# Optimization experiments

Measured on AMD Instinct MI355X. Metric: run time of the kernel, lower is better.

## Reference

```python
"""One inference step (1 trunk layer) of a hybrid causal decoder with two parallel token mixers.

Layer: x -> RMSNorm -> ONE combined input projection whose columns are partitioned into
  [retention q | retention k | retention v | retention SiLU gate |
   dilated-attn q | dilated-attn k | dilated-attn v | dilated-attn SiLU gate |
   merge gate A | merge gate B]
  branch A: multi-scale retention (RetNet, chunkwise recurrent, rotary on q/k, per-head GroupNorm),
            times SiLU gate, projected to D_MODEL
  branch B: LongNet-style dilated sliding-window attention, 3 head groups with (window, dilation)
            (128,1), (512,4), (2048,16); keys gathered by stride; QK-RMSNorm; T5 relative-position
            bias (32 log buckets, table shared by all layers); per head slot the 3 group outputs are
            combined with weights proportional to their softmax denominators; times SiLU gate,
            projected to D_MODEL
  merge: sigmoid(gate_A) * A + sigmoid(gate_B) * B, one output projection, residual add.

Inputs:
  x_prompt (BATCH, SEQ, D_MODEL)              positions 0..SEQ-1
  x_sample (DEC_BATCH, DEC_SEQ, D_MODEL)      positions PAST_LEN..PAST_LEN+DEC_SEQ-1
  cache_kv_w128  (DEPTH, DEC_BATCH, min(128, PAST_LEN), 2, 8, 64)   last rows of k/v for group (128,1)
  cache_kv_w512  (DEPTH, DEC_BATCH, min(512, PAST_LEN), 2, 8, 64)   group (512,4)
  cache_kv_w2048 (DEPTH, DEC_BATCH, min(2048, PAST_LEN), 2, 8, 64)  group (2048,16)
  state_retention (DEPTH, DEC_BATCH, 4, 128, 256)                   retention recurrent state
  weights (per-layer ones with a leading DEPTH axis; rel_bias shared).
Outputs (tuple):
  y_prompt (BATCH, SEQ, D_MODEL), y_sample (DEC_BATCH, DEC_SEQ, D_MODEL),
  ret_state_prompt (DEPTH, BATCH, 4, 128, 256), ret_state_sample (DEPTH, DEC_BATCH, 4, 128, 256),
  kv_w128_prompt (DEPTH, BATCH, min(128,SEQ), 2, 8, 64), kv_w512_prompt (DEPTH, BATCH, min(512,SEQ), 2, 8, 64),
  kv_w2048_prompt (DEPTH, BATCH, min(2048,SEQ), 2, 8, 64),
  kv_w128_sample, kv_w512_sample, kv_w2048_sample: each (DEPTH, DEC_BATCH, DEC_SEQ, 2, 8, 64) new rows.
"""
import math
import jax, jax.numpy as jnp
from jax import lax

D_MODEL = 1024
BATCH = 2
SEQ = 8192
DEPTH = 1
DEC_BATCH = 32
DEC_SEQ = 4
PAST_LEN = 16384

RET_HEADS = 4
RET_DK = 128
RET_DV = 256
RET_CHUNK = 128
ROPE_BASE = 10000.0
ATT_GROUPS = ((128, 1), (512, 4), (2048, 16))
N_GROUPS = 3
ATT_HEADS = 8
ATT_DH = 64
Q_BLOCK = 128
REL_BUCKETS = 32
REL_MAX_DIST = 2048
EPS = 1e-6

RET_QK_W = RET_HEADS * RET_DK
RET_V_W = RET_HEADS * RET_DV
ATT_W = N_GROUPS * ATT_HEADS * ATT_DH
ATT_OUT_W = ATT_HEADS * ATT_DH
IN_SPLITS = (RET_QK_W, RET_QK_W, RET_V_W, RET_V_W, ATT_W, ATT_W, ATT_W, ATT_OUT_W, D_MODEL, D_MODEL)
IN_W = 2 * RET_QK_W + 2 * RET_V_W + 3 * ATT_W + ATT_OUT_W + 2 * D_MODEL


def rms_norm(x, g):
    x32 = x.astype(jnp.float32)
    y = x32 * lax.rsqrt(jnp.mean(x32 * x32, axis=-1, keepdims=True) + EPS)
    return (y * g.astype(jnp.float32)).astype(x.dtype)


def head_rms(x, g):
    x32 = x.astype(jnp.float32)
    y = x32 * lax.rsqrt(jnp.mean(x32 * x32, axis=-1, keepdims=True) + EPS)
    return (y * g.astype(jnp.float32)).astype(x.dtype)


def head_group_norm(o, g):
    mu = jnp.mean(o, axis=-1, keepdims=True)
    var = jnp.mean(jnp.square(o - mu), axis=-1, keepdims=True)
    return (o - mu) * lax.rsqrt(var + EPS) * g.astype(jnp.float32).reshape(RET_HEADS, RET_DV)


def split_cols(p):
    out, s = [], 0
    for w in IN_SPLITS:
        out.append(p[..., s:s + w])
        s += w
    return out


def rotary(x, pos):
    half = x.shape[-1] // 2
    inv = ROPE_BASE ** (-jnp.arange(half, dtype=jnp.float32) / half)
    ang = pos[:, None] * inv[None, :]
    cos = jnp.cos(ang)[None, :, None, :]
    sin = jnp.sin(ang)[None, :, None, :]
    x32 = x.astype(jnp.float32)
    x1, x2 = x32[..., :half], x32[..., half:]
    return jnp.concatenate([x1 * cos - x2 * sin, x1 * sin + x2 * cos], axis=-1).astype(x.dtype)


def retention_scan(q, k, v, state0):
    B, T, H, _ = q.shape
    C = RET_CHUNK if T % RET_CHUNK == 0 else T
    n = T // C
    log_g = jnp.log1p(-(2.0 ** (-5.0 - jnp.arange(H, dtype=jnp.float32))))
    i = jnp.arange(C, dtype=jnp.float32)
    diff = i[:, None] - i[None, :]
    decay = jnp.where(diff[None] >= 0, jnp.exp(jnp.maximum(diff, 0.0)[None] * log_g[:, None, None]), 0.0)
    q_decay = jnp.exp((i + 1.0)[:, None] * log_g[None, :])
    k_decay = jnp.exp((C - 1.0 - i)[:, None] * log_g[None, :])
    chunk_decay = jnp.exp(C * log_g)

    def step(S, qkv):
        qc, kc, vc = qkv
        scores = jnp.einsum('bqhd,bkhd->bhqk', qc, kc) * decay[None]
        o = (jnp.einsum('bhqk,bkhe->bqhe', scores, vc)
             + jnp.einsum('bqhd,bhde->bqhe', qc, S) * q_decay[None, :, :, None])
        S = S * chunk_decay[None, :, None, None] + jnp.einsum('bkhd,bkhe->bhde', kc * k_decay[None, :, :, None], vc)
        return S, o

    xs = tuple(a.astype(jnp.float32).reshape(B, n, C, H, a.shape[-1]).transpose(1, 0, 2, 3, 4) for a in (q, k, v))
    S, o = lax.scan(step, state0.astype(jnp.float32), xs)
    o = o.transpose(1, 0, 2, 3, 4).reshape(B, T, H, RET_DV)
    return o, S


def t5_bucket(dist):
    max_exact = REL_BUCKETS // 2
    d = jnp.maximum(dist.astype(jnp.float32), 1.0)
    large = max_exact + (jnp.log(d / max_exact) / math.log(REL_MAX_DIST / max_exact)
                         * (REL_BUCKETS - max_exact)).astype(jnp.int32)
    large = jnp.minimum(large, REL_BUCKETS - 1)
    return jnp.where(dist < max_exact, dist, large)


def group_bias(rel_bias, g, win, dil):
    dist = dil * jnp.arange(win // dil + 1, dtype=jnp.int32)
    b = rel_bias[t5_bucket(dist)][:, g * ATT_HEADS:(g + 1) * ATT_HEADS]
    return b.astype(jnp.float32).T


def dilated_group(q, kv_ext, start, dil, bias):
    tq = q.shape[1]
    M = bias.shape[1]
    idx = start + jnp.arange(tq)[:, None] - dil * jnp.arange(M)[None, :]
    valid = idx >= 0
    kv = jnp.take(kv_ext, jnp.maximum(idx, 0), axis=1)
    logits = jnp.einsum('bqhd,bqmhd->bhqm', q, kv[:, :, :, 0]).astype(jnp.float32) + bias[None, :, None, :]
    logits = jnp.where(valid[None, None], logits, -jnp.inf)
    lse = jax.nn.logsumexp(logits, axis=-1)
    p = jnp.exp(logits - lse[..., None]).astype(kv.dtype)
    o = jnp.einsum('bhqm,bqmhd->bqhd', p, kv[:, :, :, 1])
    return o, lse.transpose(0, 2, 1)


def dilated_attention(q, kv_exts, buf_lens, rel_bias):
    B, T = q.shape[:2]
    biases = [group_bias(rel_bias, g, w, d) for g, (w, d) in enumerate(ATT_GROUPS)]

    def attend(q_blk, t0):
        outs, lses = [], []
        for g, (win, dil) in enumerate(ATT_GROUPS):
            o, lse = dilated_group(q_blk[:, :, g], kv_exts[g], buf_lens[g] + t0, dil, biases[g])
            outs.append(o)
            lses.append(lse)
        w = jax.nn.softmax(jnp.stack(lses, axis=2), axis=2)
        o = jnp.einsum('bqgh,bqghd->bqhd', w, jnp.stack(outs, axis=2).astype(jnp.float32))
        return o.astype(q_blk.dtype)

    if T > Q_BLOCK and T % Q_BLOCK == 0:
        nb = T // Q_BLOCK
        qb = q.reshape(B, nb, Q_BLOCK, N_GROUPS, ATT_HEADS, ATT_DH).transpose(1, 0, 2, 3, 4, 5)
        out = lax.map(lambda a: attend(a[0], a[1]), (qb, jnp.arange(nb, dtype=jnp.int32) * Q_BLOCK))
        return out.transpose(1, 0, 2, 3, 4).reshape(B, T, ATT_HEADS, ATT_DH)
    return attend(q, 0)


def mixer_layer(x, pos0, ret_state0, kv_bufs, rel_bias, w_norm, w_in, q_norm, k_norm,
                ret_norm, w_proj_ret, w_proj_att, w_out):
    B, T, _ = x.shape
    h = rms_norm(x, w_norm)
    rq, rk, rv, rg, aq, ak, av, ag, ga, gb = split_cols(h @ w_in)
    pos = pos0 + jnp.arange(T, dtype=jnp.float32)
    rq = rotary(rq.reshape(B, T, RET_HEADS, RET_DK), pos)
    rk = rotary(rk.reshape(B, T, RET_HEADS, RET_DK), pos) * (RET_DK ** -0.5)
    rv = rv.reshape(B, T, RET_HEADS, RET_DV)
    ret_o, ret_state = retention_scan(rq, rk, rv, ret_state0)
    ret_o = head_group_norm(ret_o, ret_norm).reshape(B, T, RET_V_W).astype(x.dtype)
    o_a = (jax.nn.silu(rg) * ret_o) @ w_proj_ret
    aq = head_rms(aq.reshape(B, T, N_GROUPS, ATT_HEADS, ATT_DH), q_norm) * (ATT_DH ** -0.5)
    ak = head_rms(ak.reshape(B, T, N_GROUPS, ATT_HEADS, ATT_DH), k_norm)
    av = av.reshape(B, T, N_GROUPS, ATT_HEADS, ATT_DH)
    kv_new = jnp.stack([ak, av], axis=3)
    kv_exts, buf_lens, kv_rows = [], [], []
    for g, (win, dil) in enumerate(ATT_GROUPS):
        new_g = kv_new[:, :, g]
        if kv_bufs is None:
            kv_exts.append(new_g)
            buf_lens.append(0)
            kv_rows.append(new_g[:, T - min(win, T):])
        else:
            buf = kv_bufs[g].astype(new_g.dtype)
            kv_exts.append(jnp.concatenate([buf, new_g], axis=1))
            buf_lens.append(buf.shape[1])
            kv_rows.append(new_g)
    att_o = dilated_attention(aq, kv_exts, buf_lens, rel_bias).reshape(B, T, ATT_OUT_W)
    o_b = (jax.nn.silu(ag) * att_o) @ w_proj_att
    merged = jax.nn.sigmoid(ga) * o_a + jax.nn.sigmoid(gb) * o_b
    return x + merged @ w_out, ret_state, kv_rows


def setup_inputs(seed: int = 0) -> dict:
    key = jax.random.key(seed)
    ks = jax.random.split(key, 16)
    f32 = jnp.float32
    nrm = lambda k, s: jax.random.normal(k, s, f32)
    caches = [nrm(ks[2 + g], (DEPTH, DEC_BATCH, min(w, PAST_LEN), 2, ATT_HEADS, ATT_DH))
              for g, (w, d) in enumerate(ATT_GROUPS)]
    return {
        'x_prompt': nrm(ks[0], (BATCH, SEQ, D_MODEL)),
        'x_sample': nrm(ks[1], (DEC_BATCH, DEC_SEQ, D_MODEL)),
        'cache_kv_w128': caches[0],
        'cache_kv_w512': caches[1],
        'cache_kv_w2048': caches[2],
        'state_retention': 0.5 * nrm(ks[5], (DEPTH, DEC_BATCH, RET_HEADS, RET_DK, RET_DV)),
        'w_norm': 1.0 + 0.02 * nrm(ks[6], (DEPTH, D_MODEL)),
        'w_in': nrm(ks[7], (DEPTH, D_MODEL, IN_W)) * D_MODEL ** -0.5,
        'q_norm': 1.0 + 0.02 * nrm(ks[8], (DEPTH, ATT_DH)),
        'k_norm': 1.0 + 0.02 * nrm(ks[9], (DEPTH, ATT_DH)),
        'rel_bias': 0.5 * nrm(ks[10], (REL_BUCKETS, N_GROUPS * ATT_HEADS)),
        'ret_norm': 1.0 + 0.02 * nrm(ks[11], (DEPTH, RET_V_W)),
        'w_proj_ret': nrm(ks[12], (DEPTH, RET_V_W, D_MODEL)) * RET_V_W ** -0.5,
        'w_proj_att': nrm(ks[13], (DEPTH, ATT_OUT_W, D_MODEL)) * ATT_OUT_W ** -0.5,
        'w_out': nrm(ks[14], (DEPTH, D_MODEL, D_MODEL)) * D_MODEL ** -0.5,
    }


def reference(x_prompt, x_sample, cache_kv_w128, cache_kv_w512, cache_kv_w2048, state_retention,
              w_norm, w_in, q_norm, k_norm, rel_bias, ret_norm, w_proj_ret, w_proj_att, w_out):
    y_p, y_s = x_prompt, x_sample
    rs_p, rs_s = [], []
    kvp = [[], [], []]
    kvs = [[], [], []]
    for l in range(DEPTH):
        lw = (w_norm[l], w_in[l], q_norm[l], k_norm[l], ret_norm[l], w_proj_ret[l], w_proj_att[l], w_out[l])
        zero_state = jnp.zeros((x_prompt.shape[0], RET_HEADS, RET_DK, RET_DV), jnp.float32)
        y_p, st_p, rows_p = mixer_layer(y_p, 0, zero_state, None, rel_bias, *lw)
        bufs = (cache_kv_w128[l], cache_kv_w512[l], cache_kv_w2048[l])
        y_s, st_s, rows_s = mixer_layer(y_s, PAST_LEN, state_retention[l], bufs, rel_bias, *lw)
        rs_p.append(st_p)
        rs_s.append(st_s)
        for g in range(N_GROUPS):
            kvp[g].append(rows_p[g])
            kvs[g].append(rows_s[g])
    ret_state_prompt = jnp.stack(rs_p)
    ret_state_sample = jnp.stack(rs_s)
    kv_w128_prompt = jnp.stack(kvp[0])
    kv_w512_prompt = jnp.stack(kvp[1])
    kv_w2048_prompt = jnp.stack(kvp[2])
    kv_w128_sample = jnp.stack(kvs[0])
    kv_w512_sample = jnp.stack(kvs[1])
    kv_w2048_sample = jnp.stack(kvs[2])
    return (y_p, y_s, ret_state_prompt, ret_state_sample, kv_w128_prompt, kv_w512_prompt, kv_w2048_prompt, kv_w128_sample, kv_w512_sample, kv_w2048_sample)
```

## Files before the change

### kernel.hip

```cpp
#include <hip/hip_runtime.h>
#include <cstdio>
#include <cstdint>
#include <cmath>
constexpr int NWAVES = 8;
constexpr int DM = 1024, NB = 2, TP = 8192, MP = NB * TP;
constexpr int SB = 32, ST = 4, MS = SB * ST;
constexpr int MR = MP + MS, MPAD = 16640;
constexpr int INW = 10240;
constexpr int C_RQ = 0, C_RK = 512, C_RV = 1024, C_RG = 2048, C_AQ = 3072, C_AK = 4608, C_AV = 6144, C_AG = 7680, C_GA = 8192, C_GB = 9216;
constexpr int GATE_OFF = C_GA * 2;
constexpr int NCH = TP / 128;
constexpr float EPSF = 1e-6f;
constexpr size_t O_YP = 0, O_YS = O_YP + (size_t)MP * DM, O_RSP = O_YS + (size_t)MS * DM, O_RSS = O_RSP + (size_t)NB * 4 * 128 * 256,
                 O_KVP0 = O_RSS + (size_t)SB * 4 * 128 * 256, O_KVP1 = O_KVP0 + (size_t)NB * 128 * 1024, O_KVP2 = O_KVP1 + (size_t)NB * 512 * 1024,
                 O_KVS0 = O_KVP2 + (size_t)NB * 2048 * 1024, O_KVS1 = O_KVS0 + (size_t)MS * 1024, O_KVS2 = O_KVS1 + (size_t)MS * 1024, O_END = O_KVS2 + (size_t)MS * 1024;
constexpr size_t MiB = 1u << 20;
constexpr size_t WS_CTL = 0, CTL_ZERO_BYTES = 131072;
constexpr size_t WS_TB = 1 * MiB;
constexpr int TB_STRIDE = 136, TB_C = 4000;
constexpr int TBL_STRIDE = 176, TBG_OFF = 8192;
constexpr size_t WS_ROPE = 2 * MiB;
constexpr size_t WS_WIN = 8 * MiB, WS_WPR = 28 * MiB, WS_WPA = 30 * MiB, WS_WOUT = 31 * MiB;
constexpr size_t WS_XB = 34 * MiB;
constexpr size_t WS_P = 68 * MiB;
constexpr size_t WS_KV = 394 * MiB;
constexpr size_t WS_SC = 458 * MiB;
constexpr size_t WS_GA = 490 * MiB;
constexpr size_t WS_GB = 523 * MiB;
constexpr size_t WS_MG = 540 * MiB;
constexpr size_t WS_OG = 573 * MiB;
constexpr size_t WS_L = 669 * MiB;
constexpr size_t WS_OGS = 671 * MiB;
constexpr size_t WS_LS = WS_OGS + 768 * 1024;
constexpr size_t WS_APL = 672 * MiB;
constexpr size_t WS_END = 820 * MiB;
constexpr int CW_TMO = 0, CW_CODE = 1, CW_BAR = 4096;
constexpr int LDS_BYTES = 147456;
constexpr int LDSCTL_OFF = 146944, MISC_OFF = LDSCTL_OFF + 320;
constexpr int RING_OFF = 0;
constexpr int GAINS_OFF = 146432;

__host__ __device__ __forceinline__ int apl_row(int r, int lg) { return (r < MP) ? ((r & ~(TP - 1)) | ((r & ((1 << lg) - 1)) << (13 - lg)) | ((r & (TP - 1)) >> lg)) : r; }
#define GAS __attribute__((address_space(1)))
#define LAS __attribute__((address_space(3)))
typedef unsigned short bf16;
typedef unsigned v4u __attribute__((ext_vector_type(4)));
typedef unsigned v2u __attribute__((ext_vector_type(2)));
typedef float f32x4 __attribute__((ext_vector_type(4)));
typedef float f32x2 __attribute__((ext_vector_type(2)));
typedef short bf16x8 __attribute__((ext_vector_type(8)));
typedef short s16x4 __attribute__((ext_vector_type(4)));
typedef GAS unsigned gu32;
#define RLX_AGENT __ATOMIC_RELAXED, __HIP_MEMORY_SCOPE_AGENT
#define LDS_WAIT() asm volatile("s_waitcnt lgkmcnt(0)" ::: "memory")
#define VM_WAIT() asm volatile("s_waitcnt vmcnt(0)" ::: "memory")
__device__ __forceinline__ unsigned f2bf(float f) { unsigned u = __builtin_bit_cast(unsigned, f); return (u + 0x7fffu + ((u >> 16) & 1u)) >> 16; }
typedef __bf16 bf16x2_t __attribute__((ext_vector_type(2)));
__device__ __forceinline__ unsigned pk2(float lo, float hi) { f32x2 v = {lo, hi}; bf16x2_t b = __builtin_convertvector(v, bf16x2_t); return __builtin_bit_cast(unsigned, b); }
__device__ __forceinline__ float bf2f(unsigned short h) { return __uint_as_float((unsigned)h << 16); }
__device__ __forceinline__ float bflo(unsigned w) { return __uint_as_float(w << 16); }
__device__ __forceinline__ float bfhi(unsigned w) { return __uint_as_float(w & 0xffff0000u); }
__device__ __forceinline__ float fexp2(float x) { return __builtin_amdgcn_exp2f(x); }
__device__ __forceinline__ float frcp(float x) { return __builtin_amdgcn_rcpf(x); }
__device__ __forceinline__ float frsq(float x) { return __builtin_amdgcn_rsqf(x); }
__device__ __forceinline__ float silu_f(float x) { return x * frcp(1.0f + fexp2(-1.4426950408889634f * x)); }
#define MFMA16(a, b, c) __builtin_amdgcn_mfma_f32_16x16x32_bf16((a), (b), (c), 0, 0, 0)
typedef short v4i16_t __attribute__((ext_vector_type(4)));
__device__ __forceinline__ s16x4 vtr(const LAS unsigned char* p) { return __builtin_bit_cast(s16x4, __builtin_amdgcn_ds_read_tr16_b64_v4i16((LAS v4i16_t*)p)); }
__device__ __forceinline__ bf16x8 cat8(s16x4 a, s16x4 b) { return (bf16x8){a[0], a[1], a[2], a[3], b[0], b[1], b[2], b[3]}; }
__device__ __forceinline__ bf16x8 pack8(float a0, float a1, float a2, float a3, float a4, float a5, float a6, float a7) {
    v4u w; w.x = pk2(a0, a1); w.y = pk2(a2, a3); w.z = pk2(a4, a5); w.w = pk2(a6, a7); return __builtin_bit_cast(bf16x8, w); }
__device__ __forceinline__ float wave_sum(float v) {
#pragma unroll
    for (int o = 1; o < 64; o <<= 1) v += __shfl_xor(v, o);
    return v;
}
namespace pg8 {
#define PG8_LAS __attribute__((address_space(3)))
typedef unsigned short bf16_t;
typedef short bf16x8 __attribute__((ext_vector_type(8)));
typedef float f32x4 __attribute__((ext_vector_type(4)));
typedef unsigned u32x4 __attribute__((ext_vector_type(4)));
typedef unsigned u32x2 __attribute__((ext_vector_type(2)));
constexpr int BM = 256, BK = 64, HALF = 128, HTB = HALF * BK * 2  , STAGE_BYTES = 8 * HTB, NXCD = 8, WGM = 8;

__host__ __device__ __forceinline__ int lds_byte(int r, int c) { const int st = (r >> 4) * 2 + (c >> 5), rr = r & 15, cc = c & 31, ob = rr * 64 + cc * 2; return st * 1024 + (ob ^ (((ob >> 9) & 1) << 5)); }
__host__ __device__ __forceinline__ void stage_rc(int b, int& R, int& C) { const int st = b / 1024, sb = b % 1024, swz = sb ^ (((sb >> 9) & 1) << 5); R = (st >> 1) * 16 + swz / 64; C = (st & 1) * 32 + (swz % 64) / 2; }
__host__ __device__ __forceinline__ int perm32(int rho) { const int n = rho >> 4, i = rho & 15; return 8 * (i >> 2) + 4 * n + (i & 3); }

struct Unit { int pm, pn; };
struct Gemm { const bf16_t* A; const bf16_t* Bt; int M, N, K; };

struct StaticOrder {
    int nM, nN, nwg, G, c, rot;
    __host__ __device__ __forceinline__ void init(int M, int N, int G_, int c_, int rot_ = 0) { nM = M / BM; nN = N / BM; nwg = nM * nN; G = G_; c = c_; rot = rot_; }
    __host__ __device__ __forceinline__ bool next(int i, Unit& u) const {
        const long L = (long)i * G + c; if (L >= nwg) return false;
        int wgid = (int)L; { const int q = nwg / NXCD, r = nwg % NXCD, xcd = wgid % NXCD, off = wgid / NXCD; wgid = (xcd < r ? xcd * (q + 1) : r * (q + 1) + (xcd - r) * q) + off; }
        const int nig = WGM * nN, gid = wgid / nig, fm = gid * WGM, gsz = (nM - fm) < WGM ? (nM - fm) : WGM;
        u.pm = fm + ((wgid % nig) % gsz); const int j = (wgid % nig) / gsz;
        if (rot >= 0) { u.pn = j + rot; if (u.pn >= nN) u.pn -= nN; }
        else u.pn = (j < 8) ? 32 + j : (j < 32) ? j : j - 32;
        return true;
    }
    __device__ __forceinline__ void a_ready(const Unit&) const {}
    __device__ __forceinline__ void done(const Unit&) const {}
};
struct RangeOrder {
    StaticOrder S; int i0, n;
    __host__ __device__ __forceinline__ bool next(int i, Unit& u) const { return i < n && S.next(i0 + i, u); }
    __device__ __forceinline__ void a_ready(const Unit&) const {}
    __device__ __forceinline__ void done(const Unit&) const {}
};

__device__ __forceinline__ unsigned cvt_pk_bf16(float lo, float hi) { unsigned r; asm volatile("v_cvt_pk_bf16_f32 %0, %1, %2" : "=v"(r) : "v"(lo), "v"(hi)); return r; }
typedef float f32x2 __attribute__((ext_vector_type(2)));
template <class Epi, class Sched, bool ALIGN_EPI = false, bool SP2 = false, bool PRE = false, bool LAUNDER = false>
__device__ __forceinline__ void gemm_phase(PG8_LAS unsigned char* lds, const Gemm g, const Sched& S, const Epi& E, f32x4 (*acc0)[2][4][2] = nullptr) {
    int tid_ = threadIdx.x; if constexpr (LAUNDER) asm volatile("" : "+v"(tid_));
    const int tid = tid_, wid = __builtin_amdgcn_readfirstlane(tid >> 6), lane = tid & 63, wr = wid >> 2, wc = wid & 3, fr = lane & 15, fq = lane >> 4;
    const int K = g.K, nt = K / BK;
    unsigned voffA[2], voffB[2];
#pragma unroll
    for (int i = 0; i < 2; ++i) { int R, C; stage_rc(tid * 16 + i * 8192, R, C); const int Rb = Epi::PERM ? ((R & ~31) + perm32(R & 31)) : R;
        voffA[i] = (unsigned)(R * K + C) * 2u; voffB[i] = (unsigned)(Rb * K + C) * 2u; }
    const size_t kstep = (size_t)(BK * 2);
    const size_t hstep = (size_t)HALF * K * 2;
    const size_t tstep = 2 * hstep;
    const unsigned ldsw = (unsigned)wid * 1024u;
    const int aoff = lds_byte(wr * 64 + fr, fq * 8), boff = lds_byte(wc * 32 + fr, fq * 8);
#define PG8_SA(b, h) (((b) * 2 + (h)) * HTB)
#define PG8_SB(b, h) ((4 + (b) * 2 + (h)) * HTB)
#define PG8_STAGE(bufoff, gbase, voff) do { _Pragma("unroll") for (int _i = 0; _i < 2; ++_i) \
        __builtin_amdgcn_global_load_lds((const unsigned*)((const char*)(gbase) + (voff)[_i]), (PG8_LAS unsigned*)(lds + (bufoff) + ldsw + _i * 8192), 16, 0, 0); } while (0)
#define PG8_LDA(dst, b, h) do { _Pragma("unroll") for (int m = 0; m < 4; ++m) _Pragma("unroll") for (int k = 0; k < 2; ++k) dst[m][k] = *(const PG8_LAS bf16x8*)(lds + PG8_SA(b, h) + aoff + m * 2048 + k * 1024); } while (0)
#define PG8_LDB(dst, b, h) do { _Pragma("unroll") for (int n = 0; n < 2; ++n) _Pragma("unroll") for (int k = 0; k < 2; ++k) dst[n][k] = *(const PG8_LAS bf16x8*)(lds + PG8_SB(b, h) + boff + n * 2048 + k * 1024); } while (0)
#define PG8_MMA(ai, bj, At, Bt) do { __builtin_amdgcn_s_setprio(1); _Pragma("unroll") for (int m = 0; m < 4; ++m) _Pragma("unroll") for (int n = 0; n < 2; ++n) _Pragma("unroll") for (int k = 0; k < 2; ++k) \
        acc[ai][bj][m][n] = __builtin_amdgcn_mfma_f32_16x16x32_bf16(Bt[n][k], At[m][k], acc[ai][bj][m][n], 0, 0, 0); __builtin_amdgcn_s_setprio(0); } while (0)
#define PG8_WAIT_V(n) asm volatile("s_waitcnt vmcnt(" #n ")" ::: "memory")
#define PG8_WAIT_L(n) asm volatile("s_waitcnt lgkmcnt(" #n ")" ::: "memory")
#define PG8_BAR __builtin_amdgcn_s_barrier()
#define PG8_SCHED __builtin_amdgcn_sched_barrier(0)
    Unit cur, nxt; int ui = 0;
    if (!S.next(0, cur)) return;
    f32x4 acc[2][2][4][2];
    if constexpr (PRE) {
#pragma unroll
        for (int a = 0; a < 2; ++a)
#pragma unroll
            for (int b = 0; b < 2; ++b)
#pragma unroll
                for (int m = 0; m < 4; ++m)
#pragma unroll
                    for (int n = 0; n < 2; ++n) acc[a][b][m][n] = acc0[a][b][m][n];
    } else if constexpr (Epi::HAS_INIT) E.init(acc, cur, wr, wc, fr, fq);
    else {
#pragma unroll
    for (int a = 0; a < 2; ++a)
#pragma unroll
        for (int b = 0; b < 2; ++b)
#pragma unroll
            for (int m = 0; m < 4; ++m)
#pragma unroll
                for (int n = 0; n < 2; ++n) acc[a][b][m][n] = (f32x4){0.f, 0.f, 0.f, 0.f};
    }
    bf16x8 At[4][2], B0[2][2], B1[2][2];
    const char* cA = (const char*)g.A + (size_t)cur.pm * tstep; const char* cB = (const char*)g.Bt + (size_t)cur.pn * tstep;
    S.a_ready(cur);
    if constexpr (SP2) {
        PG8_STAGE(PG8_SB(0, 0), cB, voffB); PG8_STAGE(PG8_SB(0, 1), cB + hstep, voffB); PG8_STAGE(PG8_SA(0, 0), cA, voffA); PG8_STAGE(PG8_SA(0, 1), cA + hstep, voffA);
        if (wr == 1) PG8_BAR;
        PG8_WAIT_V(2); PG8_BAR;
        PG8_STAGE(PG8_SB(1, 0), cB + kstep, voffB); PG8_STAGE(PG8_SA(1, 0), cA + kstep, voffA); PG8_STAGE(PG8_SB(1, 1), cB + hstep + kstep, voffB);
        PG8_WAIT_V(6); PG8_BAR;
    } else {
        PG8_STAGE(PG8_SB(0, 0), cB, voffB); PG8_STAGE(PG8_SA(0, 0), cA, voffA); PG8_STAGE(PG8_SB(0, 1), cB + hstep, voffB); PG8_STAGE(PG8_SA(0, 1), cA + hstep, voffA);
        if (wr == 1) PG8_BAR;
        PG8_WAIT_V(4); PG8_BAR;
        PG8_STAGE(PG8_SB(1, 0), cB + kstep, voffB); PG8_STAGE(PG8_SA(1, 0), cA + kstep, voffA); PG8_STAGE(PG8_SB(1, 1), cB + hstep + kstep, voffB);
        PG8_WAIT_V(6); PG8_BAR;
    }
    for (;;) {
        const bool has_next = S.next(ui + 1, nxt);
        const char* nA = has_next ? (const char*)g.A + (size_t)nxt.pm * tstep : cA; const char* nB = has_next ? (const char*)g.Bt + (size_t)nxt.pn * tstep : cB;
        for (int t = 0; t < nt; t += 2) {
            if constexpr (Epi::MIDK > 0) { if (t == Epi::MIDK) { int z_ = 0; asm volatile("" : "+v"(z_)); E.mid(acc, cur, wr, wc, fr + z_, fq, -1); } }
            const bool last = (t == nt - 2);
            const char* a1 = cA + (size_t)(t + 1) * kstep;
            const char* a2 = last ? nA : cA + (size_t)(t + 2) * kstep; const char* b2 = last ? nB : cB + (size_t)(t + 2) * kstep;
            const char* a3 = a2 + kstep; const char* b3 = b2 + kstep;
            if (last && has_next) S.a_ready(nxt);
            if constexpr (SP2) {
            PG8_LDB(B0, 0, 0); PG8_LDB(B1, 0, 1); PG8_SCHED; PG8_LDA(At, 0, 0); PG8_STAGE(PG8_SA(1, 1), a1 + hstep, voffA);
            PG8_WAIT_V(8); PG8_WAIT_L(0); PG8_BAR; PG8_MMA(0, 0, At, B0); PG8_MMA(0, 1, At, B1); PG8_BAR; PG8_SCHED;
            PG8_LDA(At, 0, 1); PG8_STAGE(PG8_SB(0, 0), b2, voffB); PG8_STAGE(PG8_SB(0, 1), b2 + hstep, voffB); PG8_STAGE(PG8_SA(0, 0), a2, voffA);
            PG8_WAIT_V(8); PG8_WAIT_L(0); PG8_BAR; PG8_MMA(1, 0, At, B0); PG8_MMA(1, 1, At, B1); PG8_BAR; PG8_SCHED;
            PG8_LDB(B0, 1, 0); PG8_LDB(B1, 1, 1); PG8_SCHED; PG8_LDA(At, 1, 0); PG8_STAGE(PG8_SA(0, 1), a2 + hstep, voffA);
            PG8_WAIT_V(8); PG8_WAIT_L(0); PG8_BAR; PG8_MMA(0, 0, At, B0); PG8_MMA(0, 1, At, B1); PG8_BAR; PG8_SCHED;
            PG8_LDA(At, 1, 1); PG8_STAGE(PG8_SB(1, 0), b3, voffB); PG8_STAGE(PG8_SB(1, 1), b3 + hstep, voffB); PG8_STAGE(PG8_SA(1, 0), a3, voffA);
            PG8_WAIT_V(8); PG8_WAIT_L(0); PG8_BAR; PG8_MMA(1, 0, At, B0); PG8_MMA(1, 1, At, B1); PG8_BAR; PG8_SCHED;
            } else {
            PG8_LDB(B0, 0, 0); PG8_SCHED; PG8_LDA(At, 0, 0); PG8_STAGE(PG8_SA(1, 1), a1 + hstep, voffA);
            PG8_WAIT_L(8); PG8_BAR; PG8_WAIT_L(0); PG8_MMA(0, 0, At, B0); PG8_BAR; PG8_SCHED;
            PG8_LDB(B1, 0, 1); PG8_STAGE(PG8_SB(0, 0), b2, voffB);
            PG8_BAR; PG8_WAIT_L(0); PG8_MMA(0, 1, At, B1); PG8_BAR;
            PG8_LDA(At, 0, 1); PG8_STAGE(PG8_SA(0, 0), a2, voffA);
            PG8_BAR; PG8_WAIT_L(0); PG8_MMA(1, 0, At, B0); PG8_BAR; PG8_SCHED;
            PG8_STAGE(PG8_SB(0, 1), b2 + hstep, voffB);
            PG8_WAIT_V(6); PG8_BAR; PG8_MMA(1, 1, At, B1); PG8_BAR;
            PG8_LDB(B0, 1, 0); PG8_SCHED; PG8_LDA(At, 1, 0); PG8_STAGE(PG8_SA(0, 1), a2 + hstep, voffA);
            PG8_WAIT_L(8); PG8_BAR; PG8_WAIT_L(0); PG8_MMA(0, 0, At, B0); PG8_BAR; PG8_SCHED;
            PG8_LDB(B1, 1, 1); PG8_STAGE(PG8_SB(1, 0), b3, voffB);
            PG8_BAR; PG8_WAIT_L(0); PG8_MMA(0, 1, At, B1); PG8_BAR;
            PG8_LDA(At, 1, 1); PG8_STAGE(PG8_SA(1, 0), a3, voffA);
            PG8_BAR; PG8_WAIT_L(0); PG8_MMA(1, 0, At, B0); PG8_BAR; PG8_SCHED;
            PG8_STAGE(PG8_SB(1, 1), b3 + hstep, voffB);
            PG8_WAIT_V(6); PG8_BAR; PG8_MMA(1, 1, At, B1); PG8_BAR;
            }
        }
        if constexpr (ALIGN_EPI) { if (wr == 0) PG8_BAR; }
        if constexpr (!Epi::AFTER_DRAIN) { E(acc, cur, wr, wc, fr, fq); S.done(cur); }
        if (!has_next) break;
        if constexpr (Epi::HAS_INIT) E.init(acc, nxt, wr, wc, fr, fq);
        else {
#pragma unroll
        for (int a = 0; a < 2; ++a)
#pragma unroll
            for (int b = 0; b < 2; ++b)
#pragma unroll
                for (int m = 0; m < 4; ++m)
#pragma unroll
                    for (int n = 0; n < 2; ++n) acc[a][b][m][n] = (f32x4){0.f, 0.f, 0.f, 0.f};
        }
        cur = nxt; cA = nA; cB = nB; ++ui;
        if constexpr (ALIGN_EPI) { if (wr == 1) PG8_BAR; }
    }
    PG8_WAIT_V(0);
    if constexpr (!ALIGN_EPI) { if (wr == 0) PG8_BAR; }
    PG8_BAR;
    if constexpr (Epi::AFTER_DRAIN) { E.fused(acc, cur, wr, wc, fr, fq, lds, wid, lane); S.done(cur); }
#undef PG8_SA
#undef PG8_SB
#undef PG8_STAGE
#undef PG8_LDA
#undef PG8_LDB
#undef PG8_MMA
#undef PG8_WAIT_V
#undef PG8_WAIT_L
#undef PG8_BAR
#undef PG8_SCHED
}
}
namespace pg8 {
__device__ __forceinline__ float bfu(unsigned short h) { return __uint_as_float((unsigned)h << 16); }
__device__ __forceinline__ void st16_wt(void* p, u32x4 v) { asm volatile("global_store_dwordx4 %0, %1, off sc1\n\ts_nop 1" :: "v"(p), "v"(v) : "memory"); }
__device__ __forceinline__ float sigm(float x) { return __builtin_amdgcn_rcpf(1.0f + __builtin_amdgcn_exp2f(-1.4426950408889634f * x)); }
struct EpiPlain {
    static constexpr bool PERM = true, AFTER_DRAIN = false; static constexpr int MIDK = 0; static constexpr bool HAS_INIT = false;
    bf16_t* O; int ldc; int nrow;
    __device__ __forceinline__ void operator()(const f32x4 (&acc)[2][2][4][2], const Unit& u, int wr, int wc, int fr, int fq) const { run(acc, u, wr, wc, fr, fq, -1); }
    __device__ __forceinline__ void run(const f32x4 (&acc)[2][2][4][2], const Unit& u, int wr, int wc, int fr, int fq, int msel) const {
        const int row0 = u.pm * BM + wr * 64 + fr, col0 = u.pn * BM + wc * 32 + 8 * fq;
#pragma unroll
        for (int ai = 0; ai < 2; ++ai) { if (u.pm * BM + ai * HALF >= nrow) continue;
#pragma unroll
            for (int m = 0; m < 4; ++m) { if (msel >= 0 && m != msel) continue; bf16_t* rowp = O + (size_t)(row0 + ai * HALF + m * 16) * ldc + col0;
#pragma unroll
                for (int bj = 0; bj < 2; ++bj) { const f32x4 v0 = acc[ai][bj][m][0], v1 = acc[ai][bj][m][1];
                    u32x4 w; w.x = cvt_pk_bf16(v0[0], v0[1]); w.y = cvt_pk_bf16(v0[2], v0[3]); w.z = cvt_pk_bf16(v1[0], v1[1]); w.w = cvt_pk_bf16(v1[2], v1[3]);
                    *(u32x4*)(rowp + bj * HALF) = w; } } }
    }
};
template <bool ADD> struct EpiGate {
    static constexpr bool PERM = true, AFTER_DRAIN = false; static constexpr int MIDK = 0; static constexpr bool HAS_INIT = false;
    bf16_t* O; int ldc; const bf16_t* G; int ldg; int nrow;
    __device__ __forceinline__ void operator()(const f32x4 (&acc)[2][2][4][2], const Unit& u, int wr, int wc, int fr, int fq) const { run(acc, u, wr, wc, fr, fq, -1); }
    __device__ __forceinline__ void run(const f32x4 (&acc)[2][2][4][2], const Unit& u, int wr, int wc, int fr, int fq, int msel) const {
        const int row0 = u.pm * BM + wr * 64 + fr, col0 = u.pn * BM + wc * 32 + 8 * fq;
#pragma unroll
        for (int ai = 0; ai < 2; ++ai) { if (u.pm * BM + ai * HALF >= nrow) continue;
#pragma unroll
            for (int m = 0; m < 4; ++m) { if (msel >= 0 && m != msel) continue; const size_t r = (size_t)(row0 + ai * HALF + m * 16); bf16_t* rowp = O + r * ldc + col0; const bf16_t* gp = G + r * ldg + col0;
#pragma unroll
                for (int bj = 0; bj < 2; ++bj) { const f32x4 v0 = acc[ai][bj][m][0], v1 = acc[ai][bj][m][1];
                    const u32x4 gw = *(const u32x4*)(gp + bj * HALF);
                    float o[8];
                    o[0] = v0[0] * sigm(bfu(gw.x & 0xffff)); o[1] = v0[1] * sigm(bfu(gw.x >> 16)); o[2] = v0[2] * sigm(bfu(gw.y & 0xffff)); o[3] = v0[3] * sigm(bfu(gw.y >> 16));
                    o[4] = v1[0] * sigm(bfu(gw.z & 0xffff)); o[5] = v1[1] * sigm(bfu(gw.z >> 16)); o[6] = v1[2] * sigm(bfu(gw.w & 0xffff)); o[7] = v1[3] * sigm(bfu(gw.w >> 16));
                    if (ADD) { const u32x4 pw = *(const u32x4*)(rowp + bj * HALF);
                        o[0] += bfu(pw.x & 0xffff); o[1] += bfu(pw.x >> 16); o[2] += bfu(pw.y & 0xffff); o[3] += bfu(pw.y >> 16);
                        o[4] += bfu(pw.z & 0xffff); o[5] += bfu(pw.z >> 16); o[6] += bfu(pw.w & 0xffff); o[7] += bfu(pw.w >> 16); }
                    u32x4 w; w.x = cvt_pk_bf16(o[0], o[1]); w.y = cvt_pk_bf16(o[2], o[3]); w.z = cvt_pk_bf16(o[4], o[5]); w.w = cvt_pk_bf16(o[6], o[7]);
                    *(u32x4*)(rowp + bj * HALF) = w; } } }
    }
};
struct EpiPlainFull {
    static constexpr bool PERM = true, AFTER_DRAIN = false; static constexpr int MIDK = 0; static constexpr bool HAS_INIT = false;
    bf16_t* O; int ldc;
    __device__ __forceinline__ void operator()(const f32x4 (&acc)[2][2][4][2], const Unit& u, int wr, int wc, int fr, int fq) const {
        const int row0 = u.pm * BM + wr * 64 + fr, col0 = u.pn * BM + wc * 64 + 8 * fq;
#pragma unroll
        for (int ai = 0; ai < 2; ++ai)
#pragma unroll
            for (int m = 0; m < 4; ++m) { bf16_t* rowp = O + (size_t)(row0 + ai * HALF + m * 16) * ldc + col0;
#pragma unroll
                for (int bj = 0; bj < 2; ++bj) { const f32x4 v0 = acc[ai][bj][m][0], v1 = acc[ai][bj][m][1];
                    u32x4 w; w.x = cvt_pk_bf16(v0[0], v0[1]); w.y = cvt_pk_bf16(v0[2], v0[3]); w.z = cvt_pk_bf16(v1[0], v1[1]); w.w = cvt_pk_bf16(v1[2], v1[3]);
                    *(u32x4*)(rowp + bj * 32) = w; } }
    }
};
struct EpiPlainLine {
    static constexpr bool PERM = true, AFTER_DRAIN = false; static constexpr int MIDK = 0; static constexpr bool HAS_INIT = false;
    bf16_t* O; int ldc;
    __device__ __forceinline__ void operator()(const f32x4 (&acc)[2][2][4][2], const Unit& u, int wr, int wc, int fr, int fq) const {
        int z_ = 0; asm volatile("" : "+v"(z_));
        const int row0 = u.pm * BM + wr * 64 + 2 * (fr >> 1) + z_, col0 = u.pn * BM + wc * 64 + 32 * (fr & 1) + 8 * fq;
#pragma unroll
        for (int ai = 0; ai < 2; ++ai)
#pragma unroll
            for (int m = 0; m < 4; ++m)
#pragma unroll
                for (int bj = 0; bj < 2; ++bj) { const f32x4 v0 = acc[ai][bj][m][0], v1 = acc[ai][bj][m][1];
                    u32x4 w; w.x = cvt_pk_bf16(v0[0], v0[1]); w.y = cvt_pk_bf16(v0[2], v0[3]); w.z = cvt_pk_bf16(v1[0], v1[1]); w.w = cvt_pk_bf16(v1[2], v1[3]);
                    *(u32x4*)(O + (size_t)(row0 + ai * HALF + m * 16 + bj) * ldc + col0) = w; }
    }
};
struct EpiNull {
    static constexpr bool PERM = true, AFTER_DRAIN = false; static constexpr int MIDK = 0; static constexpr bool HAS_INIT = false;
    __device__ __forceinline__ void operator()(const f32x4 (&acc)[2][2][4][2], const Unit& u, int wr, int wc, int fr, int fq) const {
#pragma unroll
        for (int ai = 0; ai < 2; ++ai)
#pragma unroll
            for (int bj = 0; bj < 2; ++bj)
#pragma unroll
                for (int m = 0; m < 4; ++m)
#pragma unroll
                    for (int n = 0; n < 2; ++n) asm volatile("" :: "v"(acc[ai][bj][m][n]));
    }
};
struct EpiScratch {
    static constexpr bool PERM = true, AFTER_DRAIN = false; static constexpr int MIDK = 0; static constexpr bool HAS_INIT = false;
    bf16_t* S;
    __device__ __forceinline__ void operator()(const f32x4 (&acc)[2][2][4][2], const Unit& u, int wr, int wc, int fr, int fq) const {
        const int row0 = wr * 64 + fr, col0 = wc * 32 + 8 * fq;
#pragma unroll
        for (int ai = 0; ai < 2; ++ai)
#pragma unroll
            for (int m = 0; m < 4; ++m) { bf16_t* rowp = S + (size_t)(row0 + ai * HALF + m * 16) * 256 + col0;
#pragma unroll
                for (int bj = 0; bj < 2; ++bj) { const f32x4 v0 = acc[ai][bj][m][0], v1 = acc[ai][bj][m][1];
                    u32x4 w; w.x = cvt_pk_bf16(v0[0], v0[1]); w.y = cvt_pk_bf16(v0[2], v0[3]); w.z = cvt_pk_bf16(v1[0], v1[1]); w.w = cvt_pk_bf16(v1[2], v1[3]);
                    *(u32x4*)(rowp + bj * HALF) = w; } }
    }
};
struct EpiMerge {
    static constexpr bool PERM = true, AFTER_DRAIN = false; static constexpr int MIDK_ = 16;
    static constexpr int MIDK = MIDK_; static constexpr bool HAS_INIT = false;
    bf16_t* O; int ldc; const unsigned char* G; size_t ldg; int nrow;
    __device__ __forceinline__ void mid(f32x4 (&acc)[2][2][4][2], const Unit& u, int wr, int wc, int fr, int fq, int msel_) const {
        const int msel = msel_ < 0 ? -1 : (msel_ & 15), bsel = msel_ < 0 ? -1 : ((msel_ >> 4) - 1);
        const int row0 = u.pm * BM + wr * 64 + fr, col0 = u.pn * BM + wc * 32 + 8 * fq;
#pragma unroll
        for (int ai = 0; ai < 2; ++ai) { if (u.pm * BM + ai * HALF >= nrow) continue;
            u32x2 ga_[4][2], gb_[4][2];
#pragma unroll
            for (int m = 0; m < 4; ++m) { if (msel >= 0 && m != msel) continue; const size_t r = (size_t)(row0 + ai * HALF + m * 16);
#pragma unroll
                for (int bj = 0; bj < 2; ++bj) { if (bsel >= 0 && bj != bsel) continue; ga_[m][bj] = *(const u32x2*)(G + r * ldg + col0 + bj * HALF); gb_[m][bj] = *(const u32x2*)(G + r * ldg + 1024 + col0 + bj * HALF); } }
#pragma unroll
            for (int m = 0; m < 4; ++m) { if (msel >= 0 && m != msel) continue;
#pragma unroll
                for (int bj = 0; bj < 2; ++bj) { if (bsel >= 0 && bj != bsel) continue; const unsigned aw[2] = {ga_[m][bj].x, ga_[m][bj].y}, bw[2] = {gb_[m][bj].x, gb_[m][bj].y};
#pragma unroll
                    for (int n = 0; n < 2; ++n)
#pragma unroll
                        for (int q = 0; q < 4; ++q) acc[ai][bj][m][n][q] *= (float)((aw[n] >> (8 * q)) & 0xffu) * __builtin_amdgcn_rcpf((float)((bw[n] >> (8 * q)) & 0xffu)); } } }
    }
    __device__ __forceinline__ void operator()(const f32x4 (&acc)[2][2][4][2], const Unit& u, int wr, int wc, int fr, int fq) const { run(acc, u, wr, wc, fr, fq, -1); }
    __device__ __forceinline__ void run(const f32x4 (&acc)[2][2][4][2], const Unit& u, int wr, int wc, int fr, int fq, int msel_) const {
        const int msel = msel_ < 0 ? -1 : (msel_ & 15), bsel = msel_ < 0 ? -1 : ((msel_ >> 4) - 1);
        const int row0 = u.pm * BM + wr * 64 + fr, col0 = u.pn * BM + wc * 32 + 8 * fq;
#pragma unroll
        for (int ai = 0; ai < 2; ++ai) { if (u.pm * BM + ai * HALF >= nrow) continue;
            u32x2 gb_[4][2];
#pragma unroll
            for (int m = 0; m < 4; ++m) { if (msel >= 0 && m != msel) continue; const size_t r = (size_t)(row0 + ai * HALF + m * 16);
#pragma unroll
                for (int bj = 0; bj < 2; ++bj) { if (bsel >= 0 && bj != bsel) continue; gb_[m][bj] = *(const u32x2*)(G + r * ldg + 1024 + col0 + bj * HALF); } }
#pragma unroll
            for (int m = 0; m < 4; ++m) { if (msel >= 0 && m != msel) continue; const size_t r = (size_t)(row0 + ai * HALF + m * 16); bf16_t* rowp = O + r * ldc + col0;
#pragma unroll
                for (int bj = 0; bj < 2; ++bj) { if (bsel >= 0 && bj != bsel) continue; const unsigned bw[2] = {gb_[m][bj].x, gb_[m][bj].y}; float o[8];
#pragma unroll
                    for (int n = 0; n < 2; ++n)
#pragma unroll
                        for (int q = 0; q < 4; ++q) o[4 * n + q] = acc[ai][bj][m][n][q] * ((float)((bw[n] >> (8 * q)) & 0xffu) * (1.0f / 255.0f));
                    u32x4 w; w.x = cvt_pk_bf16(o[0], o[1]); w.y = cvt_pk_bf16(o[2], o[3]); w.z = cvt_pk_bf16(o[4], o[5]); w.w = cvt_pk_bf16(o[6], o[7]);
                    *(u32x4*)(rowp + bj * HALF) = w; } } }
    }
};
struct EpiResidual {
    static constexpr bool PERM = false, AFTER_DRAIN = false; static constexpr int MIDK = 0; static constexpr bool HAS_INIT = true;
    const float* xa; const float* xb; float* out; int ldc, nrow_a, nrow;
    __device__ __forceinline__ void init(f32x4 (&acc)[2][2][4][2], const Unit& u, int wr, int wc, int fr, int fq) const {
        const int row0 = u.pm * BM + wr * 64 + fr, col0 = u.pn * BM + wc * 32 + 4 * fq;
#pragma unroll
        for (int ai = 0; ai < 2; ++ai)
#pragma unroll
            for (int m = 0; m < 4; ++m) { const int r = row0 + ai * HALF + m * 16; const float* xp = xa + (size_t)r * ldc;
#pragma unroll
                for (int bj = 0; bj < 2; ++bj)
#pragma unroll
                    for (int n = 0; n < 2; ++n) acc[ai][bj][m][n] = __builtin_nontemporal_load((const f32x4*)(xp + col0 + bj * HALF + n * 16)); }
    }
    __device__ __forceinline__ void operator()(const f32x4 (&acc)[2][2][4][2], const Unit& u, int wr, int wc, int fr, int fq) const { run(acc, u, wr, wc, fr, fq, -1); }
    __device__ __forceinline__ void run(const f32x4 (&acc)[2][2][4][2], const Unit& u, int wr, int wc, int fr, int fq, int msel_) const {
        const int msel = msel_ < 0 ? -1 : (msel_ & 15), bsel = msel_ < 0 ? -1 : ((msel_ >> 4) - 1);
        const int row0 = u.pm * BM + wr * 64 + fr, col0 = u.pn * BM + wc * 32 + 4 * fq;
#pragma unroll
        for (int ai = 0; ai < 2; ++ai)
#pragma unroll
            for (int m = 0; m < 4; ++m) { if (msel >= 0 && m != msel) continue; const int r = row0 + ai * HALF + m * 16;
                if (r < nrow) { const float* xp = (r < nrow_a) ? xa + (size_t)r * ldc : xb + (size_t)(r - nrow_a) * ldc; float* op = out + (size_t)r * ldc;
#pragma unroll
                    for (int bj = 0; bj < 2; ++bj) { if (bsel >= 0 && bj != bsel) continue;
#pragma unroll
                        for (int n = 0; n < 2; ++n) { const int c = col0 + bj * HALF + n * 16; f32x4 v = acc[ai][bj][m][n]; if (msel >= 0) v += *(const f32x4*)(xp + c); __builtin_nontemporal_store(v, (f32x4*)(op + c)); } } } }
    }
};
struct EpiInProj {
    static constexpr bool PERM = true, AFTER_DRAIN = false; static constexpr int MIDK = 0; static constexpr bool HAS_INIT = false;
    bf16_t* P; float* out; const f32x4* rope; bf16_t* APL;
    __device__ __forceinline__ void operator()(const f32x4 (&acc)[2][2][4][2], const Unit& u, int wr, int wc, int fr, int fq) const { run(acc, u, wr, wc, fr, fq, -1); }
    __device__ __forceinline__ void run(const f32x4 (&acc)[2][2][4][2], const Unit& u, int wr, int wc, int fr, int fq, int msel) const {
        const int pn = u.pn, rowbase = u.pm * BM + wr * 64 + fr;
        if (pn < 4) {
            const bool isk = pn >= 2; const float sc = isk ? 0.08838834764831845f : 1.0f;
            const int jb = (32 * wc + 8 * fq) & 63, hd = (pn & 1) * 2 + (wc >> 1);
            const int colbase = (isk ? C_RK : C_RQ) + hd * 128 + jb;
#pragma unroll
            for (int ai = 0; ai < 2; ++ai) { if (u.pm * BM + ai * HALF >= MR) continue;
#pragma unroll
              for (int mp = 0; mp < 2; ++mp) {
                f32x4 t1[2][4], t2[2][4];
#pragma unroll
                for (int mm = 0; mm < 2; ++mm) { const int m = 2 * mp + mm; if (msel >= 0 && m != msel) continue; const int r = rowbase + ai * HALF + m * 16;
                    const int pos = (r < MP) ? (r & (TP - 1)) : (16384 + ((r - MP) & 3));
                    const f32x4* c1 = rope + (size_t)(pos >> 7) * 32 + (jb >> 1); const f32x4* c2 = rope + (size_t)(129 + (pos & 127)) * 32 + (jb >> 1);
#pragma unroll
                    for (int q = 0; q < 4; ++q) { t1[mm][q] = c1[q]; t2[mm][q] = c2[q]; } }
#pragma unroll
                for (int mm = 0; mm < 2; ++mm) { const int m = 2 * mp + mm; if (msel >= 0 && m != msel) continue; const int r = rowbase + ai * HALF + m * 16;
                    float o1[8], o2[8];
#pragma unroll
                    for (int n = 0; n < 2; ++n) { const f32x4 a = acc[ai][0][m][n] * sc, b = acc[ai][1][m][n] * sc;
#pragma unroll
                        for (int hp = 0; hp < 2; ++hp) { const f32x4 u1 = t1[mm][2 * n + hp], u2 = t2[mm][2 * n + hp];
                            const float ca = u1[0] * u2[0] - u1[1] * u2[1], sa = u1[1] * u2[0] + u1[0] * u2[1], cb = u1[2] * u2[2] - u1[3] * u2[3], sb = u1[3] * u2[2] + u1[2] * u2[3];
                            o1[4 * n + 2 * hp] = a[2 * hp] * ca - b[2 * hp] * sa; o2[4 * n + 2 * hp] = a[2 * hp] * sa + b[2 * hp] * ca;
                            o1[4 * n + 2 * hp + 1] = a[2 * hp + 1] * cb - b[2 * hp + 1] * sb; o2[4 * n + 2 * hp + 1] = a[2 * hp + 1] * sb + b[2 * hp + 1] * cb; } }
                    bf16_t* dp = P + (size_t)r * INW + colbase;
                    u32x4 w1, w2; w1.x = cvt_pk_bf16(o1[0], o1[1]); w1.y = cvt_pk_bf16(o1[2], o1[3]); w1.z = cvt_pk_bf16(o1[4], o1[5]); w1.w = cvt_pk_bf16(o1[6], o1[7]);
                    w2.x = cvt_pk_bf16(o2[0], o2[1]); w2.y = cvt_pk_bf16(o2[2], o2[3]); w2.z = cvt_pk_bf16(o2[4], o2[5]); w2.w = cvt_pk_bf16(o2[6], o2[7]);
                    *(u32x4*)dp = w1; *(u32x4*)(dp + 64) = w2; } } }
        } else if (pn >= 12 && pn < 24) {
            const bool isk = pn >= 18; const int hd = (isk ? pn - 18 : pn - 12) * 4 + wc, g = hd >> 3, h = hd & 7;
            int zg_ = 0; asm volatile("" : "+v"(zg_));
            const PG8_LAS float* gp = (const PG8_LAS float*)(size_t)(GAINS_OFF + zg_) + (isk ? 64 : 0) + 8 * fq;
            f32x4 gn[2][2];
#pragma unroll
            for (int bj = 0; bj < 2; ++bj)
#pragma unroll
                for (int n = 0; n < 2; ++n) gn[bj][n] = *(const PG8_LAS f32x4*)(gp + bj * 32 + 4 * n);
            const int win = (g == 0) ? 128 : (g == 1 ? 512 : 2048);
            const size_t okp = (g == 0) ? O_KVP0 : (g == 1 ? O_KVP1 : O_KVP2), oks = (g == 0) ? O_KVS0 : (g == 1 ? O_KVS1 : O_KVS2);
#pragma unroll
            for (int ai = 0; ai < 2; ++ai) { if (u.pm * BM + ai * HALF >= MR) continue;
#pragma unroll
                for (int m = 0; m < 4; ++m) { if (msel >= 0 && m != msel) continue; const int r = rowbase + ai * HALF + m * 16;
                    float ss = 0.f;
#pragma unroll
                    for (int bj = 0; bj < 2; ++bj)
#pragma unroll
                        for (int n = 0; n < 2; ++n) { const f32x4 x = acc[ai][bj][m][n]; ss += (x[0] * x[0] + x[1] * x[1]) + (x[2] * x[2] + x[3] * x[3]); }
                    ss += __shfl_xor(ss, 16); ss += __shfl_xor(ss, 32);
                    const float rs = __builtin_amdgcn_rsqf(ss * (1.0f / 64.0f) + EPSF);
                    bf16_t* dp = APL + ((size_t)((isk ? 24 : 0) + hd) * MPAD + apl_row(r, 2 * g)) * 64 + 8 * fq;
                    float* kvp = nullptr;
                    if (isk) { if (r < MP) { const int b = r >> 13, t = r & (TP - 1); if (t >= TP - win) kvp = out + okp + ((size_t)(b * win + (t - (TP - win))) * 2) * 512 + h * 64 + 8 * fq; }
                               else { kvp = out + oks + ((size_t)(r - MP) * 2) * 512 + h * 64 + 8 * fq; } }
#pragma unroll
                    for (int bj = 0; bj < 2; ++bj) { const f32x4 y0 = acc[ai][bj][m][0] * rs * gn[bj][0], y1 = acc[ai][bj][m][1] * rs * gn[bj][1];
                        u32x4 w; w.x = cvt_pk_bf16(y0[0], y0[1]); w.y = cvt_pk_bf16(y0[2], y0[3]); w.z = cvt_pk_bf16(y1[0], y1[1]); w.w = cvt_pk_bf16(y1[2], y1[3]);
                        *(u32x4*)(dp + bj * 32) = w;
                        if (kvp) { *(f32x4*)(kvp + bj * 32) = y0; *(f32x4*)(kvp + bj * 32 + 4) = y1; } } } }
        } else if (pn >= 32) {
            const int gc0 = (pn - 32) * BM + wc * 64 + 8 * fq;
#pragma unroll
            for (int ai = 0; ai < 2; ++ai) { if (u.pm * BM + ai * HALF >= MR) continue;
#pragma unroll
                for (int m = 0; m < 4; ++m) { if (msel >= 0 && m != msel) continue; const int r = rowbase + ai * HALF + m * 16; unsigned char* rowp = (unsigned char*)(P + (size_t)r * INW) + GATE_OFF + gc0;
#pragma unroll
                    for (int bj = 0; bj < 2; ++bj) { unsigned w[2];
#pragma unroll
                        for (int n = 0; n < 2; ++n) { const f32x4 v = acc[ai][bj][m][n]; unsigned q[4];
#pragma unroll
                            for (int e = 0; e < 4; ++e) { const float s = sigm(v[e]) * 255.0f + 0.5f; unsigned t = (unsigned)s; q[e] = t < 1u ? 1u : t; }
                            w[n] = q[0] | (q[1] << 8) | (q[2] << 16) | (q[3] << 24); }
                        u32x2 ww; ww.x = w[0]; ww.y = w[1]; *(u32x2*)(rowp + bj * 32) = ww; } } }
        } else {
            const bool isv = (pn >= 24 && pn < 30), issilu = (pn >= 8 && pn < 12) || pn == 30 || pn == 31;
            const int col0 = pn * BM + wc * 64 + 8 * fq;
#pragma unroll
            for (int ai = 0; ai < 2; ++ai) { if (u.pm * BM + ai * HALF >= MR) continue;
#pragma unroll
                for (int m = 0; m < 4; ++m) { if (msel >= 0 && m != msel) continue; const int r = rowbase + ai * HALF + m * 16;
                    bf16_t* rowp = isv ? APL + ((size_t)(48 + (pn - 24) * 4 + wc) * MPAD + apl_row(r, 2 * (((pn - 24) * 4 + wc) >> 3))) * 64 + 8 * fq : P + (size_t)r * INW + col0;
#pragma unroll
                    for (int bj = 0; bj < 2; ++bj) { f32x4 v0 = acc[ai][bj][m][0], v1 = acc[ai][bj][m][1];
                        if (issilu) {
#pragma unroll
                            for (int q = 0; q < 4; ++q) { v0[q] *= sigm(v0[q]); v1[q] *= sigm(v1[q]); } }
                        u32x4 w; w.x = cvt_pk_bf16(v0[0], v0[1]); w.y = cvt_pk_bf16(v0[2], v0[3]); w.z = cvt_pk_bf16(v1[0], v1[1]); w.w = cvt_pk_bf16(v1[2], v1[3]);
                        *(u32x4*)(rowp + bj * 32) = w;
                        if (isv) { const int hd = (pn - 24) * 4 + wc, g = hd >> 3, h = hd & 7, d0 = 32 * bj + 8 * fq;
                            const int win = (g == 0) ? 128 : (g == 1 ? 512 : 2048);
                            float* kvp = nullptr;
                            if (r < MP) { const int b = r >> 13, t = r & (TP - 1); if (t >= TP - win) kvp = out + ((g == 0) ? O_KVP0 : (g == 1 ? O_KVP1 : O_KVP2)) + ((size_t)(b * win + (t - (TP - win))) * 2 + 1) * 512 + h * 64 + d0; }
                            else kvp = out + ((g == 0) ? O_KVS0 : (g == 1 ? O_KVS1 : O_KVS2)) + ((size_t)(r - MP) * 2 + 1) * 512 + h * 64 + d0;
                            if (kvp) { *(f32x4*)kvp = v0; *(f32x4*)(kvp + 4) = v1; } } } } }
        }
    }
};
__host__ __device__ __forceinline__ int inproj_rowmap(int col) {
    if (col < 1024) { const int tile = col >> 8, hdl = (col >> 7) & 1, half = (col >> 6) & 1, j = col & 63; return tile * 256 + half * 128 + hdl * 64 + j; }
    if (col >= C_AQ && col < C_AV) { const int off = col & 255, base = col - off, head = off >> 6, d = off & 63; return base + (d >> 5) * 128 + head * 32 + (d & 31); }
    { const int off = col & 255, base = col - off, wc = off >> 6, bj = (off >> 5) & 1, x = off & 31; return base + bj * 128 + wc * 32 + x; }
}
template <int K, bool PERM>
__device__ __forceinline__ void g128_accum(PG8_LAS unsigned char* lds, const bf16_t* A, int lda, const bf16_t* Bt, int ldb, int pn, int wc, f32x4 (&c)[2][2]) {
    const int tid = threadIdx.x, wid = __builtin_amdgcn_readfirstlane(tid >> 6), lane = tid & 63, wr = wid >> 2, ms = wid & 3, fr = lane & 15, fq = lane >> 4;
    constexpr int RS = K * 2 + 16, CPR = K / 8, NIT = 64 * CPR / 512;
    u32x4 st[NIT];
#pragma unroll
    for (int it = 0; it < NIT; ++it) { const int id = tid + 512 * it, lrow = id / CPR, ch = id % CPR, bj = lrow >> 5, n = (lrow >> 4) & 1, i = lrow & 15;
        const int brow = pn * BM + bj * HALF + wc * 32 + (PERM ? (8 * (i >> 2) + 4 * n + (i & 3)) : (16 * n + i));
        st[it] = *(const u32x4*)(Bt + (size_t)brow * ldb + ch * 8); }
    const bf16_t* ap = A + (size_t)(wr * 64 + ms * 16 + fr) * lda + 8 * fq;
    constexpr int NS = K / 32;
    bf16x8 af[NS];
#pragma unroll
    for (int s = 0; s < NS; ++s) af[s] = *(const bf16x8*)(ap + 32 * s);
#pragma unroll
    for (int it = 0; it < NIT; ++it) { const int id = tid + 512 * it, lrow = id / CPR, ch = id % CPR; *(PG8_LAS u32x4*)(lds + lrow * RS + ch * 16) = st[it]; }
    __syncthreads();
    const PG8_LAS unsigned char* bl = lds + fr * RS + 16 * fq;
#pragma unroll
    for (int s = 0; s < NS; ++s) {
#pragma unroll
        for (int bj = 0; bj < 2; ++bj)
#pragma unroll
            for (int n = 0; n < 2; ++n) { const bf16x8 bf = *(const PG8_LAS bf16x8*)(bl + (bj * 32 + n * 16) * RS + (32 * s) * 2); c[bj][n] = __builtin_amdgcn_mfma_f32_16x16x32_bf16(bf, af[s], c[bj][n], 0, 0, 0); }
    }
    __syncthreads();
}
#define G128_FILL(acc, c) do { _Pragma("unroll") for (int a_ = 0; a_ < 2; ++a_) _Pragma("unroll") for (int b_ = 0; b_ < 2; ++b_) _Pragma("unroll") for (int m_ = 0; m_ < 4; ++m_) _Pragma("unroll") for (int n_ = 0; n_ < 2; ++n_) \
        acc[a_][b_][m_][n_] = (a_ == 0) ? c[b_][n_] : (f32x4){0.f, 0.f, 0.f, 0.f}; } while (0)
template <int K, class Epi>
__device__ __forceinline__ void gemm128_direct(PG8_LAS unsigned char* lds, const bf16_t* A, const bf16_t* Bt, int pm, int unit, const Epi& E) {
    const int tid = threadIdx.x, wid = __builtin_amdgcn_readfirstlane(tid >> 6), lane = tid & 63, wr = wid >> 2, ms = wid & 3, fr = lane & 15, fq = lane >> 4;
    const int pn = unit >> 2, wc = unit & 3;
    f32x4 c[2][2];
#pragma unroll
    for (int b = 0; b < 2; ++b)
#pragma unroll
        for (int n = 0; n < 2; ++n) c[b][n] = (f32x4){0.f, 0.f, 0.f, 0.f};
    g128_accum<K, Epi::PERM>(lds, A, K, Bt, K, pn, wc, c);
    f32x4 acc[2][2][4][2]; G128_FILL(acc, c);
    E.run(acc, Unit{pm, pn}, wr, wc, fr, fq, ms);
}
__device__ __forceinline__ void gemm128_merge(PG8_LAS unsigned char* lds, const bf16_t* A, const bf16_t* Bt, int pm, int unit, const EpiMerge& E) {
    const int tid = threadIdx.x, wid = __builtin_amdgcn_readfirstlane(tid >> 6), lane = tid & 63, wr = wid >> 2, ms = wid & 3, fr = lane & 15, fq = lane >> 4;
    const int pn = unit >> 2, wc = unit & 3;
    f32x4 c[2][2];
#pragma unroll
    for (int b = 0; b < 2; ++b)
#pragma unroll
        for (int n = 0; n < 2; ++n) c[b][n] = (f32x4){0.f, 0.f, 0.f, 0.f};
    g128_accum<1024, true>(lds, A, 1536, Bt, 1536, pn, wc, c);
    { f32x4 acc[2][2][4][2]; G128_FILL(acc, c); E.mid(acc, Unit{pm, pn}, wr, wc, fr, fq, ms);
#pragma unroll
      for (int b = 0; b < 2; ++b)
#pragma unroll
          for (int n = 0; n < 2; ++n) { c[b][n] = (ms == 0) ? acc[0][b][0][n] : (ms == 1) ? acc[0][b][1][n] : (ms == 2) ? acc[0][b][2][n] : acc[0][b][3][n]; } }
    g128_accum<512, true>(lds, A + 1024, 1536, Bt + 1024, 1536, pn, wc, c);
    f32x4 acc[2][2][4][2]; G128_FILL(acc, c);
    E.run(acc, Unit{pm, pn}, wr, wc, fr, fq, ms);
}
template <int K, int KH, class Epi>
__device__ __forceinline__ void gemm128_half(PG8_LAS unsigned char* lds, const bf16_t* A, int lda, const bf16_t* Bt, int ldb, int pm, int unit, const Epi& E) {
    const int tid = threadIdx.x, wid = __builtin_amdgcn_readfirstlane(tid >> 6), lane = tid & 63, wr = wid >> 2, ms = wid & 3, fr = lane & 15, fq = lane >> 4;
    const int pn = unit >> 3, wc = (unit >> 1) & 3, bj = unit & 1;
    constexpr int RS = K * 2 + 16, CPR = K / 8, NIT = 32 * CPR / 512, NS = K / 32;
    u32x4 st[NIT];
#pragma unroll
    for (int it = 0; it < NIT; ++it) { const int id = tid + 512 * it, lrow = id / CPR, ch = id % CPR, n = lrow >> 4, i = lrow & 15;
        const int brow = pn * BM + bj * HALF + wc * 32 + (Epi::PERM ? (8 * (i >> 2) + 4 * n + (i & 3)) : (16 * n + i));
        st[it] = *(const u32x4*)(Bt + (size_t)brow * ldb + ch * 8); }
    const bf16_t* ap = A + (size_t)(wr * 64 + ms * 16 + fr) * lda + 8 * fq;
    bf16x8 af[16];
#pragma unroll
    for (int s = 0; s < 16; ++s) af[s] = *(const bf16x8*)(ap + 32 * s);
#pragma unroll
    for (int it = 0; it < NIT; ++it) { const int id = tid + 512 * it, lrow = id / CPR, ch = id % CPR; *(PG8_LAS u32x4*)(lds + lrow * RS + ch * 16) = st[it]; }
    __syncthreads();
    f32x4 c[2] = {(f32x4){0.f, 0.f, 0.f, 0.f}, (f32x4){0.f, 0.f, 0.f, 0.f}};
    const PG8_LAS unsigned char* bl = lds + fr * RS + 16 * fq;
    const int mcode = ms | ((1 + bj) << 4);
#pragma unroll
    for (int h2 = 0; h2 < NS / 16; ++h2) {
        bf16x8 an[16];
        if (h2 + 1 < NS / 16) {
#pragma unroll
            for (int s = 0; s < 16; ++s) an[s] = *(const bf16x8*)(ap + 512 * (h2 + 1) + 32 * s);
        }
#pragma unroll
        for (int s = 0; s < 16; ++s) {
            if (KH > 0 && 16 * h2 + s == KH / 32) { f32x4 acc[2][2][4][2];
#pragma unroll
                for (int a_ = 0; a_ < 2; ++a_)
#pragma unroll
                    for (int b_ = 0; b_ < 2; ++b_)
#pragma unroll
                        for (int m_ = 0; m_ < 4; ++m_)
#pragma unroll
                            for (int n_ = 0; n_ < 2; ++n_) acc[a_][b_][m_][n_] = (a_ == 0) ? c[n_] : (f32x4){0.f, 0.f, 0.f, 0.f};
                if constexpr (KH > 0) E.mid(acc, Unit{pm, pn}, wr, wc, fr, fq, mcode);
#pragma unroll
                for (int n_ = 0; n_ < 2; ++n_) c[n_] = (bj == 0) ? ((ms == 0) ? acc[0][0][0][n_] : (ms == 1) ? acc[0][0][1][n_] : (ms == 2) ? acc[0][0][2][n_] : acc[0][0][3][n_])
                                                                 : ((ms == 0) ? acc[0][1][0][n_] : (ms == 1) ? acc[0][1][1][n_] : (ms == 2) ? acc[0][1][2][n_] : acc[0][1][3][n_]); }
#pragma unroll
            for (int n = 0; n < 2; ++n) { const bf16x8 bf = *(const PG8_LAS bf16x8*)(bl + (n * 16) * RS + (512 * h2 + 32 * s) * 2); c[n] = __builtin_amdgcn_mfma_f32_16x16x32_bf16(bf, af[s], c[n], 0, 0, 0); }
        }
        if (h2 + 1 < NS / 16) {
#pragma unroll
            for (int s = 0; s < 16; ++s) af[s] = an[s];
        }
    }
    f32x4 acc[2][2][4][2];
#pragma unroll
    for (int a_ = 0; a_ < 2; ++a_)
#pragma unroll
        for (int b_ = 0; b_ < 2; ++b_)
#pragma unroll
            for (int m_ = 0; m_ < 4; ++m_)
#pragma unroll
                for (int n_ = 0; n_ < 2; ++n_) acc[a_][b_][m_][n_] = (a_ == 0) ? c[n_] : (f32x4){0.f, 0.f, 0.f, 0.f};
    E.run(acc, Unit{pm, pn}, wr, wc, fr, fq, mcode);
    __syncthreads();
}
}
#define XB_TMO      128
#define XB_XCNT(j)  (256  + 64 * (j))
#define XB_XSUB(j)  (1280 + 64 * (j))
#define XB_XGEN(j)  (2304 + 64 * (j))
#define XB_TOP      3328
#define XB_TOPGEN   3392
#define XB_SSUB(i, j) (3520 + 1088 * (i) + 64 * (j))
#define XB_STOP(i)    (3520 + 1088 * (i) + 1024)
#define XCD_BAR_WORDS 12224
#define XB_SPIN_CAP (1u << 18)

__device__ __forceinline__ unsigned xb_ld(unsigned* p)              { return __hip_atomic_load(p, __ATOMIC_RELAXED, __HIP_MEMORY_SCOPE_AGENT); }
__device__ __forceinline__ unsigned xb_add(unsigned* p, unsigned v) { return __hip_atomic_fetch_add(p, v, __ATOMIC_RELAXED, __HIP_MEMORY_SCOPE_AGENT); }
__device__ __forceinline__ unsigned xb_xcc_id() { return (unsigned)__builtin_amdgcn_s_getreg((3 << 11) | 20) & 0xFu; }
#define XB_SPIN(cond, bar) do { unsigned _sp = 0; while (cond) { __builtin_amdgcn_s_sleep(1); \
    if ((++_sp & 255u) == 0u) { if (xb_ld(&(bar)[XB_TMO])) break; if (_sp > XB_SPIN_CAP) { atomicAdd(&(bar)[XB_TMO], 1u); break; } } } } while (0)

struct XcdBarrier {
    unsigned* bar; unsigned x;
    volatile LAS unsigned* st;
};

__device__ __forceinline__ XcdBarrier xcd_barrier_post(unsigned* bar, volatile LAS unsigned* st) {
    XcdBarrier b; b.bar = bar; b.x = xb_xcc_id(); b.st = st;
    if (threadIdx.x == 0) (void)xb_add(&bar[XB_XCNT(b.x)], 1u);
    return b;
}
__device__ __forceinline__ void xcd_barrier_complete(unsigned* bar, unsigned x, unsigned& nloc, unsigned& nx) {
    const unsigned G = gridDim.x * gridDim.y * gridDim.z;
    unsigned sum, cnt, mine, sp = 0u;
    for (;;) {
        sum = 0u; cnt = 0u; mine = 0u;
#pragma unroll
        for (unsigned j = 0; j < 16; ++j) { const unsigned c = xb_ld(&bar[XB_XCNT(j)]); sum += c; cnt += (c > 0u) ? 1u : 0u; mine = (j == x) ? c : mine; }
        if (sum == G) break;
        __builtin_amdgcn_s_sleep(1);
        if ((++sp & 255u) == 0u) { if (xb_ld(&bar[XB_TMO])) break; if (sp > XB_SPIN_CAP) { atomicAdd(&bar[XB_TMO], 1u); break; } }
    }
    nloc = mine > 0u ? mine : 1u; nx = cnt > 0u ? cnt : 1u;
}

__device__ __forceinline__ void xcd_barrier(const XcdBarrier& b) {
    asm volatile("s_waitcnt vmcnt(0)" ::: "memory");
    __syncthreads();
    if (threadIdx.x == 0) {
        unsigned* bar = b.bar;
        __builtin_amdgcn_s_waitcnt(0);
        unsigned nloc = b.st[0], nx = b.st[1];
        if (nloc == 0u) { xcd_barrier_complete(bar, b.x, nloc, nx); b.st[0] = nloc; b.st[1] = nx; }
        const unsigned old = xb_add(&bar[XB_XSUB(b.x)], 1u);
        const unsigned gen = old / nloc;
        if (old + 1u == (gen + 1u) * nloc) {
            __builtin_amdgcn_fence(__ATOMIC_RELEASE, "agent");
            asm volatile("s_waitcnt vmcnt(0)" ::: "memory");
            const unsigned og = xb_add(&bar[XB_TOP], 1u);
            const unsigned tg = og / nx;
            if (og + 1u == (tg + 1u) * nx) xb_add(&bar[XB_TOPGEN], 1u);
            else XB_SPIN(xb_ld(&bar[XB_TOPGEN]) == tg, bar);
            __builtin_amdgcn_fence(__ATOMIC_ACQUIRE, "agent");
            xb_add(&bar[XB_XGEN(b.x)], 1u);
            asm volatile("s_waitcnt vmcnt(0)" ::: "memory");
        } else {
            XB_SPIN(xb_ld(&bar[XB_XGEN(b.x)]) == gen, bar);
            __builtin_amdgcn_fence(__ATOMIC_ACQUIRE, "agent");
            asm volatile("s_waitcnt vmcnt(0)" ::: "memory");
        }
    }
    __syncthreads();
}


__device__ __forceinline__ void xcd_split_arrive(const XcdBarrier& b, int id) {
    asm volatile("s_waitcnt vmcnt(0)" ::: "memory");
    __syncthreads();
    if (threadIdx.x == 0) {
        __builtin_amdgcn_s_waitcnt(0);
        const unsigned nloc = b.st[0];
        const unsigned old = xb_add(&b.bar[XB_SSUB(id, b.x)], 1u);
        if (old + 1u == nloc) { __builtin_amdgcn_fence(__ATOMIC_RELEASE, "agent"); asm volatile("s_waitcnt vmcnt(0)" ::: "memory"); xb_add(&b.bar[XB_STOP(id)], 1u); }
    }
}
__device__ __forceinline__ void xcd_split_wait(const XcdBarrier& b, int id) {
    if (threadIdx.x == 0) {
        const unsigned nx = b.st[1];
        XB_SPIN(xb_ld(&b.bar[XB_STOP(id)]) < nx, b.bar);
        __builtin_amdgcn_fence(__ATOMIC_ACQUIRE, "agent");
        asm volatile("s_waitcnt vmcnt(0)" ::: "memory");
    }
    __syncthreads();
}
struct Frame {
    LAS unsigned char* lds;
    volatile LAS unsigned* MISC;
    gu32* ctl;
    int tid, lane, wave;
    int vcu, G;
    const float *xp, *xs, *c128, *c512, *c2048, *state, *w_norm, *w_in, *q_norm, *k_norm, *rel_bias, *ret_norm, *w_pr, *w_pa, *w_out;
    float* out;
    bf16 *Wt_in, *Wt_pr, *Wt_pa, *Wt_out, *XB, *P, *SC, *GA, *GB, *MG;
    float *TB, *L, *OGS, *LS;
    bf16 *OG, *KV, *APL;
    f32x2* ROPE;
};

template <bool MAP> __device__ __forceinline__ void p0_transpose_item(const float* W, int K, int N, bf16* WT, int ldw, LAS float* scr, int item, int lane) {
    const int nblk = N / 32, kb = item / nblk, nb = item % nblk, k0 = 64 * kb, n0 = 32 * nb;
    f32x4 x[8];
#pragma unroll
    for (int i = 0; i < 8; ++i) x[i] = __builtin_nontemporal_load((const GAS f32x4*)(W + (size_t)(k0 + 8 * i + (lane >> 3)) * N + n0 + 4 * (lane & 7)));
#pragma unroll
    for (int i = 0; i < 8; ++i) { LAS float* d = scr + (8 * i + (lane >> 3)) * 33 + 4 * (lane & 7); d[0] = x[i].x; d[1] = x[i].y; d[2] = x[i].z; d[3] = x[i].w; }
    LDS_WAIT(); asm volatile("" ::: "memory");
    const int c = lane & 7;
#pragma unroll
    for (int j = 0; j < 4; ++j) { const int n = (lane >> 3) + 8 * j; const LAS float* s = scr + (8 * c) * 33 + n;
        v4u o; o.x = pk2(s[0 * 33], s[1 * 33]); o.y = pk2(s[2 * 33], s[3 * 33]); o.z = pk2(s[4 * 33], s[5 * 33]); o.w = pk2(s[6 * 33], s[7 * 33]);
        const int drow = MAP ? pg8::inproj_rowmap(n0 + n) : (n0 + n);
        *(GAS v4u*)(WT + (size_t)drow * ldw + k0 + 8 * c) = o; }
    LDS_WAIT(); asm volatile("" ::: "memory");
}
__device__ __forceinline__ int t5_bucket(int d) {
    if (d < 16) return d;
    int large = 16 + (int)(log((double)d / 16.0) / log(128.0) * 16.0);
    return large < 31 ? large : 31;
}
__device__ __forceinline__ void p0_prologue(Frame& F) {
    LAS float* scr = (LAS float*)(F.lds + RING_OFF + F.wave * 16384);
    const int gw = F.vcu * NWAVES + F.wave, NGW = F.G * NWAVES;
    { const int e = gw * 64 + F.lane;
      if (e < (129 + 128) * 64) { const int p = e >> 6, j = e & 63; const double inv = pow(10000.0, -(double)j / 64.0);
          const double ang = (p < 129) ? (double)(128 * p) * inv : (double)(p - 129) * inv; F.ROPE[e] = (f32x2){(float)cos(ang), (float)sin(ang)}; } }
    const int gwb = gw - 1024;
    if (gwb >= 0 && gwb * 64 < 24 * 129) {
        float mq = fabsf(F.q_norm[F.lane]), mk = fabsf(F.k_norm[F.lane]), mb = 0.f;
        for (int e = F.lane; e < 32 * 24; e += 64) mb = fmaxf(mb, fabsf(F.rel_bias[e]));
#pragma unroll
        for (int o = 1; o < 64; o <<= 1) { mq = fmaxf(mq, __shfl_xor(mq, o)); mk = fmaxf(mk, __shfl_xor(mk, o)); mb = fmaxf(mb, __shfl_xor(mb, o)); }
        const float Cref = 8.0f * mq * mk + mb;
        const int e = gwb * 64 + F.lane;
        if (e < 24 * 129) { const int gh = e / 129, m = e % 129, g = gh >> 3; const int dil = (g == 0) ? 1 : (g == 1 ? 4 : 16);
            const float tv = (F.rel_bias[t5_bucket(dil * m) * 24 + gh] - Cref) * 1.4426950408889634f;
            F.TB[gh * TB_STRIDE + m] = tv; F.TB[TBG_OFF + gh * TBL_STRIDE + 16 + m] = tv; }
        for (int q = e; q < 24 * 47; q += 49 * 64) { const int gh = q / 47, i = q % 47; F.TB[TBG_OFF + gh * TBL_STRIDE + (i < 16 ? i : 129 + i)] = -1e30f; }
    }
    { const GAS f32x4* gr = (const GAS f32x4*)F.w_norm + F.lane; f32x4 g[4];
#pragma unroll
      for (int j = 0; j < 4; ++j) g[j] = gr[64 * j];
      for (int m0 = gw * 4; m0 < MR; m0 += NGW * 4) {
        f32x4 v[4][4];
#pragma unroll
        for (int q = 0; q < 4; ++q) { const int m = m0 + q; const float* xrow = (m < MP) ? F.xp + (size_t)m * DM : F.xs + (size_t)(m - MP) * DM; const GAS f32x4* xr = (const GAS f32x4*)xrow + F.lane;
#pragma unroll
            for (int j = 0; j < 4; ++j) v[q][j] = __builtin_nontemporal_load(xr + 64 * j); }
#pragma unroll
        for (int q = 0; q < 4; ++q) { float s = 0.f;
#pragma unroll
            for (int j = 0; j < 4; ++j) s += (v[q][j].x * v[q][j].x + v[q][j].y * v[q][j].y) + (v[q][j].z * v[q][j].z + v[q][j].w * v[q][j].w);
            const float rs = frsq(wave_sum(s) * (1.f / DM) + EPSF);
            GAS unsigned long long* o8 = (GAS unsigned long long*)(F.XB + (size_t)(m0 + q) * DM) + F.lane;
#pragma unroll
            for (int j = 0; j < 4; ++j) { const f32x4 y = v[q][j] * rs * g[j]; o8[64 * j] = (unsigned long long)pk2(y.x, y.y) | ((unsigned long long)pk2(y.z, y.w) << 32); } }
      } }
    constexpr int I_IN = (DM / 64) * (INW / 32), I_PR = (1024 / 64) * (DM / 32), I_PA = (512 / 64) * (DM / 32), I_OUT = (DM / 64) * (DM / 32);
    (void)I_PR; (void)I_PA; (void)I_OUT;
    for (int it = gw; it < I_IN; it += NGW) p0_transpose_item<true>(F.w_in, DM, INW, F.Wt_in, DM, scr, it, F.lane);
}
__device__ __forceinline__ void p1_late_weights(Frame& F, int wfree, int nfree) {
    LAS float* scr = (LAS float*)(F.lds + RING_OFF + F.wave * 16384);
    constexpr int I_PR = (1024 / 64) * (DM / 32), I_PA = (512 / 64) * (DM / 32), I_OUT = (DM / 64) * (DM / 32);
    for (int it = wfree * NWAVES + F.wave; it < I_PR + I_PA + I_OUT; it += nfree * NWAVES) {
        int r = it;
        if (r < I_PR) { p0_transpose_item<false>(F.w_pr, 1024, DM, F.Wt_pr, 1536, scr, r, F.lane); continue; } r -= I_PR;
        if (r < I_PA) { p0_transpose_item<false>(F.w_pa, 512, DM, F.Wt_pr + 1024, 1536, scr, r, F.lane); continue; } r -= I_PA;
        p0_transpose_item<false>(F.w_out, DM, DM, F.Wt_out, DM, scr, r, F.lane);
    }
    __syncthreads();
}

__device__ __forceinline__ void p_touch(Frame& F, const float* p, size_t nfloats) {
    const size_t n4 = nfloats / 4, gt = (size_t)blockIdx.x * 512 + F.tid, NT = (size_t)F.G * 512;
    f32x4 a = (f32x4){0.f, 0.f, 0.f, 0.f};
    for (size_t i = gt; i < n4; i += NT * 8) {
        f32x4 v[8];
#pragma unroll
        for (int j = 0; j < 8; ++j) { const size_t k = i + j * NT; v[j] = (k < n4) ? *(const GAS f32x4*)(p + 4 * k) : (f32x4){0.f, 0.f, 0.f, 0.f}; }
#pragma unroll
        for (int j = 0; j < 8; ++j) a += v[j];
    }
    if (a[0] + a[1] + a[2] + a[3] == 1.2345e-30f) F.TB[3000] = a[0];
}
constexpr int RS_K = 272, RS_V = 528;
__device__ __forceinline__ float head_log2g(int h) { return log2f(1.0f - exp2f(-5.0f - (float)h)); }
__device__ __forceinline__ void ret_kv_unit(Frame& F, int u) {
    const int c = u & 63, h = (u >> 6) & 3, b = u >> 8;
    const int tid = F.tid, lane = F.lane, w = F.wave;
    LAS unsigned char* ks = F.lds; LAS unsigned char* vs = F.lds + 128 * RS_K;
    const bf16* Pr = F.P + (size_t)(b * TP + c * 128) * INW;
    const float l2g = head_log2g(h);
    { v4u kx[4], vx[8];
#pragma unroll
      for (int it = 0; it < 4; ++it) { const int id = tid + 512 * it, row = id >> 4, ch = id & 15; kx[it] = *(const GAS v4u*)(Pr + (size_t)row * INW + C_RK + h * 128 + ch * 8); }
#pragma unroll
      for (int it = 0; it < 8; ++it) { const int id = tid + 512 * it, row = id >> 5, ch = id & 31; vx[it] = *(const GAS v4u*)(Pr + (size_t)row * INW + C_RV + h * 256 + ch * 8); }
#pragma unroll
      for (int it = 0; it < 4; ++it) { const int id = tid + 512 * it, row = id >> 4, ch = id & 15; const v4u x = kx[it]; const float kd = fexp2((float)(127 - row) * l2g);
        v4u y; y.x = pk2(bflo(x.x) * kd, bfhi(x.x) * kd); y.y = pk2(bflo(x.y) * kd, bfhi(x.y) * kd); y.z = pk2(bflo(x.z) * kd, bfhi(x.z) * kd); y.w = pk2(bflo(x.w) * kd, bfhi(x.w) * kd);
        *(LAS v4u*)(ks + row * RS_K + ch * 16) = y; }
#pragma unroll
      for (int it = 0; it < 8; ++it) { const int id = tid + 512 * it, row = id >> 5, ch = id & 31; *(LAS v4u*)(vs + row * RS_V + ch * 16) = vx[it]; } }
    __syncthreads();
    const int g4 = lane >> 4, q4 = (lane & 15) >> 2, p4 = lane & 3, fr = lane & 15;
    f32x4 acc[8][2];
#pragma unroll
    for (int a = 0; a < 8; ++a) { acc[a][0] = (f32x4){0.f, 0.f, 0.f, 0.f}; acc[a][1] = (f32x4){0.f, 0.f, 0.f, 0.f}; }
#pragma unroll
    for (int s = 0; s < 4; ++s) {
        const int t0 = 32 * s + 8 * g4 + q4;
        bf16x8 vf[2];
#pragma unroll
        for (int j = 0; j < 2; ++j) { const LAS unsigned char* a = vs + t0 * RS_V + (32 * w + 16 * j + 4 * p4) * 2; vf[j] = cat8(vtr(a), vtr(a + 4 * RS_V)); }
#pragma unroll
        for (int i0 = 0; i0 < 8; i0 += 4) { s16x4 ka_[4], kb_[4];
#pragma unroll
            for (int i = 0; i < 4; ++i) { const LAS unsigned char* a = ks + t0 * RS_K + (16 * (i0 + i) + 4 * p4) * 2; ka_[i] = vtr(a); kb_[i] = vtr(a + 4 * RS_K); }
#pragma unroll
            for (int i = 0; i < 4; ++i) { const bf16x8 kf = cat8(ka_[i], kb_[i]); acc[i0 + i][0] = MFMA16(kf, vf[0], acc[i0 + i][0]); acc[i0 + i][1] = MFMA16(kf, vf[1], acc[i0 + i][1]); } }
    }
    bf16* dst = F.KV + (size_t)u * 32768;
#pragma unroll
    for (int i = 0; i < 8; ++i)
#pragma unroll
        for (int j = 0; j < 2; ++j) { v2u w2; w2.x = pk2(acc[i][j][0], acc[i][j][1]); w2.y = pk2(acc[i][j][2], acc[i][j][3]); *(GAS v2u*)(dst + (size_t)(32 * w + 16 * j + fr) * 128 + 16 * i + 4 * g4) = w2; }
    __syncthreads();
}

constexpr int RS_A = 144;
constexpr int ATT_ROWS = 272;
constexpr int ATT_UNITS = 3 * NB * 8 * 64;
struct AttnPre { v4u k[5], v[5]; bf16x8 q0, q1; };
__device__ __forceinline__ void attn_decode(int u, int& g, int& b, int& h, int& r, int& j0, int& dil) {
    const int blkcls = u & 63; h = (u >> 6) & 7; b = (u >> 9) & 1; g = u >> 10;
    dil = (g == 0) ? 1 : (g == 1 ? 4 : 16);
    const int nblk = 64 / dil; r = blkcls / nblk; j0 = (blkcls % nblk) * 128;
}
__device__ __forceinline__ void attn_prefetch(Frame& F, int u, AttnPre& R) {
    int g, b, h, r, j0, dil; attn_decode(u, g, b, h, r, j0, dil);
    const size_t cls0 = (size_t)(b * TP + r * (TP / dil));
    const bf16* Kb = F.APL + ((size_t)(24 + g * 8 + h) * MPAD + cls0) * 64 + (F.tid & 7) * 8; const bf16* Vb = Kb + (size_t)24 * MPAD * 64;
    const int rr0 = F.tid >> 3;
#pragma unroll
    for (int it = 0; it < 5; ++it) { int jk = j0 - 128 + rr0 + 64 * it; jk = jk < 0 ? 0 : jk; if (it == 4) jk = jk > j0 + 127 ? j0 + 127 : jk;
        R.k[it] = *(const GAS v4u*)(Kb + (size_t)jk * 64); R.v[it] = *(const GAS v4u*)(Vb + (size_t)jk * 64); }
    { const bf16* qp = F.APL + ((size_t)(g * 8 + h) * MPAD + cls0 + (j0 + 16 * F.wave + (F.lane & 15))) * 64 + 8 * (F.lane >> 4);
      R.q0 = *(const GAS bf16x8*)(qp); R.q1 = *(const GAS bf16x8*)(qp + 32); }
}
template <bool FINAL> __device__ __forceinline__ void attn_unit(Frame& F, int u, int unext, AttnPre& R) {
    int g, b, h, r, j0, dil; attn_decode(u, g, b, h, r, j0, dil);
    const int tid = F.tid, lane = F.lane, w = F.wave, fr = lane & 15, fq = lane >> 4;
    LAS unsigned char* ks = F.lds; LAS unsigned char* vs = F.lds + ATT_ROWS * RS_A; const LAS float* tb = (const LAS float*)(F.lds + 2 * ATT_ROWS * RS_A) + (g * 8 + h) * TBL_STRIDE;
#pragma unroll
    for (int it = 0; it < 5; ++it) { const int id = tid + 512 * it, rr = id >> 3, ch = id & 7;
        if (rr < ATT_ROWS) { *(LAS v4u*)(ks + rr * RS_A + ch * 16) = R.k[it]; *(LAS v4u*)(vs + rr * RS_A + ch * 16) = R.v[it]; } }
    const int tq = r + dil * (j0 + 16 * w + fr);
    const bf16x8 qf0 = R.q0, qf1 = R.q1;
    __syncthreads();
    v2u p1[4], p2[4], ag[4]; float la = 0.f, lb = 0.f;
    if constexpr (FINAL) { const size_t rowf = (size_t)b * TP + tq;
        const bf16* o1 = F.OG + ((size_t)1 * MP + rowf) * 512 + h * 64 + 4 * fq; const bf16* o2 = F.OG + ((size_t)2 * MP + rowf) * 512 + h * 64 + 4 * fq;
        const bf16* agp = F.P + rowf * INW + C_AG + h * 64 + 4 * fq;
#pragma unroll
        for (int d = 0; d < 4; ++d) { p1[d] = *(const GAS v2u*)(o1 + 16 * d); p2[d] = *(const GAS v2u*)(o2 + 16 * d); ag[d] = *(const GAS v2u*)(agp + 16 * d); }
        la = F.L[((size_t)1 * MP + rowf) * 8 + h]; lb = F.L[((size_t)2 * MP + rowf) * 8 + h];
        __builtin_amdgcn_sched_barrier(0); }
    if (unext >= 0) attn_prefetch(F, unext, R);
    const LAS float* tbl = tb + (16 + 128 + fr - 4 * fq);
    f32x4 p[10]; float lsum = 0.f;
#pragma unroll
    for (int n0 = 0; n0 < 9; n0 += 3) { bf16x8 k0[3], k1[3]; f32x4 s[3];
#pragma unroll
        for (int j = 0; j < 3; ++j) { const int n = n0 + j; const LAS unsigned char* ka = ks + (16 * w + 16 * n + fr) * RS_A + 16 * fq;
            k0[j] = *(const LAS bf16x8*)(ka); k1[j] = *(const LAS bf16x8*)(ka + 64);
            s[j] = (f32x4){tbl[-16 * n], tbl[-16 * n - 1], tbl[-16 * n - 2], tbl[-16 * n - 3]}; }
#pragma unroll
        for (int j = 0; j < 3; ++j) { s[j] = MFMA16(k0[j], qf0, s[j]); s[j] = MFMA16(k1[j], qf1, s[j]); }
#pragma unroll
        for (int j = 0; j < 3; ++j)
#pragma unroll
            for (int e = 0; e < 4; ++e) p[n0 + j][e] = __builtin_amdgcn_exp2f(s[j][e]);
    }
    if (j0 == 0) {
#pragma unroll
        for (int n = 0; n < 9; ++n)
#pragma unroll
            for (int e = 0; e < 4; ++e) { const int jk = 16 * w + 16 * n + 4 * fq + e - 128; if (jk < 0) p[n][e] = 0.f; }
    }
#pragma unroll
    for (int n = 0; n < 9; ++n) lsum += (p[n][0] + p[n][1]) + (p[n][2] + p[n][3]);
    p[9] = (f32x4){0.f, 0.f, 0.f, 0.f};
    f32x4 o[4];
#pragma unroll
    for (int d = 0; d < 4; ++d) o[d] = (f32x4){0.f, 0.f, 0.f, 0.f};
    const int q4 = (lane & 15) >> 2, p4 = lane & 3;
#pragma unroll
    for (int st = 0; st < 5; ++st) {
        const bf16x8 pf = pack8(p[2 * st][0], p[2 * st][1], p[2 * st][2], p[2 * st][3], p[2 * st + 1][0], p[2 * st + 1][1], p[2 * st + 1][2], p[2 * st + 1][3]);
        const LAS unsigned char* va = vs + (16 * w + 32 * st + 4 * fq + q4) * RS_A + 8 * p4;
        s16x4 va_[4], vb_[4];
#pragma unroll
        for (int d = 0; d < 4; ++d) { va_[d] = vtr(va + 32 * d); vb_[d] = vtr(va + 16 * RS_A + 32 * d); }
#pragma unroll
        for (int d = 0; d < 4; ++d) o[d] = MFMA16(cat8(va_[d], vb_[d]), pf, o[d]);
    }
    lsum += __shfl_xor(lsum, 16); lsum += __shfl_xor(lsum, 32);
    const size_t row = (size_t)b * TP + tq;
    if constexpr (!FINAL) {
        bf16* og = F.OG + ((size_t)g * MP + row) * 512 + h * 64 + 4 * fq;
#pragma unroll
        for (int d = 0; d < 4; ++d) { v2u w2; w2.x = pk2(o[d][0], o[d][1]); w2.y = pk2(o[d][2], o[d][3]); *(GAS v2u*)(og + 16 * d) = w2; }
        if (fq == 0) F.L[((size_t)g * MP + row) * 8 + h] = lsum;
    } else {
        const float lt = lsum + la + lb;
        const float il = frcp(lt);
        bf16* gb = F.GA + row * 1536 + 1024 + h * 64 + 4 * fq;
#pragma unroll
        for (int d = 0; d < 4; ++d) { v2u w2;
            w2.x = pk2((o[d][0] + bflo(p1[d].x) + bflo(p2[d].x)) * il * bflo(ag[d].x), (o[d][1] + bfhi(p1[d].x) + bfhi(p2[d].x)) * il * bfhi(ag[d].x));
            w2.y = pk2((o[d][2] + bflo(p1[d].y) + bflo(p2[d].y)) * il * bflo(ag[d].y), (o[d][3] + bfhi(p1[d].y) + bfhi(p2[d].y)) * il * bfhi(ag[d].y));
            *(GAS v2u*)(gb + 16 * d) = w2; }
    }
    __syncthreads();
}
template <bool FINAL> __device__ __forceinline__ void attn_phase(Frame& F, int ubase, int nunits, int nall, int nextra) {
    AttnPre R;
    { LAS f32x4* tb = (LAS f32x4*)(F.lds + 2 * ATT_ROWS * RS_A);
      const GAS f32x4* src = (const GAS f32x4*)(F.TB + TBG_OFF); f32x4 tv[3];
#pragma unroll
      for (int j = 0; j < 3; ++j) { const int i = F.tid + 512 * j; tv[j] = (i < 24 * TBL_STRIDE / 4) ? src[i] : (f32x4){0.f, 0.f, 0.f, 0.f}; }
#pragma unroll
      for (int j = 0; j < 3; ++j) { const int i = F.tid + 512 * j; if (i < 24 * TBL_STRIDE / 4) tb[i] = tv[j]; } }
    if (F.G == 256) {
        const int nk = nall + ((F.vcu >= 128) ? nextra : 0);
#define ATT_UK(k) (ubase + (((k) < nall) ? F.vcu + 256 * (k) : 256 * nall + (F.vcu - 128) + 128 * ((k) - nall)))
        AttnPre R2;
        if (nk > 0) attn_prefetch(F, ATT_UK(0), R);
        if (nk > 1) attn_prefetch(F, ATT_UK(1), R2);
        for (int k = 0; k < nk; k += 2) {
            attn_unit<FINAL>(F, ATT_UK(k), (k + 2 < nk) ? ATT_UK(k + 2) : -1, R);
            if (k + 1 < nk) attn_unit<FINAL>(F, ATT_UK(k + 1), (k + 3 < nk) ? ATT_UK(k + 3) : -1, R2);
        }
#undef ATT_UK
        return;
    }
    int u = F.vcu;
    if (u < nunits) attn_prefetch(F, ubase + u, R);
    for (; u < nunits; u += F.G) { const int un = (u + F.G < nunits) ? ubase + u + F.G : -1; attn_unit<FINAL>(F, ubase + u, un, R); }
}

__device__ __forceinline__ void samp_attn_unit(Frame& F, int u, int zl = 0) {
    const int half = u & 1, i = (u >> 1) & 3, b = u >> 3;
    const int w = F.wave, lane = F.lane + zl, hd = lane >> 3;
    const size_t srow = (size_t)b * ST + i;
    const bf16* pr = F.P + ((size_t)MP + srow) * INW;
    const float* c0 = F.c128; const float* c1 = F.c512; const float* c2 = F.c2048;
    const float* n0 = F.out + O_KVS0; const float* n1 = F.out + O_KVS1; const float* n2 = F.out + O_KVS2;
    f32x4 q[3][2];
#pragma unroll
    for (int g = 0; g < 3; ++g) { const v4u qw = *(const GAS v4u*)(F.APL + ((size_t)(g * 8 + hd) * MPAD + MP + srow) * 64 + (lane & 7) * 8);
        q[g][0] = (f32x4){bflo(qw.x), bfhi(qw.x), bflo(qw.y), bfhi(qw.y)}; q[g][1] = (f32x4){bflo(qw.z), bfhi(qw.z), bflo(qw.w), bfhi(qw.w)}; }
    f32x4 o0 = (f32x4){0.f, 0.f, 0.f, 0.f}, o1 = o0; float l = 0.f;
#pragma unroll 4
    for (int it = 0; it < 25; ++it) {
        const int pidx = half + 2 * w + 16 * it; const bool ok = pidx < 387; const int pc = ok ? pidx : 386;
        const int g = (pc >= 258) ? 2 : (pc >= 129 ? 1 : 0), m = pc - 129 * g;
        const int W = (g == 0) ? 128 : (g == 1 ? 512 : 2048), dil = (g == 0) ? 1 : (g == 1 ? 4 : 16);
        const int e = W + i - dil * m;
        const float* cg = (g == 0) ? c0 : (g == 1 ? c1 : c2); const float* ng = (g == 0) ? n0 : (g == 1 ? n1 : n2);
        const float* kr = ((e < W) ? cg + ((size_t)(b * W + e) * 2) * 512 : ng + ((size_t)(b * ST + (e - W)) * 2) * 512) + lane * 8;
        const f32x4 k0 = __builtin_nontemporal_load((const GAS f32x4*)kr), k1 = __builtin_nontemporal_load((const GAS f32x4*)(kr + 4)), v0 = __builtin_nontemporal_load((const GAS f32x4*)(kr + 512)), v1 = __builtin_nontemporal_load((const GAS f32x4*)(kr + 516));
        const float tbv = F.TB[(g * 8 + hd) * TB_STRIDE + m];
        const f32x4 qa = (g == 0) ? q[0][0] : (g == 1 ? q[1][0] : q[2][0]), qb = (g == 0) ? q[0][1] : (g == 1 ? q[1][1] : q[2][1]);
        float d = ((k0.x * qa.x + k0.y * qa.y) + (k0.z * qa.z + k0.w * qa.w)) + ((k1.x * qb.x + k1.y * qb.y) + (k1.z * qb.z + k1.w * qb.w));
        d += __shfl_xor(d, 1); d += __shfl_xor(d, 2); d += __shfl_xor(d, 4);
        const float p = ok ? __builtin_amdgcn_exp2f(d + tbv) : 0.f;
        o0 += v0 * p; o1 += v1 * p; l += p;
    }
    LAS float* xb = (LAS float*)F.lds;
    { LAS float* x = xb + (w * 64 + lane) * 9; x[0] = o0[0]; x[1] = o0[1]; x[2] = o0[2]; x[3] = o0[3]; x[4] = o1[0]; x[5] = o1[1]; x[6] = o1[2]; x[7] = o1[3]; x[8] = l; }
    __syncthreads();
    if (w == 0) { float s[9];
#pragma unroll
        for (int e = 0; e < 9; ++e) s[e] = 0.f;
#pragma unroll
        for (int ww = 0; ww < 8; ++ww) { const LAS float* x = xb + (ww * 64 + lane) * 9;
#pragma unroll
            for (int e = 0; e < 9; ++e) s[e] += x[e]; }
        float* og = F.OGS + ((size_t)half * MS + srow) * 512 + lane * 8;
        *(GAS f32x4*)og = (f32x4){s[0], s[1], s[2], s[3]}; *(GAS f32x4*)(og + 4) = (f32x4){s[4], s[5], s[6], s[7]};
        if ((lane & 7) == 0) F.LS[((size_t)half * MS + srow) * 8 + hd] = s[8]; }
    __syncthreads();
}

__device__ __forceinline__ void samp_ret_unit(Frame& F, int u) {
    const int b = u >> 2, h = u & 3, tid = F.tid;
    LAS float* qs = (LAS float*)F.lds;
    LAS float* ksm = qs + 512;
    LAS float* vsm = ksm + 512;
    LAS float* sc = vsm + 1024;
    LAS float* red = sc + 16;
    LAS float* st = red + 2048;
    const size_t row0 = (size_t)MP + b * ST;
    const float gam = 1.0f - exp2f(-5.0f - (float)h);
    { const int i = tid >> 7, d = tid & 127; const bf16* pr = F.P + (row0 + i) * INW; qs[tid] = bf2f(pr[C_RQ + h * 128 + d]); ksm[tid] = bf2f(pr[C_RK + h * 128 + d]); }
    for (int e = tid; e < 1024; e += 512) { const int i = e >> 8, d = e & 255; vsm[e] = bf2f(F.P[(row0 + i) * INW + C_RV + h * 256 + d]); }
    __syncthreads();
    if (tid < 16) { const int i = tid >> 2, j = tid & 3; float s = 0.f; for (int d = 0; d < 128; ++d) s += qs[i * 128 + d] * ksm[j * 128 + d]; sc[tid] = (j <= i) ? s * powf(gam, (float)(i - j)) : 0.f; }
    const int dv = tid & 255, half = tid >> 8;
    const float g1 = gam, g2 = gam * gam, g3 = g2 * gam, g4 = g2 * g2;
    float acc[4] = {0.f, 0.f, 0.f, 0.f};
    const float v0 = vsm[dv], v1 = vsm[256 + dv], v2 = vsm[512 + dv], v3 = vsm[768 + dv];
    const float* s0p = F.state + ((size_t)(b * 4 + h) * 128) * 256 + dv; float* snp = F.out + O_RSS + ((size_t)(b * 4 + h) * 128) * 256 + dv;
#pragma unroll 1
    for (int k0 = 0; k0 < 64; k0 += 16) { float sv[16];
#pragma unroll
        for (int k = 0; k < 16; ++k) sv[k] = __builtin_nontemporal_load(s0p + (size_t)(half * 64 + k0 + k) * 256);
#pragma unroll
        for (int k = 0; k < 16; ++k) { const int dk = half * 64 + k0 + k; const float s0 = sv[k];
            acc[0] += qs[dk] * s0; acc[1] += qs[128 + dk] * s0; acc[2] += qs[256 + dk] * s0; acc[3] += qs[384 + dk] * s0;
            __builtin_nontemporal_store(g4 * s0 + g3 * ksm[dk] * v0 + g2 * ksm[128 + dk] * v1 + g1 * ksm[256 + dk] * v2 + ksm[384 + dk] * v3, snp + (size_t)dk * 256); } }
#pragma unroll
    for (int i = 0; i < 4; ++i) red[(half * 4 + i) * 256 + dv] = acc[i];
    __syncthreads();
    float ov[2];
#pragma unroll
    for (int ii = 0; ii < 2; ++ii) { const int i = 2 * half + ii; float o = powf(gam, (float)(i + 1)) * (red[i * 256 + dv] + red[(4 + i) * 256 + dv]);
        o += sc[i * 4 + 0] * v0 + sc[i * 4 + 1] * v1 + sc[i * 4 + 2] * v2 + sc[i * 4 + 3] * v3; ov[ii] = o; }
    const int wv = F.wave;
    { const float s0 = wave_sum(ov[0]), s1 = wave_sum(ov[1]); if (F.lane == 0) { st[wv * 4 + 0] = s0; st[wv * 4 + 1] = s1; } }
    __syncthreads();
    const int wb = half * 4;
    const float mean0 = (st[(wb + 0) * 4 + 0] + st[(wb + 1) * 4 + 0] + st[(wb + 2) * 4 + 0] + st[(wb + 3) * 4 + 0]) * (1.f / 256.f);
    const float mean1 = (st[(wb + 0) * 4 + 1] + st[(wb + 1) * 4 + 1] + st[(wb + 2) * 4 + 1] + st[(wb + 3) * 4 + 1]) * (1.f / 256.f);
    const float d0 = ov[0] - mean0, d1 = ov[1] - mean1;
    { const float s0 = wave_sum(d0 * d0), s1 = wave_sum(d1 * d1); if (F.lane == 0) { st[wv * 4 + 2] = s0; st[wv * 4 + 3] = s1; } }
    __syncthreads();
    const float var0 = (st[(wb + 0) * 4 + 2] + st[(wb + 1) * 4 + 2] + st[(wb + 2) * 4 + 2] + st[(wb + 3) * 4 + 2]) * (1.f / 256.f);
    const float var1 = (st[(wb + 0) * 4 + 3] + st[(wb + 1) * 4 + 3] + st[(wb + 2) * 4 + 3] + st[(wb + 3) * 4 + 3]) * (1.f / 256.f);
    const float gn = F.ret_norm[h * 256 + dv];
#pragma unroll
    for (int ii = 0; ii < 2; ++ii) { const int i = 2 * half + ii; const float y = (ii == 0 ? d0 : d1) * (1.0f / sqrtf((ii == 0 ? var0 : var1) + EPSF)) * gn;
        const float rg = bf2f(F.P[(row0 + i) * INW + C_RG + h * 256 + dv]);
        F.GA[(row0 + i) * 1536 + h * 256 + dv] = (bf16)f2bf(rg * y); }
    __syncthreads();
}

__device__ __forceinline__ void p4_scan_combine(Frame& F) {
    const int gt = blockIdx.x * (NWAVES * 64) + F.tid, NGT = F.G * NWAVES * 64;
    for (int e2 = gt; e2 < 8 * 16384; e2 += NGT) {
        const int bh = e2 >> 14, idx = (e2 & 16383) * 2, h = bh & 3;
        const float gam = 1.0f - exp2f(-5.0f - (float)h); const float cd = powf(gam, 128.0f);
        const bf16* kv = F.KV + (size_t)bh * 64 * 32768 + idx; bf16* sc = F.SC + (size_t)bh * 64 * 32768 + idx;
        float s0 = 0.f, s1 = 0.f;
#pragma unroll 1
        for (int c0 = 0; c0 < NCH; c0 += 16) { unsigned kq[16];
#pragma unroll
            for (int c = 0; c < 16; ++c) kq[c] = *(const GAS unsigned*)(kv + (size_t)(c0 + c) * 32768);
#pragma unroll
            for (int c = 0; c < 16; ++c) { *(GAS unsigned*)(sc + (size_t)(c0 + c) * 32768) = pk2(s0, s1); s0 = s0 * cd + bflo(kq[c]); s1 = s1 * cd + bfhi(kq[c]); } }
        const int dv = idx >> 7, dk = idx & 127;
        float* o = F.out + O_RSP + (size_t)bh * 32768; o[(size_t)dk * 256 + dv] = s0; o[(size_t)(dk + 1) * 256 + dv] = s1;
    }
    const int gw = F.vcu * NWAVES + F.wave, NGW = F.G * NWAVES, lane = F.lane;
    for (int s = gw; s < MS; s += NGW) {
        const int hh = lane >> 3; const float il = 1.0f / (F.LS[(size_t)s * 8 + hh] + F.LS[((size_t)MS + s) * 8 + hh]);
        const float* p0 = F.OGS + (size_t)s * 512 + lane * 8; const float* p1 = p0 + (size_t)MS * 512;
        const f32x4 a0 = *(const GAS f32x4*)p0 + *(const GAS f32x4*)p1, a1 = *(const GAS f32x4*)(p0 + 4) + *(const GAS f32x4*)(p1 + 4);
        const size_t r = (size_t)MP + s;
        const v4u agw = *(const GAS v4u*)(F.P + r * INW + C_AG + lane * 8);
        v4u w; w.x = pk2(bflo(agw.x) * a0[0] * il, bfhi(agw.x) * a0[1] * il); w.y = pk2(bflo(agw.y) * a0[2] * il, bfhi(agw.y) * a0[3] * il);
        w.z = pk2(bflo(agw.z) * a1[0] * il, bfhi(agw.z) * a1[1] * il); w.w = pk2(bflo(agw.w) * a1[2] * il, bfhi(agw.w) * a1[3] * il);
        *(GAS v4u*)(F.GA + r * 1536 + 1024 + lane * 8) = w;
    }
}

template <bool MERGE>
__device__ __forceinline__ void samp_micro_unit(Frame& F, int u) {
    const int lane = F.lane, w = F.wave, fr = lane & 15, fq = lane >> 4, tid = F.tid;
    const int rt = u & 7, cs = u >> 3;
    constexpr int K = MERGE ? 1536 : 1024;
    const bf16* Ap = (MERGE ? F.GA : F.MG) + (size_t)(MP + 16 * rt + fr) * K + 8 * fq + 128 * w;
    const bf16* Bp = (MERGE ? F.Wt_pr : F.Wt_out) + (size_t)(32 * cs + fr) * K + 8 * fq + 128 * w;
    v4u af[4], b0[4], b1[4];
#pragma unroll
    for (int s = 0; s < 4; ++s) { af[s] = *(const GAS v4u*)(Ap + 32 * s); b0[s] = *(const GAS v4u*)(Bp + 32 * s); b1[s] = *(const GAS v4u*)(Bp + (size_t)16 * K + 32 * s); }
    v4u ag[2], c0[2], c1[2]; unsigned gw[4]; f32x4 xr;
    if constexpr (MERGE) {
        const bf16* Aq = Ap - 128 * w + 1024 + 64 * w; const bf16* Bq = Bp - 128 * w + 1024 + 64 * w;
#pragma unroll
        for (int s = 0; s < 2; ++s) { ag[s] = *(const GAS v4u*)(Aq + 32 * s); c0[s] = *(const GAS v4u*)(Bq + 32 * s); c1[s] = *(const GAS v4u*)(Bq + (size_t)16 * K + 32 * s); }
        const unsigned char* gp = (const unsigned char*)F.P + (size_t)(MP + 16 * rt + fr) * (INW * 2) + GATE_OFF + 32 * cs + 4 * fq;
        gw[0] = *(const GAS unsigned*)gp; gw[1] = *(const GAS unsigned*)(gp + 16); gw[2] = *(const GAS unsigned*)(gp + 1024); gw[3] = *(const GAS unsigned*)(gp + 1040);
    } else {
        if (tid < 128) xr = *(const GAS f32x4*)(F.xs + (size_t)(16 * rt + fr) * DM + 32 * cs + 16 * (tid >> 6) + 4 * fq);
    }
    f32x4 a0 = (f32x4){0.f, 0.f, 0.f, 0.f}, a1 = a0;
#pragma unroll
    for (int s = 0; s < 4; ++s) { const bf16x8 y = __builtin_bit_cast(bf16x8, af[s]); a0 = MFMA16(__builtin_bit_cast(bf16x8, b0[s]), y, a0); a1 = MFMA16(__builtin_bit_cast(bf16x8, b1[s]), y, a1); }
    if constexpr (MERGE) {
        f32x4 e0 = (f32x4){0.f, 0.f, 0.f, 0.f}, e1 = e0;
#pragma unroll
        for (int s = 0; s < 2; ++s) { const bf16x8 y = __builtin_bit_cast(bf16x8, ag[s]); e0 = MFMA16(__builtin_bit_cast(bf16x8, c0[s]), y, e0); e1 = MFMA16(__builtin_bit_cast(bf16x8, c1[s]), y, e1); }
#pragma unroll
        for (int r = 0; r < 4; ++r) {
            a0[r] = (a0[r] * (float)((gw[0] >> (8 * r)) & 0xffu) + e0[r] * (float)((gw[2] >> (8 * r)) & 0xffu)) * (1.0f / 255.0f);
            a1[r] = (a1[r] * (float)((gw[1] >> (8 * r)) & 0xffu) + e1[r] * (float)((gw[3] >> (8 * r)) & 0xffu)) * (1.0f / 255.0f); }
    }
    LAS unsigned char* red = F.lds;
    *(LAS f32x4*)(red + ((w * 2 + 0) * 64 + lane) * 16) = a0;
    *(LAS f32x4*)(red + ((w * 2 + 1) * 64 + lane) * 16) = a1;
    __syncthreads();
    if (tid < 128) {
        const int t = tid >> 6;
        f32x4 sm = *(const LAS f32x4*)(red + (t * 64 + lane) * 16);
#pragma unroll
        for (int ww = 1; ww < 8; ++ww) sm += *(const LAS f32x4*)(red + ((ww * 2 + t) * 64 + lane) * 16);
        const size_t o = (size_t)(MP + 16 * rt + fr) * DM + 32 * cs + 16 * t + 4 * fq;
        if constexpr (MERGE) { v2u y; y.x = pk2(sm[0], sm[1]); y.y = pk2(sm[2], sm[3]); *(GAS v2u*)(F.MG + o) = y; }
        else { *(GAS f32x4*)(F.out + o) = xr + sm; }
    }
    __syncthreads();
}

__device__ __forceinline__ void ret_out_unit(Frame& F, int u) {
    const int c = u & 63, h = (u >> 6) & 3, b = u >> 8;
    const int tid = F.tid, lane = F.lane, w = F.wave, fr = lane & 15, fq = lane >> 4;
    LAS unsigned char* ks = F.lds; LAS unsigned char* vs = F.lds + 128 * RS_K; LAS unsigned char* s0 = vs + 128 * RS_V;
    const size_t row0 = (size_t)b * TP + c * 128;
    const bf16* Pr = F.P + row0 * INW;
    const bf16* scg = F.SC + (size_t)u * 32768;
    const float l2g = head_log2g(h);
    v4u s1r[4];
    { v4u kx[4], s0x[4], vx[8];
#pragma unroll
      for (int it = 0; it < 4; ++it) { const int id = tid + 512 * it, row = id >> 4, ch = id & 15;
        kx[it] = *(const GAS v4u*)(Pr + (size_t)row * INW + C_RK + h * 128 + ch * 8); s0x[it] = *(const GAS v4u*)(scg + (size_t)row * 128 + ch * 8); s1r[it] = *(const GAS v4u*)(scg + (size_t)(128 + row) * 128 + ch * 8); }
#pragma unroll
      for (int it = 0; it < 8; ++it) { const int id = tid + 512 * it, row = id >> 5, ch = id & 31; vx[it] = *(const GAS v4u*)(Pr + (size_t)row * INW + C_RV + h * 256 + ch * 8); }
#pragma unroll
      for (int it = 0; it < 4; ++it) { const int id = tid + 512 * it, row = id >> 4, ch = id & 15; *(LAS v4u*)(ks + row * RS_K + ch * 16) = kx[it]; *(LAS v4u*)(s0 + row * RS_K + ch * 16) = s0x[it]; }
#pragma unroll
      for (int it = 0; it < 8; ++it) { const int id = tid + 512 * it, row = id >> 5, ch = id & 31; *(LAS v4u*)(vs + row * RS_V + ch * 16) = vx[it]; } }
    const int tq = 16 * w + fr;
    const bf16* qp = Pr + (size_t)tq * INW + C_RQ + h * 128 + 8 * fq;
    bf16x8 qf[4], qd[4];
    const float qdec = fexp2((float)(tq + 1) * l2g);
#pragma unroll
    for (int s = 0; s < 4; ++s) { const v4u x = *(const GAS v4u*)(qp + 32 * s); qf[s] = __builtin_bit_cast(bf16x8, x);
        v4u y; y.x = pk2(bflo(x.x) * qdec, bfhi(x.x) * qdec); y.y = pk2(bflo(x.y) * qdec, bfhi(x.y) * qdec); y.z = pk2(bflo(x.z) * qdec, bfhi(x.z) * qdec); y.w = pk2(bflo(x.w) * qdec, bfhi(x.w) * qdec);
        qd[s] = __builtin_bit_cast(bf16x8, y); }
    __syncthreads();
    f32x4 pt[8];
#pragma unroll
    for (int n = 0; n < 8; ++n) {
        f32x4 sa = (f32x4){0.f, 0.f, 0.f, 0.f};
        if (n <= w) {
            const LAS unsigned char* ka = ks + (16 * n + fr) * RS_K + 16 * fq;
            bf16x8 kf[4];
#pragma unroll
            for (int kk = 0; kk < 4; ++kk) kf[kk] = *(const LAS bf16x8*)(ka + 64 * kk);
#pragma unroll
            for (int kk = 0; kk < 4; ++kk) sa = MFMA16(kf[kk], qf[kk], sa);
#pragma unroll
            for (int e = 0; e < 4; ++e) { const int diff = tq - (16 * n + 4 * fq + e); sa[e] = (diff >= 0) ? sa[e] * fexp2((float)diff * l2g) : 0.f; }
        }
        pt[n] = sa;
    }
    __syncthreads();
#pragma unroll
    for (int it = 0; it < 4; ++it) { const int id = tid + 512 * it, row = id >> 4, ch = id & 15; *(LAS v4u*)(ks + row * RS_K + ch * 16) = s1r[it]; }
    f32x4 o[16];
#pragma unroll
    for (int d = 0; d < 16; ++d) o[d] = (f32x4){0.f, 0.f, 0.f, 0.f};
    const int q4 = (lane & 15) >> 2, p4 = lane & 3;
#pragma unroll
    for (int st = 0; st < 4; ++st) {
        if (2 * st <= w) {
            const bf16x8 pf = pack8(pt[2 * st][0], pt[2 * st][1], pt[2 * st][2], pt[2 * st][3], pt[2 * st + 1][0], pt[2 * st + 1][1], pt[2 * st + 1][2], pt[2 * st + 1][3]);
            const LAS unsigned char* va = vs + (32 * st + 4 * fq + q4) * RS_V + 8 * p4;
#pragma unroll
            for (int d0 = 0; d0 < 16; d0 += 4) { s16x4 va_[4], vb_[4];
#pragma unroll
                for (int d = 0; d < 4; ++d) { va_[d] = vtr(va + 32 * (d0 + d)); vb_[d] = vtr(va + 16 * RS_V + 32 * (d0 + d)); }
#pragma unroll
                for (int d = 0; d < 4; ++d) o[d0 + d] = MFMA16(cat8(va_[d], vb_[d]), pf, o[d0 + d]); }
        }
    }
    __syncthreads();
#pragma unroll
    for (int d0 = 0; d0 < 16; d0 += 2) { bf16x8 sf[2][4];
#pragma unroll
        for (int d = 0; d < 2; ++d) { const LAS unsigned char* sa = ((d0 + d < 8) ? s0 : ks) + (16 * ((d0 + d) & 7) + fr) * RS_K + 16 * fq;
#pragma unroll
            for (int s = 0; s < 4; ++s) sf[d][s] = *(const LAS bf16x8*)(sa + 64 * s); }
#pragma unroll
        for (int d = 0; d < 2; ++d)
#pragma unroll
            for (int s = 0; s < 4; ++s) o[d0 + d] = MFMA16(sf[d][s], qd[s], o[d0 + d]); }
    float sm = 0.f;
#pragma unroll
    for (int d = 0; d < 16; ++d) sm += (o[d][0] + o[d][1]) + (o[d][2] + o[d][3]);
    sm += __shfl_xor(sm, 16); sm += __shfl_xor(sm, 32);
    const float mean = sm * (1.f / 256.f); float vq = 0.f;
#pragma unroll
    for (int d = 0; d < 16; ++d) { o[d] = o[d] - mean; vq += (o[d][0] * o[d][0] + o[d][1] * o[d][1]) + (o[d][2] * o[d][2] + o[d][3] * o[d][3]); }
    vq += __shfl_xor(vq, 16); vq += __shfl_xor(vq, 32);
    const float rstd = frsq(vq * (1.f / 256.f) + EPSF);
    const bf16* rgp = Pr + (size_t)tq * INW + C_RG + h * 256 + 4 * fq; const float* gnp = F.ret_norm + h * 256 + 4 * fq;
    bf16* gap = F.GA + (row0 + tq) * 1536 + h * 256 + 4 * fq;
#pragma unroll
    for (int hf = 0; hf < 2; ++hf) { v2u rgv[8]; f32x4 gnv[8];
#pragma unroll
        for (int d = 0; d < 8; ++d) { rgv[d] = *(const GAS v2u*)(rgp + 16 * (8 * hf + d)); gnv[d] = *(const GAS f32x4*)(gnp + 16 * (8 * hf + d)); }
#pragma unroll
        for (int d8 = 0; d8 < 8; ++d8) { const int d = 8 * hf + d8; const v2u rg = rgv[d8]; const f32x4 gn = gnv[d8];
            v2u y; y.x = pk2(o[d][0] * rstd * gn.x * bflo(rg.x), o[d][1] * rstd * gn.y * bfhi(rg.x));
            y.y = pk2(o[d][2] * rstd * gn.z * bflo(rg.y), o[d][3] * rstd * gn.w * bfhi(rg.y));
            *(GAS v2u*)(gap + 16 * d) = y; } }
    __syncthreads();
}
#ifndef MK_N_LAUNCHES
#define MK_N_LAUNCHES 1
#endif
constexpr int N_PHASES = 9;
#ifndef REP_PHASE
#define REP_PHASE -1
#endif
struct Args { const float* in[15]; float* out; unsigned char* ws; int ph_lo, ph_hi, use_bar, pad; };
__global__ void __launch_bounds__(NWAVES * 64, 2) mk_fwd(Args args) {
    extern __shared__ __attribute__((aligned(16))) unsigned char lds[];
    Frame F;
    F.lds = (LAS unsigned char*)lds;
    F.MISC = (volatile LAS unsigned*)(F.lds + MISC_OFF);
    F.tid = threadIdx.x; F.lane = F.tid & 63; F.wave = __builtin_amdgcn_readfirstlane(F.tid >> 6);
    F.G = gridDim.x; { const int bx = blockIdx.x; F.vcu = (F.G % 8 == 0) ? (bx % 8) * (F.G / 8) + bx / 8 : bx; }
    unsigned char* ws = args.ws;
    F.ctl = (gu32*)(ws + WS_CTL);
    F.xp = args.in[0]; F.xs = args.in[1]; F.c128 = args.in[2]; F.c512 = args.in[3]; F.c2048 = args.in[4]; F.state = args.in[5]; F.w_norm = args.in[6]; F.w_in = args.in[7];
    F.q_norm = args.in[8]; F.k_norm = args.in[9]; F.rel_bias = args.in[10]; F.ret_norm = args.in[11]; F.w_pr = args.in[12]; F.w_pa = args.in[13]; F.w_out = args.in[14];
    F.out = args.out;
    F.Wt_in = (bf16*)(ws + WS_WIN); F.Wt_pr = (bf16*)(ws + WS_WPR); F.Wt_pa = (bf16*)(ws + WS_WPA); F.Wt_out = (bf16*)(ws + WS_WOUT);
    F.XB = (bf16*)(ws + WS_XB); F.P = (bf16*)(ws + WS_P); F.SC = (bf16*)(ws + WS_SC); F.GA = (bf16*)(ws + WS_GA); F.GB = (bf16*)(ws + WS_GB); F.MG = (bf16*)(ws + WS_MG); F.APL = (bf16*)(ws + WS_APL);
    F.TB = (float*)(ws + WS_TB); F.KV = (bf16*)(ws + WS_KV); F.OGS = (float*)(ws + WS_OGS); F.LS = (float*)(ws + WS_LS); F.OG = (bf16*)(ws + WS_OG); F.L = (float*)(ws + WS_L); F.ROPE = (f32x2*)(ws + WS_ROPE);
    for (int u = F.tid; u < (LDS_BYTES - LDSCTL_OFF) / 4; u += NWAVES * 64) ((LAS unsigned*)(F.lds + LDSCTL_OFF))[u] = 0u;
    __syncthreads();
    XcdBarrier bar; bar.bar = (unsigned*)(F.ctl + CW_BAR); bar.x = 0; bar.st = nullptr;
    if (args.use_bar) bar = xcd_barrier_post((unsigned*)(F.ctl + CW_BAR), F.MISC + 8);
    const int lo = args.ph_lo, hi = args.ph_hi;
#define IN(k) (lo <= (k) && (k) < hi)
#if REP_PHASE == 99
#define SEAM(k) do { if (IN(k) && ((k) + 1 < hi)) { xcd_barrier(bar); xcd_barrier(bar); } } while (0)
#else
#define SEAM(k) do { if (IN(k) && ((k) + 1 < hi)) xcd_barrier(bar); } while (0)
#endif

#ifndef P1_ROT
#define P1_ROT 8
#endif
#ifndef P1_ALIGN
#define P1_ALIGN true
#endif
#define PH1() do { { LAS float* gl = (LAS float*)(F.lds + GAINS_OFF); if (F.tid < 64) gl[F.tid] = F.q_norm[F.tid] * (0.125f * 1.4426950408889634f); else if (F.tid < 128) gl[F.tid] = F.k_norm[F.tid - 64]; __syncthreads(); } \
        pg8::EpiInProj E{F.P, F.out, (const pg8::f32x4*)F.ROPE, F.APL}; \
        for (int u = blockIdx.x; u < INW / 64; u += F.G) pg8::gemm128_direct<DM, pg8::EpiInProj>(F.lds, F.XB + (size_t)MP * DM, F.Wt_in, MP / 256, u, E); \
        if (F.G > INW / 64) { if ((int)blockIdx.x >= INW / 64) p1_late_weights(F, (int)blockIdx.x - INW / 64, F.G - INW / 64); } else p1_late_weights(F, (int)blockIdx.x, F.G); \
        pg8::Gemm g{F.XB, F.Wt_in, MP, INW, DM}; pg8::StaticOrder S; S.init(MP, INW, F.G, (int)blockIdx.x, P1_ROT);     \
        pg8::gemm_phase<pg8::EpiInProj, pg8::StaticOrder, P1_ALIGN, true>(F.lds + RING_OFF, g, S, E); } while (0)
#define PH3() do { for (int u = F.vcu; u < 128; u += F.G) samp_ret_unit(F, u); \
        for (int u = F.vcu; u < 256; u += F.G) samp_attn_unit(F, u); \
        for (int u = blockIdx.x; u < 512; u += F.G) ret_kv_unit(F, u); \
        attn_phase<false>(F, 1024, 2048, 7, 2); } while (0)
#define PH5() do { for (int u = blockIdx.x; u < 512; u += F.G) ret_out_unit(F, u); } while (0)
#define PH6() do { pg8::EpiMerge E{F.MG, DM, (const unsigned char*)F.P + GATE_OFF, (size_t)INW * 2, MR}; \
        for (int u = blockIdx.x; u < 256; u += F.G) samp_micro_unit<true>(F, u); \
        pg8::Gemm g{F.GA, F.Wt_pr, MP, DM, 1536}; pg8::StaticOrder S; S.init(MP, DM, F.G, (int)blockIdx.x); \
        pg8::gemm_phase<pg8::EpiMerge, pg8::StaticOrder, true, true>(F.lds + RING_OFF, g, S, E); } while (0)
#define PH7() do { } while (0)
#define PH8() do { pg8::EpiResidual E{F.xp, F.xs, F.out, DM, MP, MR}; \
        for (int u = blockIdx.x; u < 256; u += F.G) samp_micro_unit<false>(F, u); \
        pg8::Gemm g{F.MG, F.Wt_out, MP, DM, DM}; pg8::StaticOrder S; S.init(MP, DM, F.G, (int)blockIdx.x); \
        pg8::gemm_phase<pg8::EpiResidual, pg8::StaticOrder, true, true>(F.lds + RING_OFF, g, S, E); } while (0)
#define PH6_8() do { PH6(); \
        pg8::f32x4 xacc[2][2][4][2]; \
        { pg8::EpiResidual E7{F.xp, F.xs, F.out, DM, MP, MR}; pg8::StaticOrder S7; S7.init(MP, DM, F.G, (int)blockIdx.x); pg8::Unit u7; S7.next(0, u7); \
          E7.init(xacc, u7, F.wave >> 2, F.wave & 3, F.lane & 15, F.lane >> 4); } \
        xcd_barrier(bar); \
        { pg8::EpiResidual E8{F.xp, F.xs, F.out, DM, MP, MR}; pg8::StaticOrder S8; S8.init(MP, DM, F.G, (int)blockIdx.x); pg8::Gemm g8{F.MG, F.Wt_out, MP, DM, DM}; \
          pg8::gemm_phase<pg8::EpiResidual, pg8::StaticOrder, true, true, true>(F.lds + RING_OFF, g8, S8, E8, xacc); \
          for (int u = blockIdx.x; u < 16; u += F.G) pg8::gemm128_direct<DM, pg8::EpiResidual>(F.lds, F.MG + (size_t)MP * DM, F.Wt_out, MP / 256, u, E8); } } while (0)
    if (IN(0)) { p0_prologue(F);
#if REP_PHASE == 0
        p0_prologue(F);
#endif
    } SEAM(0);
#if MK_N_LAUNCHES == 1 && REP_PHASE == -1
    if (IN(1)) {   LAS float* gl = (LAS float*)(F.lds + GAINS_OFF); if (F.tid < 64) gl[F.tid] = F.q_norm[F.tid] * (0.125f * 1.4426950408889634f); else if (F.tid < 128) gl[F.tid] = F.k_norm[F.tid - 64]; __syncthreads();
        pg8::EpiInProj E{F.P, F.out, (const pg8::f32x4*)F.ROPE, F.APL};
        for (int u = blockIdx.x; u < INW / 64; u += F.G) pg8::gemm128_direct<DM, pg8::EpiInProj>(F.lds, F.XB + (size_t)MP * DM, F.Wt_in, MP / 256, u, E);
        if (F.G > INW / 64) { if ((int)blockIdx.x >= INW / 64) p1_late_weights(F, (int)blockIdx.x - INW / 64, F.G - INW / 64); } else p1_late_weights(F, (int)blockIdx.x, F.G);
        xcd_split_arrive(bar, 0);
        pg8::Gemm g{F.XB, F.Wt_in, MP, INW, DM}; pg8::StaticOrder S; S.init(MP, INW, F.G, (int)blockIdx.x, P1_ROT);
        pg8::gemm_phase<pg8::EpiInProj, pg8::StaticOrder, P1_ALIGN, true>(F.lds + RING_OFF, g, S, E); }
    if (IN(3)) {
    xcd_split_arrive(bar, 1);
    xcd_split_wait(bar, 0);
    for (int u = F.vcu; u < 256; u += F.G) samp_attn_unit(F, u);
    for (int u = F.vcu; u < 128; u += F.G) samp_ret_unit(F, u);
    xcd_split_wait(bar, 1);
    for (int u = blockIdx.x; u < 512; u += F.G) ret_kv_unit(F, u);
    xcd_split_arrive(bar, 2);
    attn_phase<false>(F, 1024, 2048, 7, 2);
    xcd_split_arrive(bar, 3);
    xcd_split_wait(bar, 2);
    p4_scan_combine(F);
    xcd_split_arrive(bar, 4);
    xcd_split_wait(bar, 3);
    attn_phase<true>(F, 0, 1024, 4, 0);
    xcd_split_wait(bar, 4);
    PH5(); }
    if (IN(6)) {
    xcd_split_arrive(bar, 5);
    for (int u = blockIdx.x; u < 256; u += F.G) samp_micro_unit<true>(F, u);
    xcd_split_arrive(bar, 6);
    xcd_split_wait(bar, 5);
    {   pg8::EpiMerge E{F.MG, DM, (const unsigned char*)F.P + GATE_OFF, (size_t)INW * 2, MR};
        pg8::Gemm g{F.GA, F.Wt_pr, MP, DM, 1536}; pg8::StaticOrder S; S.init(MP, DM, F.G, (int)blockIdx.x);
        pg8::gemm_phase<pg8::EpiMerge, pg8::StaticOrder, true, true>(F.lds + RING_OFF, g, S, E); } }
    if (IN(8)) {
    xcd_split_arrive(bar, 7);
    xcd_split_wait(bar, 6);
    for (int u = blockIdx.x; u < 256; u += F.G) samp_micro_unit<false>(F, u);
    {   pg8::EpiResidual E{F.xp, F.xs, F.out, DM, MP, MR};
        pg8::Gemm g{F.MG, F.Wt_out, MP, DM, DM}; pg8::StaticOrder S; S.init(MP, DM, F.G, (int)blockIdx.x);
        pg8::f32x4 xacc[2][2][4][2];
        { pg8::Unit u0; if (S.next(0, u0)) E.init(xacc, u0, F.wave >> 2, F.wave & 3, F.lane & 15, F.lane >> 4); }
        xcd_split_wait(bar, 7);
        pg8::gemm_phase<pg8::EpiResidual, pg8::StaticOrder, true, true, true>(F.lds + RING_OFF, g, S, E, xacc); } }
#else
    if (IN(1)) {
#if REP_PHASE == 15
        { pg8::EpiPlainLine EN{F.P, INW}; pg8::Gemm g{F.XB, F.Wt_in, MP, INW, DM}; pg8::StaticOrder S; S.init(MP, INW, F.G, (int)blockIdx.x);
          pg8::gemm_phase<pg8::EpiPlainLine, pg8::StaticOrder, true, true, false, true>(F.lds + RING_OFF, g, S, EN); }
#endif
#if REP_PHASE == 14
        { pg8::EpiPlainFull EN{F.P, INW}; pg8::Gemm g{F.XB, F.Wt_in, MP, INW, DM}; pg8::StaticOrder S; S.init(MP, INW, F.G, (int)blockIdx.x);
          pg8::gemm_phase<pg8::EpiPlainFull, pg8::StaticOrder, true, true>(F.lds + RING_OFF, g, S, EN); }
#endif
#if REP_PHASE == 13
        { pg8::EpiPlain EN{F.P, INW, MR}; pg8::Gemm g{F.XB, F.Wt_in, MP, INW, DM}; pg8::StaticOrder S; S.init(MP, INW, F.G, (int)blockIdx.x);
          pg8::gemm_phase<pg8::EpiPlain, pg8::StaticOrder, true, true, false, true>(F.lds + RING_OFF, g, S, EN); }
#endif
#if REP_PHASE == 12
        { pg8::EpiScratch EN{F.MG + (size_t)blockIdx.x * 65536}; pg8::Gemm g{F.XB, F.Wt_in, MP, INW, DM}; pg8::StaticOrder S; S.init(MP, INW, F.G, (int)blockIdx.x);
          pg8::gemm_phase<pg8::EpiScratch, pg8::StaticOrder, true, true>(F.lds + RING_OFF, g, S, EN); }
#endif
#if REP_PHASE == 11
        { pg8::EpiNull EN; pg8::Gemm g{F.XB, F.Wt_in, MP, INW, DM}; pg8::StaticOrder S; S.init(MP, INW, F.G, (int)blockIdx.x);
          pg8::gemm_phase<pg8::EpiNull, pg8::StaticOrder, true, true>(F.lds + RING_OFF, g, S, EN); }
#endif
        PH1();
#if REP_PHASE == 1
        PH1();
#endif
    } SEAM(1);
    if (IN(3)) { PH3();
#if REP_PHASE == 3
        PH3();
#endif
#if REP_PHASE == 31
        attn_phase<false>(F, 1024, 2048, 7, 2);
#endif
#if REP_PHASE == 32
        for (int u = blockIdx.x; u < 128; u += F.G) samp_ret_unit(F, u);
        for (int u = blockIdx.x; u < 256; u += F.G) samp_attn_unit(F, u);
#endif
#if REP_PHASE == 34
        for (int u = F.vcu; u < 256; u += F.G) samp_attn_unit(F, u);
#endif
#if REP_PHASE == 35
        for (int u = F.vcu; u < 128; u += F.G) samp_ret_unit(F, u);
#endif
#if REP_PHASE == 33
        for (int u = blockIdx.x; u < 512; u += F.G) ret_kv_unit(F, u);
#endif
    } SEAM(3);
    if (IN(4)) { p4_scan_combine(F); attn_phase<true>(F, 0, 1024, 4, 0);
#if REP_PHASE == 4
        p4_scan_combine(F); attn_phase<true>(F, 0, 1024, 4, 0);
#endif
#if REP_PHASE == 41
        p4_scan_combine(F);
#endif
#if REP_PHASE == 42
        attn_phase<true>(F, 0, 1024, 4, 0);
#endif
#if REP_PHASE == 43
        attn_phase<false>(F, 0, 1024, 4, 0);
#endif
#if REP_PHASE == 44
        attn_phase<false>(F, 1024, 1024, 4, 0);
#endif
    } SEAM(4);
    if (IN(5)) { PH5();
#if REP_PHASE == 5
        PH5();
#endif
    } SEAM(5);
#if REP_PHASE == 6
    if (IN(6)) { PH6(); } SEAM(6);
    if (IN(8)) { PH8(); } xcd_barrier(bar);
    if (IN(6)) { PH6(); } SEAM(6);
    if (IN(8)) { PH8(); }
#elif REP_PHASE == 81
    if (IN(6)) { PH6(); } SEAM(6);
    if (IN(8)) { PH8(); PH8(); }
#elif REP_PHASE == 63
    if (IN(6)) { { pg8::EpiMerge E{F.MG, DM, (const unsigned char*)F.P + GATE_OFF, (size_t)INW * 2, MR};
        for (int u = blockIdx.x; u < 32; u += F.G) pg8::gemm128_half<1536, 1024, pg8::EpiMerge>(F.lds, F.GA + (size_t)MP * 1536, 1536, F.Wt_pr, 1536, MP / 256, u, E); }
        PH6(); } SEAM(6);
    if (IN(8)) { { pg8::EpiResidual E{F.xp, F.xs, F.out, DM, MP, MR};
        for (int u = blockIdx.x; u < 32; u += F.G) pg8::gemm128_half<DM, 0, pg8::EpiResidual>(F.lds, F.MG + (size_t)MP * DM, DM, F.Wt_out, DM, MP / 256, u, E); }
        PH8(); }
#else
    if (IN(6)) { PH6(); } SEAM(6);
    if (IN(8)) { PH8(); }
#endif
#endif
#undef IN
#undef SEAM
}

extern "C" void kernel_launch(void* const* d_in, const int* in_sizes, int n_in, void* d_out, int out_size, void* d_ws, size_t ws_size, hipStream_t stream) {
    static int grid = 0;
    if (grid == 0) {
        if (n_in != 15 || (size_t)out_size != O_END || ws_size < WS_END) { fprintf(stderr, "kernel_launch: unexpected shapes: n_in %d out %d ws %zu\n", n_in, out_size, ws_size); grid = -1; return; }
        int dev = 0, cus = 0;
        if (hipGetDevice(&dev) != hipSuccess || hipDeviceGetAttribute(&cus, hipDeviceAttributeMultiprocessorCount, dev) != hipSuccess) { grid = -1; return; }
        if (hipFuncSetAttribute((const void*)mk_fwd, hipFuncAttributeMaxDynamicSharedMemorySize, LDS_BYTES) != hipSuccess) { fprintf(stderr, "kernel_launch: hipFuncSetAttribute failed\n"); grid = -1; return; }
        int per_cu = 0;
        if (hipOccupancyMaxActiveBlocksPerMultiprocessor(&per_cu, (const void*)mk_fwd, NWAVES * 64, LDS_BYTES) != hipSuccess || per_cu < 1) fprintf(stderr, "kernel_launch: occupancy query says %d per CU\n", per_cu);
        (void)hipGetLastError();
        grid = cus;
    }
    if (grid < 0) return;
    if (hipMemsetAsync((char*)d_ws + WS_CTL, 0, CTL_ZERO_BYTES, stream) != hipSuccess) return;
    Args a{};
    for (int i = 0; i < 15; ++i) a.in[i] = (const float*)d_in[i];
    a.out = (float*)d_out; a.ws = (unsigned char*)d_ws;
    if (MK_N_LAUNCHES == 1) { a.ph_lo = 0; a.ph_hi = N_PHASES; a.use_bar = 1; hipLaunchKernelGGL(mk_fwd, dim3(grid), dim3(NWAVES * 64), LDS_BYTES, stream, a); }
    else { for (int p = 0; p < N_PHASES; ++p) { a.ph_lo = p; a.ph_hi = p + 1; a.use_bar = 0; hipLaunchKernelGGL(mk_fwd, dim3(grid), dim3(NWAVES * 64), LDS_BYTES, stream, a); } }
}
```

Before: 668.6 us.

## Drop APL permuted buffer, vectorize gate I/O, prefetch retention KV, fold sigmoid into weights

Removes the separate APL permuted layout for dilated-attention q/k/v, so those are written straight into the projection buffer P. Gate columns of the input weights are pre-scaled by -log2(e), so the epilogue computes the sigmoid as exp2 plus reciprocal and packs to u8 with cvt_pk_u8. Gate and merge loads and stores are widened to 128-bit using permlane16_swap. Retention KV loads are software-prefetched for the next unit, the rope table is reused across rows of a fragment, prologue work is redistributed across waves, and a new sample-combine step is added. Debug DBL duplication hooks are also added. The risk is that attention kernels now read strided rows from P instead of the compact APL layout.

```diff
diff --git a/kernel.hip b/kernel.hip
--- a/kernel.hip
+++ b/kernel.hip
@@ -32,15 +32,13 @@
 constexpr size_t WS_L = 669 * MiB;
 constexpr size_t WS_OGS = 671 * MiB;
 constexpr size_t WS_LS = WS_OGS + 768 * 1024;
-constexpr size_t WS_APL = 672 * MiB;
-constexpr size_t WS_END = 820 * MiB;
+constexpr size_t WS_END = 672 * MiB;
 constexpr int CW_TMO = 0, CW_CODE = 1, CW_BAR = 4096;
 constexpr int LDS_BYTES = 147456;
 constexpr int LDSCTL_OFF = 146944, MISC_OFF = LDSCTL_OFF + 320;
 constexpr int RING_OFF = 0;
 constexpr int GAINS_OFF = 146432;
 
-__host__ __device__ __forceinline__ int apl_row(int r, int lg) { return (r < MP) ? ((r & ~(TP - 1)) | ((r & ((1 << lg) - 1)) << (13 - lg)) | ((r & (TP - 1)) >> lg)) : r; }
 #define GAS __attribute__((address_space(1)))
 #define LAS __attribute__((address_space(3)))
 typedef unsigned short bf16;
@@ -360,6 +358,27 @@
     __device__ __forceinline__ void mid(f32x4 (&acc)[2][2][4][2], const Unit& u, int wr, int wc, int fr, int fq, int msel_) const {
         const int msel = msel_ < 0 ? -1 : (msel_ & 15), bsel = msel_ < 0 ? -1 : ((msel_ >> 4) - 1);
         const int row0 = u.pm * BM + wr * 64 + fr, col0 = u.pn * BM + wc * 32 + 8 * fq;
+        if (msel_ < 0) {
+            const int wcol = u.pn * BM + wc * 32 + HALF * (fq & 1) + 16 * (fq >> 1);
+#pragma unroll
+            for (int ai = 0; ai < 2; ++ai) { if (u.pm * BM + ai * HALF >= nrow) continue;
+                u32x4 gaw[4], gbw[4];
+#pragma unroll
+                for (int m = 0; m < 4; ++m) { const size_t r = (size_t)(row0 + ai * HALF + m * 16); gaw[m] = *(const u32x4*)(G + r * ldg + wcol); gbw[m] = *(const u32x4*)(G + r * ldg + 1024 + wcol); }
+#pragma unroll
+                for (int m = 0; m < 4; ++m) {
+                    unsigned aw[2][2] = {{gaw[m].x, gaw[m].y}, {gaw[m].z, gaw[m].w}}, bw[2][2] = {{gbw[m].x, gbw[m].y}, {gbw[m].z, gbw[m].w}};
+#pragma unroll
+                    for (int n = 0; n < 2; ++n) { { auto r_ = __builtin_amdgcn_permlane16_swap(aw[0][n], aw[1][n], false, false); aw[0][n] = r_[0]; aw[1][n] = r_[1]; }
+                                                  { auto r_ = __builtin_amdgcn_permlane16_swap(bw[0][n], bw[1][n], false, false); bw[0][n] = r_[0]; bw[1][n] = r_[1]; } }
+#pragma unroll
+                    for (int bj = 0; bj < 2; ++bj)
+#pragma unroll
+                        for (int n = 0; n < 2; ++n)
+#pragma unroll
+                            for (int q = 0; q < 4; ++q) acc[ai][bj][m][n][q] *= (float)((aw[bj][n] >> (8 * q)) & 0xffu) * __builtin_amdgcn_rcpf((float)((bw[bj][n] >> (8 * q)) & 0xffu)); } }
+            return;
+        }
 #pragma unroll
         for (int ai = 0; ai < 2; ++ai) { if (u.pm * BM + ai * HALF >= nrow) continue;
             u32x2 ga_[4][2], gb_[4][2];
@@ -380,6 +399,28 @@
     __device__ __forceinline__ void run(const f32x4 (&acc)[2][2][4][2], const Unit& u, int wr, int wc, int fr, int fq, int msel_) const {
         const int msel = msel_ < 0 ? -1 : (msel_ & 15), bsel = msel_ < 0 ? -1 : ((msel_ >> 4) - 1);
         const int row0 = u.pm * BM + wr * 64 + fr, col0 = u.pn * BM + wc * 32 + 8 * fq;
+        if (msel_ < 0) {
+            const int wcol = u.pn * BM + wc * 32 + HALF * (fq & 1) + 16 * (fq >> 1);
+#pragma unroll
+            for (int ai = 0; ai < 2; ++ai) { if (u.pm * BM + ai * HALF >= nrow) continue;
+                u32x4 gbw[4];
+#pragma unroll
+                for (int m = 0; m < 4; ++m) { const size_t r = (size_t)(row0 + ai * HALF + m * 16); gbw[m] = *(const u32x4*)(G + r * ldg + 1024 + wcol); }
+#pragma unroll
+                for (int m = 0; m < 4; ++m) { const size_t r = (size_t)(row0 + ai * HALF + m * 16); bf16_t* rowp = O + r * ldc + col0;
+                    unsigned bw[2][2] = {{gbw[m].x, gbw[m].y}, {gbw[m].z, gbw[m].w}};
+#pragma unroll
+                    for (int n = 0; n < 2; ++n) { auto r_ = __builtin_amdgcn_permlane16_swap(bw[0][n], bw[1][n], false, false); bw[0][n] = r_[0]; bw[1][n] = r_[1]; }
+#pragma unroll
+                    for (int bj = 0; bj < 2; ++bj) { float o[8];
+#pragma unroll
+                        for (int n = 0; n < 2; ++n)
+#pragma unroll
+                            for (int q = 0; q < 4; ++q) o[4 * n + q] = acc[ai][bj][m][n][q] * ((float)((bw[bj][n] >> (8 * q)) & 0xffu) * (1.0f / 255.0f));
+                        u32x4 w; w.x = cvt_pk_bf16(o[0], o[1]); w.y = cvt_pk_bf16(o[2], o[3]); w.z = cvt_pk_bf16(o[4], o[5]); w.w = cvt_pk_bf16(o[6], o[7]);
+                        *(u32x4*)(rowp + bj * HALF) = w; } } }
+            return;
+        }
 #pragma unroll
         for (int ai = 0; ai < 2; ++ai) { if (u.pm * BM + ai * HALF >= nrow) continue;
             u32x2 gb_[4][2];
@@ -430,7 +471,7 @@
 };
 struct EpiInProj {
     static constexpr bool PERM = true, AFTER_DRAIN = false; static constexpr int MIDK = 0; static constexpr bool HAS_INIT = false;
-    bf16_t* P; float* out; const f32x4* rope; bf16_t* APL;
+    bf16_t* P; float* out; const f32x4* rope;
     __device__ __forceinline__ void operator()(const f32x4 (&acc)[2][2][4][2], const Unit& u, int wr, int wc, int fr, int fq) const { run(acc, u, wr, wc, fr, fq, -1); }
     __device__ __forceinline__ void run(const f32x4 (&acc)[2][2][4][2], const Unit& u, int wr, int wc, int fr, int fq, int msel) const {
         const int pn = u.pn, rowbase = u.pm * BM + wr * 64 + fr;
@@ -441,21 +482,24 @@
 #pragma unroll
             for (int ai = 0; ai < 2; ++ai) { if (u.pm * BM + ai * HALF >= MR) continue;
 #pragma unroll
-              for (int mp = 0; mp < 2; ++mp) {
-                f32x4 t1[2][4], t2[2][4];
-#pragma unroll
-                for (int mm = 0; mm < 2; ++mm) { const int m = 2 * mp + mm; if (msel >= 0 && m != msel) continue; const int r = rowbase + ai * HALF + m * 16;
+              for (int mp = 0; mp < 2 - ai; ++mp) { const int mlo = 2 * mp, mhi = (ai == 0) ? 2 * mp + 2 : 4;
+                f32x4 t1[4], t2[4][4];
+                { const int r0 = rowbase + ai * HALF; const int pos0 = (r0 < MP) ? (r0 & (TP - 1)) : 16384; const f32x4* c1 = rope + (size_t)(pos0 >> 7) * 32 + (jb >> 1);
+#pragma unroll
+                  for (int q = 0; q < 4; ++q) t1[q] = c1[q]; }
+#pragma unroll
+                for (int m = 0; m < 4; ++m) { if (m < mlo || m >= mhi) continue; if (msel >= 0 && m != msel) continue; const int r = rowbase + ai * HALF + m * 16;
                     const int pos = (r < MP) ? (r & (TP - 1)) : (16384 + ((r - MP) & 3));
-                    const f32x4* c1 = rope + (size_t)(pos >> 7) * 32 + (jb >> 1); const f32x4* c2 = rope + (size_t)(129 + (pos & 127)) * 32 + (jb >> 1);
-#pragma unroll
-                    for (int q = 0; q < 4; ++q) { t1[mm][q] = c1[q]; t2[mm][q] = c2[q]; } }
-#pragma unroll
-                for (int mm = 0; mm < 2; ++mm) { const int m = 2 * mp + mm; if (msel >= 0 && m != msel) continue; const int r = rowbase + ai * HALF + m * 16;
+                    const f32x4* c2 = rope + (size_t)(129 + (pos & 127)) * 32 + (jb >> 1);
+#pragma unroll
+                    for (int q = 0; q < 4; ++q) t2[m][q] = c2[q]; }
+#pragma unroll
+                for (int m = 0; m < 4; ++m) { if (m < mlo || m >= mhi) continue; if (msel >= 0 && m != msel) continue; const int r = rowbase + ai * HALF + m * 16;
                     float o1[8], o2[8];
 #pragma unroll
                     for (int n = 0; n < 2; ++n) { const f32x4 a = acc[ai][0][m][n] * sc, b = acc[ai][1][m][n] * sc;
 #pragma unroll
-                        for (int hp = 0; hp < 2; ++hp) { const f32x4 u1 = t1[mm][2 * n + hp], u2 = t2[mm][2 * n + hp];
+                        for (int hp = 0; hp < 2; ++hp) { const f32x4 u1 = t1[2 * n + hp], u2 = t2[m][2 * n + hp];
                             const float ca = u1[0] * u2[0] - u1[1] * u2[1], sa = u1[1] * u2[0] + u1[0] * u2[1], cb = u1[2] * u2[2] - u1[3] * u2[3], sb = u1[3] * u2[2] + u1[2] * u2[3];
                             o1[4 * n + 2 * hp] = a[2 * hp] * ca - b[2 * hp] * sa; o2[4 * n + 2 * hp] = a[2 * hp] * sa + b[2 * hp] * ca;
                             o1[4 * n + 2 * hp + 1] = a[2 * hp + 1] * cb - b[2 * hp + 1] * sb; o2[4 * n + 2 * hp + 1] = a[2 * hp + 1] * sb + b[2 * hp + 1] * cb; } }
@@ -485,7 +529,7 @@
                         for (int n = 0; n < 2; ++n) { const f32x4 x = acc[ai][bj][m][n]; ss += (x[0] * x[0] + x[1] * x[1]) + (x[2] * x[2] + x[3] * x[3]); }
                     ss += __shfl_xor(ss, 16); ss += __shfl_xor(ss, 32);
                     const float rs = __builtin_amdgcn_rsqf(ss * (1.0f / 64.0f) + EPSF);
-                    bf16_t* dp = APL + ((size_t)((isk ? 24 : 0) + hd) * MPAD + apl_row(r, 2 * g)) * 64 + 8 * fq;
+                    bf16_t* dp = P + (size_t)r * INW + (isk ? C_AK : C_AQ) + hd * 64 + 8 * fq;
                     float* kvp = nullptr;
                     if (isk) { if (r < MP) { const int b = r >> 13, t = r & (TP - 1); if (t >= TP - win) kvp = out + okp + ((size_t)(b * win + (t - (TP - win))) * 2) * 512 + h * 64 + 8 * fq; }
                                else { kvp = out + oks + ((size_t)(r - MP) * 2) * 512 + h * 64 + 8 * fq; } }
@@ -500,22 +544,26 @@
             for (int ai = 0; ai < 2; ++ai) { if (u.pm * BM + ai * HALF >= MR) continue;
 #pragma unroll
                 for (int m = 0; m < 4; ++m) { if (msel >= 0 && m != msel) continue; const int r = rowbase + ai * HALF + m * 16; unsigned char* rowp = (unsigned char*)(P + (size_t)r * INW) + GATE_OFF + gc0;
-#pragma unroll
-                    for (int bj = 0; bj < 2; ++bj) { unsigned w[2];
-#pragma unroll
-                        for (int n = 0; n < 2; ++n) { const f32x4 v = acc[ai][bj][m][n]; unsigned q[4];
-#pragma unroll
-                            for (int e = 0; e < 4; ++e) { const float s = sigm(v[e]) * 255.0f + 0.5f; unsigned t = (unsigned)s; q[e] = t < 1u ? 1u : t; }
-                            w[n] = q[0] | (q[1] << 8) | (q[2] << 16) | (q[3] << 24); }
-                        u32x2 ww; ww.x = w[0]; ww.y = w[1]; *(u32x2*)(rowp + bj * 32) = ww; } } }
+                    unsigned w[2][2];
+#pragma unroll
+                    for (int bj = 0; bj < 2; ++bj)
+#pragma unroll
+                        for (int n = 0; n < 2; ++n) { const f32x4 v = acc[ai][bj][m][n]; unsigned pk = 0u;
+#pragma unroll
+                            for (int e = 0; e < 4; ++e) { const float d = __builtin_fmaf(__builtin_amdgcn_exp2f(v[e]), 1.0f / 255.0f, 1.0f / 255.0f);
+                                pk = __builtin_amdgcn_cvt_pk_u8_f32(fmaxf(__builtin_amdgcn_rcpf(d), 1.0f), e, pk); }
+                            w[bj][n] = pk; }
+#pragma unroll
+                    for (int n = 0; n < 2; ++n) { auto r_ = __builtin_amdgcn_permlane16_swap(w[0][n], w[1][n], false, false); w[0][n] = r_[0]; w[1][n] = r_[1]; }
+                    u32x4 ww; ww.x = w[0][0]; ww.y = w[0][1]; ww.z = w[1][0]; ww.w = w[1][1];
+                    *(u32x4*)(rowp - 8 * fq + 32 * (fq & 1) + 16 * (fq >> 1)) = ww; } }
         } else {
             const bool isv = (pn >= 24 && pn < 30), issilu = (pn >= 8 && pn < 12) || pn == 30 || pn == 31;
             const int col0 = pn * BM + wc * 64 + 8 * fq;
 #pragma unroll
             for (int ai = 0; ai < 2; ++ai) { if (u.pm * BM + ai * HALF >= MR) continue;
 #pragma unroll
-                for (int m = 0; m < 4; ++m) { if (msel >= 0 && m != msel) continue; const int r = rowbase + ai * HALF + m * 16;
-                    bf16_t* rowp = isv ? APL + ((size_t)(48 + (pn - 24) * 4 + wc) * MPAD + apl_row(r, 2 * (((pn - 24) * 4 + wc) >> 3))) * 64 + 8 * fq : P + (size_t)r * INW + col0;
+                for (int m = 0; m < 4; ++m) { if (msel >= 0 && m != msel) continue; const int r = rowbase + ai * HALF + m * 16; bf16_t* rowp = P + (size_t)r * INW + col0;
 #pragma unroll
                     for (int bj = 0; bj < 2; ++bj) { f32x4 v0 = acc[ai][bj][m][0], v1 = acc[ai][bj][m][1];
                         if (issilu) {
@@ -760,12 +808,13 @@
     float* out;
     bf16 *Wt_in, *Wt_pr, *Wt_pa, *Wt_out, *XB, *P, *SC, *GA, *GB, *MG;
     float *TB, *L, *OGS, *LS;
-    bf16 *OG, *KV, *APL;
+    bf16 *OG, *KV;
     f32x2* ROPE;
 };
 
 template <bool MAP> __device__ __forceinline__ void p0_transpose_item(const float* W, int K, int N, bf16* WT, int ldw, LAS float* scr, int item, int lane) {
     const int nblk = N / 32, kb = item / nblk, nb = item % nblk, k0 = 64 * kb, n0 = 32 * nb;
+    const float wsc = (MAP && n0 >= C_GA) ? -1.4426950408889634f : 1.0f;
     f32x4 x[8];
 #pragma unroll
     for (int i = 0; i < 8; ++i) x[i] = __builtin_nontemporal_load((const GAS f32x4*)(W + (size_t)(k0 + 8 * i + (lane >> 3)) * N + n0 + 4 * (lane & 7)));
@@ -775,7 +824,7 @@
     const int c = lane & 7;
 #pragma unroll
     for (int j = 0; j < 4; ++j) { const int n = (lane >> 3) + 8 * j; const LAS float* s = scr + (8 * c) * 33 + n;
-        v4u o; o.x = pk2(s[0 * 33], s[1 * 33]); o.y = pk2(s[2 * 33], s[3 * 33]); o.z = pk2(s[4 * 33], s[5 * 33]); o.w = pk2(s[6 * 33], s[7 * 33]);
+        v4u o; o.x = pk2(s[0 * 33] * wsc, s[1 * 33] * wsc); o.y = pk2(s[2 * 33] * wsc, s[3 * 33] * wsc); o.z = pk2(s[4 * 33] * wsc, s[5 * 33] * wsc); o.w = pk2(s[6 * 33] * wsc, s[7 * 33] * wsc);
         const int drow = MAP ? pg8::inproj_rowmap(n0 + n) : (n0 + n);
         *(GAS v4u*)(WT + (size_t)drow * ldw + k0 + 8 * c) = o; }
     LDS_WAIT(); asm volatile("" ::: "memory");
@@ -788,8 +837,8 @@
 __device__ __forceinline__ void p0_prologue(Frame& F) {
     LAS float* scr = (LAS float*)(F.lds + RING_OFF + F.wave * 16384);
     const int gw = F.vcu * NWAVES + F.wave, NGW = F.G * NWAVES;
-    { const int e = gw * 64 + F.lane;
-      if (e < (129 + 128) * 64) { const int p = e >> 6, j = e & 63; const double inv = pow(10000.0, -(double)j / 64.0);
+    { const int e = (gw - 1073) * 64 + F.lane;
+      if (gw >= 1073 && e < (129 + 128) * 64) { const int p = e >> 6, j = e & 63; const double inv = pow(10000.0, -(double)j / 64.0);
           const double ang = (p < 129) ? (double)(128 * p) * inv : (double)(p - 129) * inv; F.ROPE[e] = (f32x2){(float)cos(ang), (float)sin(ang)}; } }
     const int gwb = gw - 1024;
     if (gwb >= 0 && gwb * 64 < 24 * 129) {
@@ -807,7 +856,10 @@
     { const GAS f32x4* gr = (const GAS f32x4*)F.w_norm + F.lane; f32x4 g[4];
 #pragma unroll
       for (int j = 0; j < 4; ++j) g[j] = gr[64 * j];
-      for (int m0 = gw * 4; m0 < MR; m0 += NGW * 4) {
+      const bool placed = NGW >= 1362; const int lim = placed ? MP : MR;
+      const int nmain = (gw * 4 < lim) ? (lim - gw * 4 + NGW * 4 - 1) / (NGW * 4) : 0;
+      const int nst = nmain + ((placed && gw >= 1330 && gw < 1330 + MS / 4) ? 1 : 0);
+      for (int s_ = 0; s_ < nst; ++s_) { const int m0 = (s_ < nmain) ? gw * 4 + s_ * NGW * 4 : MP + 4 * (gw - 1330);
         f32x4 v[4][4];
 #pragma unroll
         for (int q = 0; q < 4; ++q) { const int m = m0 + q; const float* xrow = (m < MP) ? F.xp + (size_t)m * DM : F.xs + (size_t)(m - MP) * DM; const GAS f32x4* xr = (const GAS f32x4*)xrow + F.lane;
@@ -852,24 +904,29 @@
 }
 constexpr int RS_K = 272, RS_V = 528;
 __device__ __forceinline__ float head_log2g(int h) { return log2f(1.0f - exp2f(-5.0f - (float)h)); }
-__device__ __forceinline__ void ret_kv_unit(Frame& F, int u) {
-    const int c = u & 63, h = (u >> 6) & 3, b = u >> 8;
+struct RkvPre { v4u kx[4], vx[8]; };
+__device__ __forceinline__ void ret_kv_load(Frame& F, int u, RkvPre& R) {
+    const int c = u & 63, h = (u >> 6) & 3, b = u >> 8, tid = F.tid;
+    const bf16* Pr = F.P + (size_t)(b * TP + c * 128) * INW;
+#pragma unroll
+    for (int it = 0; it < 4; ++it) { const int id = tid + 512 * it, row = id >> 4, ch = id & 15; R.kx[it] = *(const GAS v4u*)(Pr + (size_t)row * INW + C_RK + h * 128 + ch * 8); }
+#pragma unroll
+    for (int it = 0; it < 8; ++it) { const int id = tid + 512 * it, row = id >> 5, ch = id & 31; R.vx[it] = *(const GAS v4u*)(Pr + (size_t)row * INW + C_RV + h * 256 + ch * 8); }
+}
+__device__ __forceinline__ void ret_kv_unit(Frame& F, int u, int unext, RkvPre& R) {
+    const int h = (u >> 6) & 3;
     const int tid = F.tid, lane = F.lane, w = F.wave;
     LAS unsigned char* ks = F.lds; LAS unsigned char* vs = F.lds + 128 * RS_K;
-    const bf16* Pr = F.P + (size_t)(b * TP + c * 128) * INW;
     const float l2g = head_log2g(h);
-    { v4u kx[4], vx[8];
-#pragma unroll
-      for (int it = 0; it < 4; ++it) { const int id = tid + 512 * it, row = id >> 4, ch = id & 15; kx[it] = *(const GAS v4u*)(Pr + (size_t)row * INW + C_RK + h * 128 + ch * 8); }
-#pragma unroll
-      for (int it = 0; it < 8; ++it) { const int id = tid + 512 * it, row = id >> 5, ch = id & 31; vx[it] = *(const GAS v4u*)(Pr + (size_t)row * INW + C_RV + h * 256 + ch * 8); }
-#pragma unroll
-      for (int it = 0; it < 4; ++it) { const int id = tid + 512 * it, row = id >> 4, ch = id & 15; const v4u x = kx[it]; const float kd = fexp2((float)(127 - row) * l2g);
+    {
+#pragma unroll
+      for (int it = 0; it < 4; ++it) { const int id = tid + 512 * it, row = id >> 4, ch = id & 15; const v4u x = R.kx[it]; const float kd = fexp2((float)(127 - row) * l2g);
         v4u y; y.x = pk2(bflo(x.x) * kd, bfhi(x.x) * kd); y.y = pk2(bflo(x.y) * kd, bfhi(x.y) * kd); y.z = pk2(bflo(x.z) * kd, bfhi(x.z) * kd); y.w = pk2(bflo(x.w) * kd, bfhi(x.w) * kd);
         *(LAS v4u*)(ks + row * RS_K + ch * 16) = y; }
 #pragma unroll
-      for (int it = 0; it < 8; ++it) { const int id = tid + 512 * it, row = id >> 5, ch = id & 31; *(LAS v4u*)(vs + row * RS_V + ch * 16) = vx[it]; } }
-    __syncthreads();
+      for (int it = 0; it < 8; ++it) { const int id = tid + 512 * it, row = id >> 5, ch = id & 31; *(LAS v4u*)(vs + row * RS_V + ch * 16) = R.vx[it]; } }
+    __syncthreads();
+    if (unext >= 0) ret_kv_load(F, unext, R);
     const int g4 = lane >> 4, q4 = (lane & 15) >> 2, p4 = lane & 3, fr = lane & 15;
     f32x4 acc[8][2];
 #pragma unroll
@@ -889,9 +946,13 @@
     }
     bf16* dst = F.KV + (size_t)u * 32768;
 #pragma unroll
-    for (int i = 0; i < 8; ++i)
-#pragma unroll
-        for (int j = 0; j < 2; ++j) { v2u w2; w2.x = pk2(acc[i][j][0], acc[i][j][1]); w2.y = pk2(acc[i][j][2], acc[i][j][3]); *(GAS v2u*)(dst + (size_t)(32 * w + 16 * j + fr) * 128 + 16 * i + 4 * g4) = w2; }
+    for (int i = 0; i < 8; i += 2)
+#pragma unroll
+        for (int j = 0; j < 2; ++j) { unsigned y0x = pk2(acc[i][j][0], acc[i][j][1]), y0y = pk2(acc[i][j][2], acc[i][j][3]), y1x = pk2(acc[i + 1][j][0], acc[i + 1][j][1]), y1y = pk2(acc[i + 1][j][2], acc[i + 1][j][3]);
+            { auto r_ = __builtin_amdgcn_permlane16_swap(y0x, y1x, false, false); y0x = r_[0]; y1x = r_[1]; }
+            { auto r_ = __builtin_amdgcn_permlane16_swap(y0y, y1y, false, false); y0y = r_[0]; y1y = r_[1]; }
+            v4u w4; w4.x = y0x; w4.y = y0y; w4.z = y1x; w4.w = y1y;
+            *(GAS v4u*)(dst + (size_t)(32 * w + 16 * j + fr) * 128 + 16 * (i + (g4 & 1)) + 8 * (g4 >> 1)) = w4; }
     __syncthreads();
 }
 
@@ -906,14 +967,15 @@
 }
 __device__ __forceinline__ void attn_prefetch(Frame& F, int u, AttnPre& R) {
     int g, b, h, r, j0, dil; attn_decode(u, g, b, h, r, j0, dil);
-    const size_t cls0 = (size_t)(b * TP + r * (TP / dil));
-    const bf16* Kb = F.APL + ((size_t)(24 + g * 8 + h) * MPAD + cls0) * 64 + (F.tid & 7) * 8; const bf16* Vb = Kb + (size_t)24 * MPAD * 64;
-    const int rr0 = F.tid >> 3;
+    static_assert(INW * 2 == 5 << 12, "row pitch of P");
+    const GAS unsigned char* Pb = (const GAS unsigned char*)(F.P + (size_t)(b * TP) * INW + g * 512 + h * 64);
+    const GAS unsigned char* Kb = Pb + C_AK * 2; const GAS unsigned char* Vb = Pb + C_AV * 2; const GAS unsigned char* Qb = Pb + C_AQ * 2;
+    const int rr0 = F.tid >> 3, lg = 2 * g; const unsigned lo = (unsigned)(F.tid & 7) * 16u;
 #pragma unroll
     for (int it = 0; it < 5; ++it) { int jk = j0 - 128 + rr0 + 64 * it; jk = jk < 0 ? 0 : jk; if (it == 4) jk = jk > j0 + 127 ? j0 + 127 : jk;
-        R.k[it] = *(const GAS v4u*)(Kb + (size_t)jk * 64); R.v[it] = *(const GAS v4u*)(Vb + (size_t)jk * 64); }
-    { const bf16* qp = F.APL + ((size_t)(g * 8 + h) * MPAD + cls0 + (j0 + 16 * F.wave + (F.lane & 15))) * 64 + 8 * (F.lane >> 4);
-      R.q0 = *(const GAS bf16x8*)(qp); R.q1 = *(const GAS bf16x8*)(qp + 32); }
+        const unsigned rw = (unsigned)(r + (jk << lg)), off = __umul24(rw, (unsigned)(INW * 2)) + lo;        R.k[it] = *(const GAS v4u*)(Kb + off); R.v[it] = *(const GAS v4u*)(Vb + off); }
+    { const int tq = r + ((j0 + 16 * F.wave + (F.lane & 15)) << lg); const unsigned tw = (unsigned)tq, off = __umul24(tw, (unsigned)(INW * 2)) + ((unsigned)(F.lane >> 4) * 16u);
+      R.q0 = *(const GAS bf16x8*)(Qb + off); R.q1 = *(const GAS bf16x8*)(Qb + off + 64); }
 }
 template <bool FINAL> __device__ __forceinline__ void attn_unit(Frame& F, int u, int unext, AttnPre& R) {
     int g, b, h, r, j0, dil; attn_decode(u, g, b, h, r, j0, dil);
@@ -925,12 +987,13 @@
     const int tq = r + dil * (j0 + 16 * w + fr);
     const bf16x8 qf0 = R.q0, qf1 = R.q1;
     __syncthreads();
-    v2u p1[4], p2[4], ag[4]; float la = 0.f, lb = 0.f;
+    const int wofs = 16 * (fq & 1) + 8 * (fq >> 1);
+    v4u pw1[2], pw2[2], agw[2]; float la = 0.f, lb = 0.f;
     if constexpr (FINAL) { const size_t rowf = (size_t)b * TP + tq;
-        const bf16* o1 = F.OG + ((size_t)1 * MP + rowf) * 512 + h * 64 + 4 * fq; const bf16* o2 = F.OG + ((size_t)2 * MP + rowf) * 512 + h * 64 + 4 * fq;
-        const bf16* agp = F.P + rowf * INW + C_AG + h * 64 + 4 * fq;
-#pragma unroll
-        for (int d = 0; d < 4; ++d) { p1[d] = *(const GAS v2u*)(o1 + 16 * d); p2[d] = *(const GAS v2u*)(o2 + 16 * d); ag[d] = *(const GAS v2u*)(agp + 16 * d); }
+        const bf16* o1 = F.OG + ((size_t)1 * MP + rowf) * 512 + h * 64 + wofs; const bf16* o2 = F.OG + ((size_t)2 * MP + rowf) * 512 + h * 64 + wofs;
+        const bf16* agp = F.P + rowf * INW + C_AG + h * 64 + wofs;
+#pragma unroll
+        for (int p_ = 0; p_ < 2; ++p_) { pw1[p_] = *(const GAS v4u*)(o1 + 32 * p_); pw2[p_] = *(const GAS v4u*)(o2 + 32 * p_); agw[p_] = *(const GAS v4u*)(agp + 32 * p_); }
         la = F.L[((size_t)1 * MP + rowf) * 8 + h]; lb = F.L[((size_t)2 * MP + rowf) * 8 + h];
         __builtin_amdgcn_sched_barrier(0); }
     if (unext >= 0) attn_prefetch(F, unext, R);
@@ -974,21 +1037,32 @@
     }
     lsum += __shfl_xor(lsum, 16); lsum += __shfl_xor(lsum, 32);
     const size_t row = (size_t)b * TP + tq;
+#define PSWAP(a_, b_) do { auto r_ = __builtin_amdgcn_permlane16_swap((a_), (b_), false, false); (a_) = r_[0]; (b_) = r_[1]; } while (0)
     if constexpr (!FINAL) {
-        bf16* og = F.OG + ((size_t)g * MP + row) * 512 + h * 64 + 4 * fq;
-#pragma unroll
-        for (int d = 0; d < 4; ++d) { v2u w2; w2.x = pk2(o[d][0], o[d][1]); w2.y = pk2(o[d][2], o[d][3]); *(GAS v2u*)(og + 16 * d) = w2; }
+        bf16* og = F.OG + ((size_t)g * MP + row) * 512 + h * 64 + wofs;
+#pragma unroll
+        for (int p_ = 0; p_ < 2; ++p_) { unsigned y0x = pk2(o[2 * p_][0], o[2 * p_][1]), y0y = pk2(o[2 * p_][2], o[2 * p_][3]), y1x = pk2(o[2 * p_ + 1][0], o[2 * p_ + 1][1]), y1y = pk2(o[2 * p_ + 1][2], o[2 * p_ + 1][3]);
+            PSWAP(y0x, y1x); PSWAP(y0y, y1y);
+            v4u w4; w4.x = y0x; w4.y = y0y; w4.z = y1x; w4.w = y1y; *(GAS v4u*)(og + 32 * p_) = w4; }
         if (fq == 0) F.L[((size_t)g * MP + row) * 8 + h] = lsum;
     } else {
         const float lt = lsum + la + lb;
         const float il = frcp(lt);
-        bf16* gb = F.GA + row * 1536 + 1024 + h * 64 + 4 * fq;
-#pragma unroll
-        for (int d = 0; d < 4; ++d) { v2u w2;
-            w2.x = pk2((o[d][0] + bflo(p1[d].x) + bflo(p2[d].x)) * il * bflo(ag[d].x), (o[d][1] + bfhi(p1[d].x) + bfhi(p2[d].x)) * il * bfhi(ag[d].x));
-            w2.y = pk2((o[d][2] + bflo(p1[d].y) + bflo(p2[d].y)) * il * bflo(ag[d].y), (o[d][3] + bfhi(p1[d].y) + bfhi(p2[d].y)) * il * bfhi(ag[d].y));
-            *(GAS v2u*)(gb + 16 * d) = w2; }
-    }
+        bf16* gb = F.GA + row * 1536 + 1024 + h * 64 + wofs;
+#pragma unroll
+        for (int p_ = 0; p_ < 2; ++p_) {
+            unsigned a1x = pw1[p_].x, a1y = pw1[p_].y, b1x = pw1[p_].z, b1y = pw1[p_].w; PSWAP(a1x, b1x); PSWAP(a1y, b1y);
+            unsigned a2x = pw2[p_].x, a2y = pw2[p_].y, b2x = pw2[p_].z, b2y = pw2[p_].w; PSWAP(a2x, b2x); PSWAP(a2y, b2y);
+            unsigned agx = agw[p_].x, agy = agw[p_].y, bgx = agw[p_].z, bgy = agw[p_].w; PSWAP(agx, bgx); PSWAP(agy, bgy);
+            const int d0 = 2 * p_, d1 = 2 * p_ + 1;
+            unsigned y0x = pk2((o[d0][0] + bflo(a1x) + bflo(a2x)) * il * bflo(agx), (o[d0][1] + bfhi(a1x) + bfhi(a2x)) * il * bfhi(agx));
+            unsigned y0y = pk2((o[d0][2] + bflo(a1y) + bflo(a2y)) * il * bflo(agy), (o[d0][3] + bfhi(a1y) + bfhi(a2y)) * il * bfhi(agy));
+            unsigned y1x = pk2((o[d1][0] + bflo(b1x) + bflo(b2x)) * il * bflo(bgx), (o[d1][1] + bfhi(b1x) + bfhi(b2x)) * il * bfhi(bgx));
+            unsigned y1y = pk2((o[d1][2] + bflo(b1y) + bflo(b2y)) * il * bflo(bgy), (o[d1][3] + bfhi(b1y) + bfhi(b2y)) * il * bfhi(bgy));
+            PSWAP(y0x, y1x); PSWAP(y0y, y1y);
+            v4u w4; w4.x = y0x; w4.y = y0y; w4.z = y1x; w4.w = y1y; *(GAS v4u*)(gb + 32 * p_) = w4; }
+    }
+#undef PSWAP
     __syncthreads();
 }
 template <bool FINAL> __device__ __forceinline__ void attn_phase(Frame& F, int ubase, int nunits, int nall, int nextra) {
@@ -1017,6 +1091,7 @@
     for (; u < nunits; u += F.G) { const int un = (u + F.G < nunits) ? ubase + u + F.G : -1; attn_unit<FINAL>(F, ubase + u, un, R); }
 }
 
+template <int CTRL> __device__ __forceinline__ float dpp_f(float v) { return __builtin_bit_cast(float, __builtin_amdgcn_update_dpp(0, __builtin_bit_cast(int, v), CTRL, 0xf, 0xf, true)); }
 __device__ __forceinline__ void samp_attn_unit(Frame& F, int u, int zl = 0) {
     const int half = u & 1, i = (u >> 1) & 3, b = u >> 3;
     const int w = F.wave, lane = F.lane + zl, hd = lane >> 3;
@@ -1026,7 +1101,7 @@
     const float* n0 = F.out + O_KVS0; const float* n1 = F.out + O_KVS1; const float* n2 = F.out + O_KVS2;
     f32x4 q[3][2];
 #pragma unroll
-    for (int g = 0; g < 3; ++g) { const v4u qw = *(const GAS v4u*)(F.APL + ((size_t)(g * 8 + hd) * MPAD + MP + srow) * 64 + (lane & 7) * 8);
+    for (int g = 0; g < 3; ++g) { const v4u qw = *(const GAS v4u*)(pr + C_AQ + g * 512 + lane * 8);
         q[g][0] = (f32x4){bflo(qw.x), bfhi(qw.x), bflo(qw.y), bfhi(qw.y)}; q[g][1] = (f32x4){bflo(qw.z), bfhi(qw.z), bflo(qw.w), bfhi(qw.w)}; }
     f32x4 o0 = (f32x4){0.f, 0.f, 0.f, 0.f}, o1 = o0; float l = 0.f;
 #pragma unroll 4
@@ -1130,6 +1205,8 @@
         const int dv = idx >> 7, dk = idx & 127;
         float* o = F.out + O_RSP + (size_t)bh * 32768; o[(size_t)dk * 256 + dv] = s0; o[(size_t)(dk + 1) * 256 + dv] = s1;
     }
+}
+__device__ __forceinline__ void p4_samp_combine(Frame& F) {
     const int gw = F.vcu * NWAVES + F.wave, NGW = F.G * NWAVES, lane = F.lane;
     for (int s = gw; s < MS; s += NGW) {
         const int hh = lane >> 3; const float il = 1.0f / (F.LS[(size_t)s * 8 + hh] + F.LS[((size_t)MS + s) * 8 + hh]);
@@ -1210,6 +1287,7 @@
       for (int it = 0; it < 4; ++it) { const int id = tid + 512 * it, row = id >> 4, ch = id & 15; *(LAS v4u*)(ks + row * RS_K + ch * 16) = kx[it]; *(LAS v4u*)(s0 + row * RS_K + ch * 16) = s0x[it]; }
 #pragma unroll
       for (int it = 0; it < 8; ++it) { const int id = tid + 512 * it, row = id >> 5, ch = id & 31; *(LAS v4u*)(vs + row * RS_V + ch * 16) = vx[it]; } }
+    if (tid < 256) ((LAS float*)(F.lds + 137216))[tid] = F.ret_norm[h * 256 + tid];
     const int tq = 16 * w + fr;
     const bf16* qp = Pr + (size_t)tq * INW + C_RQ + h * 128 + 8 * fq;
     bf16x8 qf[4], qd[4];
@@ -1255,6 +1333,11 @@
                 for (int d = 0; d < 4; ++d) o[d0 + d] = MFMA16(cat8(va_[d], vb_[d]), pf, o[d0 + d]); }
         }
     }
+    v4u rgw[8];
+    { const bf16* rgp_ = Pr + (size_t)tq * INW + C_RG + h * 256 + 16 * (fq & 1) + 8 * (fq >> 1);
+#pragma unroll
+      for (int p = 0; p < 8; ++p) rgw[p] = *(const GAS v4u*)(rgp_ + 32 * p); }
+    __builtin_amdgcn_sched_barrier(0);
     __syncthreads();
 #pragma unroll
     for (int d0 = 0; d0 < 16; d0 += 2) { bf16x8 sf[2][4];
@@ -1275,23 +1358,31 @@
     for (int d = 0; d < 16; ++d) { o[d] = o[d] - mean; vq += (o[d][0] * o[d][0] + o[d][1] * o[d][1]) + (o[d][2] * o[d][2] + o[d][3] * o[d][3]); }
     vq += __shfl_xor(vq, 16); vq += __shfl_xor(vq, 32);
     const float rstd = frsq(vq * (1.f / 256.f) + EPSF);
-    const bf16* rgp = Pr + (size_t)tq * INW + C_RG + h * 256 + 4 * fq; const float* gnp = F.ret_norm + h * 256 + 4 * fq;
-    bf16* gap = F.GA + (row0 + tq) * 1536 + h * 256 + 4 * fq;
-#pragma unroll
-    for (int hf = 0; hf < 2; ++hf) { v2u rgv[8]; f32x4 gnv[8];
-#pragma unroll
-        for (int d = 0; d < 8; ++d) { rgv[d] = *(const GAS v2u*)(rgp + 16 * (8 * hf + d)); gnv[d] = *(const GAS f32x4*)(gnp + 16 * (8 * hf + d)); }
-#pragma unroll
-        for (int d8 = 0; d8 < 8; ++d8) { const int d = 8 * hf + d8; const v2u rg = rgv[d8]; const f32x4 gn = gnv[d8];
-            v2u y; y.x = pk2(o[d][0] * rstd * gn.x * bflo(rg.x), o[d][1] * rstd * gn.y * bfhi(rg.x));
-            y.y = pk2(o[d][2] * rstd * gn.z * bflo(rg.y), o[d][3] * rstd * gn.w * bfhi(rg.y));
-            *(GAS v2u*)(gap + 16 * d) = y; } }
+    const LAS float* gnl = (const LAS float*)(F.lds + 137216) + 4 * fq;
+    bf16* gap = F.GA + (row0 + tq) * 1536 + h * 256 + 16 * (fq & 1) + 8 * (fq >> 1);
+#pragma unroll
+    for (int p = 0; p < 8; ++p) {
+        unsigned ax = rgw[p].x, ay = rgw[p].y, bx = rgw[p].z, by = rgw[p].w;
+        { auto r_ = __builtin_amdgcn_permlane16_swap(ax, bx, false, false); ax = r_[0]; bx = r_[1]; }
+        { auto r_ = __builtin_amdgcn_permlane16_swap(ay, by, false, false); ay = r_[0]; by = r_[1]; }
+        unsigned yy[2][2];
+#pragma unroll
+        for (int j = 0; j < 2; ++j) { const int d = 2 * p + j; const unsigned rx = j ? bx : ax, ry = j ? by : ay; const f32x4 gn = *(const LAS f32x4*)(gnl + 16 * d);
+            yy[j][0] = pk2(o[d][0] * rstd * gn.x * bflo(rx), o[d][1] * rstd * gn.y * bfhi(rx));
+            yy[j][1] = pk2(o[d][2] * rstd * gn.z * bflo(ry), o[d][3] * rstd * gn.w * bfhi(ry)); }
+        { auto r_ = __builtin_amdgcn_permlane16_swap(yy[0][0], yy[1][0], false, false); yy[0][0] = r_[0]; yy[1][0] = r_[1]; }
+        { auto r_ = __builtin_amdgcn_permlane16_swap(yy[0][1], yy[1][1], false, false); yy[0][1] = r_[0]; yy[1][1] = r_[1]; }
+        v4u w4; w4.x = yy[0][0]; w4.y = yy[0][1]; w4.z = yy[1][0]; w4.w = yy[1][1];
+        *(GAS v4u*)(gap + 32 * p) = w4; }
     __syncthreads();
 }
 #ifndef MK_N_LAUNCHES
 #define MK_N_LAUNCHES 1
 #endif
 constexpr int N_PHASES = 9;
+#ifndef DBL
+#define DBL 0
+#endif
 #ifndef REP_PHASE
 #define REP_PHASE -1
 #endif
@@ -1309,7 +1400,7 @@
     F.q_norm = args.in[8]; F.k_norm = args.in[9]; F.rel_bias = args.in[10]; F.ret_norm = args.in[11]; F.w_pr = args.in[12]; F.w_pa = args.in[13]; F.w_out = args.in[14];
     F.out = args.out;
     F.Wt_in = (bf16*)(ws + WS_WIN); F.Wt_pr = (bf16*)(ws + WS_WPR); F.Wt_pa = (bf16*)(ws + WS_WPA); F.Wt_out = (bf16*)(ws + WS_WOUT);
-    F.XB = (bf16*)(ws + WS_XB); F.P = (bf16*)(ws + WS_P); F.SC = (bf16*)(ws + WS_SC); F.GA = (bf16*)(ws + WS_GA); F.GB = (bf16*)(ws + WS_GB); F.MG = (bf16*)(ws + WS_MG); F.APL = (bf16*)(ws + WS_APL);
+    F.XB = (bf16*)(ws + WS_XB); F.P = (bf16*)(ws + WS_P); F.SC = (bf16*)(ws + WS_SC); F.GA = (bf16*)(ws + WS_GA); F.GB = (bf16*)(ws + WS_GB); F.MG = (bf16*)(ws + WS_MG);
     F.TB = (float*)(ws + WS_TB); F.KV = (bf16*)(ws + WS_KV); F.OGS = (float*)(ws + WS_OGS); F.LS = (float*)(ws + WS_LS); F.OG = (bf16*)(ws + WS_OG); F.L = (float*)(ws + WS_L); F.ROPE = (f32x2*)(ws + WS_ROPE);
     for (int u = F.tid; u < (LDS_BYTES - LDSCTL_OFF) / 4; u += NWAVES * 64) ((LAS unsigned*)(F.lds + LDSCTL_OFF))[u] = 0u;
     __syncthreads();
@@ -1330,14 +1421,14 @@
 #define P1_ALIGN true
 #endif
 #define PH1() do { { LAS float* gl = (LAS float*)(F.lds + GAINS_OFF); if (F.tid < 64) gl[F.tid] = F.q_norm[F.tid] * (0.125f * 1.4426950408889634f); else if (F.tid < 128) gl[F.tid] = F.k_norm[F.tid - 64]; __syncthreads(); } \
-        pg8::EpiInProj E{F.P, F.out, (const pg8::f32x4*)F.ROPE, F.APL}; \
+        pg8::EpiInProj E{F.P, F.out, (const pg8::f32x4*)F.ROPE}; \
         for (int u = blockIdx.x; u < INW / 64; u += F.G) pg8::gemm128_direct<DM, pg8::EpiInProj>(F.lds, F.XB + (size_t)MP * DM, F.Wt_in, MP / 256, u, E); \
         if (F.G > INW / 64) { if ((int)blockIdx.x >= INW / 64) p1_late_weights(F, (int)blockIdx.x - INW / 64, F.G - INW / 64); } else p1_late_weights(F, (int)blockIdx.x, F.G); \
         pg8::Gemm g{F.XB, F.Wt_in, MP, INW, DM}; pg8::StaticOrder S; S.init(MP, INW, F.G, (int)blockIdx.x, P1_ROT);     \
         pg8::gemm_phase<pg8::EpiInProj, pg8::StaticOrder, P1_ALIGN, true>(F.lds + RING_OFF, g, S, E); } while (0)
 #define PH3() do { for (int u = F.vcu; u < 128; u += F.G) samp_ret_unit(F, u); \
         for (int u = F.vcu; u < 256; u += F.G) samp_attn_unit(F, u); \
-        for (int u = blockIdx.x; u < 512; u += F.G) ret_kv_unit(F, u); \
+        { RkvPre Rk; int u = blockIdx.x; if (u < 512) ret_kv_load(F, u, Rk); for (; u < 512; u += F.G) ret_kv_unit(F, u, (u + F.G < 512) ? u + F.G : -1, Rk); } \
         attn_phase<false>(F, 1024, 2048, 7, 2); } while (0)
 #define PH5() do { for (int u = blockIdx.x; u < 512; u += F.G) ret_out_unit(F, u); } while (0)
 #define PH6() do { pg8::EpiMerge E{F.MG, DM, (const unsigned char*)F.P + GATE_OFF, (size_t)INW * 2, MR}; \
@@ -1358,15 +1449,21 @@
           pg8::gemm_phase<pg8::EpiResidual, pg8::StaticOrder, true, true, true>(F.lds + RING_OFF, g8, S8, E8, xacc); \
           for (int u = blockIdx.x; u < 16; u += F.G) pg8::gemm128_direct<DM, pg8::EpiResidual>(F.lds, F.MG + (size_t)MP * DM, F.Wt_out, MP / 256, u, E8); } } while (0)
     if (IN(0)) { p0_prologue(F);
+#if DBL == 11
+        p0_prologue(F);
+#endif
 #if REP_PHASE == 0
         p0_prologue(F);
 #endif
     } SEAM(0);
 #if MK_N_LAUNCHES == 1 && REP_PHASE == -1
     if (IN(1)) {   LAS float* gl = (LAS float*)(F.lds + GAINS_OFF); if (F.tid < 64) gl[F.tid] = F.q_norm[F.tid] * (0.125f * 1.4426950408889634f); else if (F.tid < 128) gl[F.tid] = F.k_norm[F.tid - 64]; __syncthreads();
-        pg8::EpiInProj E{F.P, F.out, (const pg8::f32x4*)F.ROPE, F.APL};
+        pg8::EpiInProj E{F.P, F.out, (const pg8::f32x4*)F.ROPE};
         for (int u = blockIdx.x; u < INW / 64; u += F.G) pg8::gemm128_direct<DM, pg8::EpiInProj>(F.lds, F.XB + (size_t)MP * DM, F.Wt_in, MP / 256, u, E);
         if (F.G > INW / 64) { if ((int)blockIdx.x >= INW / 64) p1_late_weights(F, (int)blockIdx.x - INW / 64, F.G - INW / 64); } else p1_late_weights(F, (int)blockIdx.x, F.G);
+#if DBL == 1
+        for (int u = blockIdx.x; u < INW / 64; u += F.G) pg8::gemm128_direct<DM, pg8::EpiInProj>(F.lds, F.XB + (size_t)MP * DM, F.Wt_in, MP / 256, u, E);
+#endif
         xcd_split_arrive(bar, 0);
         pg8::Gemm g{F.XB, F.Wt_in, MP, INW, DM}; pg8::StaticOrder S; S.init(MP, INW, F.G, (int)blockIdx.x, P1_ROT);
         pg8::gemm_phase<pg8::EpiInProj, pg8::StaticOrder, P1_ALIGN, true>(F.lds + RING_OFF, g, S, E); }
@@ -1374,19 +1471,32 @@
     xcd_split_arrive(bar, 1);
     xcd_split_wait(bar, 0);
     for (int u = F.vcu; u < 256; u += F.G) samp_attn_unit(F, u);
+#if DBL == 2
+    for (int u = F.vcu; u < 256; u += F.G) samp_attn_unit(F, u);
+#endif
     for (int u = F.vcu; u < 128; u += F.G) samp_ret_unit(F, u);
     xcd_split_wait(bar, 1);
-    for (int u = blockIdx.x; u < 512; u += F.G) ret_kv_unit(F, u);
+    { RkvPre Rk; int u = blockIdx.x; if (u < 512) ret_kv_load(F, u, Rk); for (; u < 512; u += F.G) ret_kv_unit(F, u, (u + F.G < 512) ? u + F.G : -1, Rk); }
     xcd_split_arrive(bar, 2);
     attn_phase<false>(F, 1024, 2048, 7, 2);
+#if DBL == 5
+    attn_phase<false>(F, 1024, 2048, 7, 2);
+#endif
     xcd_split_arrive(bar, 3);
     xcd_split_wait(bar, 2);
-    p4_scan_combine(F);
+    p4_scan_combine(F); p4_samp_combine(F);
     xcd_split_arrive(bar, 4);
     xcd_split_wait(bar, 3);
     attn_phase<true>(F, 0, 1024, 4, 0);
+#if DBL == 7
+    attn_phase<true>(F, 0, 1024, 4, 0);
+#endif
     xcd_split_wait(bar, 4);
-    PH5(); }
+    PH5();
+#if DBL == 8
+    PH5();
+#endif
+    }
     if (IN(6)) {
     xcd_split_arrive(bar, 5);
     for (int u = blockIdx.x; u < 256; u += F.G) samp_micro_unit<true>(F, u);
@@ -1394,7 +1504,11 @@
     xcd_split_wait(bar, 5);
     {   pg8::EpiMerge E{F.MG, DM, (const unsigned char*)F.P + GATE_OFF, (size_t)INW * 2, MR};
         pg8::Gemm g{F.GA, F.Wt_pr, MP, DM, 1536}; pg8::StaticOrder S; S.init(MP, DM, F.G, (int)blockIdx.x);
-        pg8::gemm_phase<pg8::EpiMerge, pg8::StaticOrder, true, true>(F.lds + RING_OFF, g, S, E); } }
+        pg8::gemm_phase<pg8::EpiMerge, pg8::StaticOrder, true, true>(F.lds + RING_OFF, g, S, E);
+#if DBL == 13
+        pg8::gemm_phase<pg8::EpiMerge, pg8::StaticOrder, true, true, false, true>(F.lds + RING_OFF, g, S, E);
+#endif
+        } }
     if (IN(8)) {
     xcd_split_arrive(bar, 7);
     xcd_split_wait(bar, 6);
@@ -1404,7 +1518,11 @@
         pg8::f32x4 xacc[2][2][4][2];
         { pg8::Unit u0; if (S.next(0, u0)) E.init(xacc, u0, F.wave >> 2, F.wave & 3, F.lane & 15, F.lane >> 4); }
         xcd_split_wait(bar, 7);
-        pg8::gemm_phase<pg8::EpiResidual, pg8::StaticOrder, true, true, true>(F.lds + RING_OFF, g, S, E, xacc); } }
+        pg8::gemm_phase<pg8::EpiResidual, pg8::StaticOrder, true, true, true>(F.lds + RING_OFF, g, S, E, xacc);
+#if DBL == 14
+        pg8::gemm_phase<pg8::EpiResidual, pg8::StaticOrder, true, true, false, true>(F.lds + RING_OFF, g, S, E);
+#endif
+        } }
 #else
     if (IN(1)) {
 #if REP_PHASE == 15
@@ -1450,10 +1568,10 @@
         for (int u = F.vcu; u < 128; u += F.G) samp_ret_unit(F, u);
 #endif
 #if REP_PHASE == 33
-        for (int u = blockIdx.x; u < 512; u += F.G) ret_kv_unit(F, u);
+        { RkvPre Rk; int u = blockIdx.x; if (u < 512) ret_kv_load(F, u, Rk); for (; u < 512; u += F.G) ret_kv_unit(F, u, (u + F.G < 512) ? u + F.G : -1, Rk); }
 #endif
     } SEAM(3);
-    if (IN(4)) { p4_scan_combine(F); attn_phase<true>(F, 0, 1024, 4, 0);
+    if (IN(4)) { p4_scan_combine(F); p4_samp_combine(F); attn_phase<true>(F, 0, 1024, 4, 0);
 #if REP_PHASE == 4
         p4_scan_combine(F); attn_phase<true>(F, 0, 1024, 4, 0);
 #endif
```

Result: faster. 635.5 us, median of 3 (-5.0%).
